# Kernel optimization log

Measured on AMD Instinct MI355X. Metric: run time of the kernel, lower is better.

The kernel has to match this reference:

```python
"""One inference step of a 4-layer hybrid decoder trunk for a prompt group and a sample group
that share every weight array.

Layer pattern (post-norm DeepNorm residual, then a Gemma-3n style per-layer input embedding):
  even layers: gated DeltaNet (4 heads, short causal conv on q/k/v, per-head decay) in parallel with
               sliding-window GQA with learned sinks (8 q heads / 2 kv heads, window 128, partial rotary),
               one combined input projection and one output projection;
  odd layers:  HGRN2 gated linear recurrence with state expansion (8 heads, 128 x 128 state per head).
Every branch has a SiLU gate path of its own width multiplying its output before the output projection.

Inputs:
  x_prompt (BATCH, SEQ, D_MODEL)            positions 0..SEQ-1
  x_sample (DEC_BATCH, DEC_SEQ, D_MODEL)    positions PAST_LEN..PAST_LEN+DEC_SEQ-1
  state_conv_a  (N_EVEN, DEC_BATCH, A_CONV-1, A_CONV_CH)        last pre-conv q|k|v rows
  state_delta_a (N_EVEN, DEC_BATCH, A_HEADS, A_DK, A_DV)        gated-delta matrix states
  cache_win_k   (N_EVEN, DEC_BATCH, WINDOW, B_KV_HEADS, B_HD)   last WINDOW rotated keys
  cache_win_v   (N_EVEN, DEC_BATCH, WINDOW, B_KV_HEADS, B_HD)   last WINDOW values
  state_hgrn_c  (N_ODD, DEC_BATCH, C_HEADS, C_DK, C_DV)         HGRN2 matrix states
  p_prompt (DEPTH, BATCH, SEQ, PLE_DIM), p_sample (DEPTH, DEC_BATCH, DEC_SEQ, PLE_DIM)
  then the weights.
Output tuple:
  (y_prompt (BATCH, SEQ, D_MODEL), y_sample (DEC_BATCH, DEC_SEQ, D_MODEL),
   conv_a_prompt (N_EVEN, BATCH, A_CONV-1, A_CONV_CH), conv_a_sample (N_EVEN, DEC_BATCH, A_CONV-1, A_CONV_CH),
   delta_a_prompt (N_EVEN, BATCH, A_HEADS, A_DK, A_DV), delta_a_sample (N_EVEN, DEC_BATCH, A_HEADS, A_DK, A_DV),
   win_k_prompt (N_EVEN, BATCH, WINDOW, B_KV_HEADS, B_HD), win_k_sample (N_EVEN, DEC_BATCH, WINDOW, B_KV_HEADS, B_HD),
   win_v_prompt (N_EVEN, BATCH, WINDOW, B_KV_HEADS, B_HD), win_v_sample (N_EVEN, DEC_BATCH, WINDOW, B_KV_HEADS, B_HD),
   hgrn_c_prompt (N_ODD, BATCH, C_HEADS, C_DK, C_DV), hgrn_c_sample (N_ODD, DEC_BATCH, C_HEADS, C_DK, C_DV))
"""
import math
import jax
import jax.numpy as jnp
from jax import lax

D_MODEL = 1024
BATCH = 4
SEQ = 4096
DEPTH = 4
DEC_BATCH = 128
DEC_SEQ = 8
PAST_LEN = 8192

F32 = jnp.float32
N_EVEN = (DEPTH + 1) // 2
N_ODD = DEPTH // 2
PLE_DIM = 256
NORM_EPS = 1e-6
MASK_NEG = -1e30
F_FLOOR = 1e-30
DEEPNORM_ALPHA = (2 * DEPTH) ** 0.25
DEEPNORM_BETA = (8 * DEPTH) ** -0.25

A_HEADS = 4
A_DK = 128
A_DV = 128
A_CONV = 4
A_CHUNK = 64
A_QK = A_HEADS * A_DK
A_VW = A_HEADS * A_DV
A_CONV_CH = 2 * A_QK + A_VW

B_HEADS = 8
B_KV_HEADS = 2
B_HD = 64
B_GROUP = B_HEADS // B_KV_HEADS
B_QW = B_HEADS * B_HD
B_KVW = B_KV_HEADS * B_HD
WINDOW = 128
ROT_DIM = B_HD // 4
ROPE_THETA = 500000.0

OFF_A_GATE = A_CONV_CH
OFF_A_DECAY = OFF_A_GATE + A_VW
OFF_A_BETA = OFF_A_DECAY + A_HEADS
OFF_B_Q = OFF_A_BETA + A_HEADS
OFF_B_K = OFF_B_Q + B_QW
OFF_B_V = OFF_B_K + B_KVW
OFF_B_GATE = OFF_B_V + B_KVW
EVEN_IN = OFF_B_GATE + B_QW
EVEN_SPLITS = (OFF_A_GATE, OFF_A_DECAY, OFF_A_BETA, OFF_B_Q, OFF_B_K, OFF_B_V, OFF_B_GATE)

C_HEADS = 8
C_DK = D_MODEL // C_HEADS
C_DV = D_MODEL // C_HEADS
C_CHUNK = 32
ODD_IN = 4 * D_MODEL


def layer_norm(x, g, b):
    xf = x.astype(F32)
    mu = jnp.mean(xf, -1, keepdims=True)
    xc = xf - mu
    var = jnp.mean(xc * xc, -1, keepdims=True)
    return (xc * lax.rsqrt(var + NORM_EPS) * g.astype(F32) + b.astype(F32)).astype(x.dtype)


def rms_norm(x, g):
    xf = x.astype(F32)
    return (xf * lax.rsqrt(jnp.mean(xf * xf, -1, keepdims=True) + NORM_EPS) * g.astype(F32)).astype(x.dtype)


def l2_normalize(t):
    tf = t.astype(F32)
    return (tf * lax.rsqrt(jnp.sum(tf * tf, -1, keepdims=True) + NORM_EPS)).astype(t.dtype)


def masked_exp(mask, d):
    return jnp.where(mask, jnp.exp(jnp.where(mask, d, 0.0)), 0.0)


def causal_conv(x, buf, w):
    l = x.shape[1]
    xp = jnp.concatenate([buf.astype(x.dtype), x], axis=1)
    y = sum(xp[:, j:j + l] * w[j] for j in range(A_CONV))
    return jax.nn.silu(y), xp[:, xp.shape[1] - (A_CONV - 1):]


def rotary(x, pos):
    inv = ROPE_THETA ** (-jnp.arange(0, ROT_DIM, 2, dtype=F32) / ROT_DIM)
    ang = pos.astype(F32)[:, None] * inv[None, :]
    cos = jnp.cos(ang)[None, :, None, :]
    sin = jnp.sin(ang)[None, :, None, :]
    xf = x.astype(F32)
    x1 = xf[..., :ROT_DIM // 2]
    x2 = xf[..., ROT_DIM // 2:ROT_DIM]
    rot = jnp.concatenate([x1 * cos - x2 * sin, x2 * cos + x1 * sin], -1).astype(x.dtype)
    return jnp.concatenate([rot, x[..., ROT_DIM:]], -1)


def pad_chunks(t, c, nc, l):
    t = jnp.pad(t, [(0, 0), (0, nc * c - l)] + [(0, 0)] * (t.ndim - 2))
    t = t.reshape((t.shape[0], nc, c) + t.shape[2:])
    return jnp.moveaxis(t, 3, 1)


def unchunk(o, l):
    nc, n, h, c, dv = o.shape
    return o.transpose(1, 0, 3, 2, 4).reshape(n, nc * c, h, dv)[:, :l]


def gated_delta_rule(q, k, v, g, beta, s0):
    '''S_t = a_t (I - b_t k_t k_t^T) S_{t-1} + b_t k_t v_t^T, o_t = S_t^T q_t / sqrt(dk), chunkwise (WY form).
    q, k (N, L, H, dk) unit norm; v (N, L, H, dv); g = log a_t (N, L, H); beta (N, L, H); s0 (N, H, dk, dv).'''
    n, l, h, dk = q.shape
    out_dtype = v.dtype
    c = min(A_CHUNK, l)
    nc = -(-l // c)
    q, k, v, g, beta = (pad_chunks(t.astype(F32), c, nc, l) for t in (q, k, v, g, beta))
    q = q * dk ** -0.5
    G = jnp.cumsum(g, axis=-1)
    idx = jnp.arange(c)
    causal = idx[:, None] >= idx[None, :]
    strict = idx[:, None] > idx[None, :]
    decay = masked_exp(causal, G[..., :, None] - G[..., None, :])
    kb = k * beta[..., None]
    a_mat = jnp.where(strict, jnp.einsum('nhcid,nhcjd->nhcij', kb, k) * decay, 0.0)
    eye = jnp.eye(c, dtype=F32)
    t_inv = lax.linalg.triangular_solve(a_mat + eye, jnp.broadcast_to(eye, a_mat.shape), left_side=True, lower=True)
    eG = jnp.exp(G)
    u = jnp.einsum('nhcij,nhcje->nhcie', t_inv, v * beta[..., None])
    w = jnp.einsum('nhcij,nhcjd->nhcid', t_inv, kb * eG[..., None])
    qk = jnp.einsum('nhcid,nhcjd->nhcij', q, k) * decay
    q_dec = q * eG[..., None]
    k_dec = k * jnp.exp(G[..., -1:] - G)[..., None]
    g_last = eG[..., -1]

    def step(s, xs):
        qk_c, q_c, k_c, u_c, w_c, gl = xs
        v_new = u_c - jnp.einsum('nhid,nhde->nhie', w_c, s)
        o = jnp.einsum('nhid,nhde->nhie', q_c, s) + jnp.einsum('nhij,nhje->nhie', qk_c, v_new)
        s = s * gl[..., None, None] + jnp.einsum('nhid,nhie->nhde', k_c, v_new)
        return s, o

    xs = tuple(jnp.moveaxis(t, 2, 0) for t in (qk, q_dec, k_dec, u, w, g_last))
    s, o = lax.scan(step, s0.astype(F32), xs)
    return unchunk(o, l).astype(out_dtype), s.astype(s0.dtype)


def hgrn2_recurrence(q, k, v, logf, s0):
    '''S_t = diag(f_t) S_{t-1} + k_t v_t^T (k_t = 1 - f_t), o_t = S_t^T q_t / sqrt(dk), chunkwise.
    q, k, logf (N, L, H, dk); v (N, L, H, dv); s0 (N, H, dk, dv).'''
    n, l, h, dk = q.shape
    out_dtype = v.dtype
    c = min(C_CHUNK, l)
    nc = -(-l // c)
    q, k, v, logf = (pad_chunks(t.astype(F32), c, nc, l) for t in (q, k, v, logf))
    q = q * dk ** -0.5
    G = jnp.cumsum(logf, axis=-2)
    idx = jnp.arange(c)
    causal = (idx[:, None] >= idx[None, :])[..., None]

    def step(s, xs):
        q_c, k_c, v_c, G_c = xs
        dec = masked_exp(causal, G_c[:, :, :, None, :] - G_c[:, :, None, :, :])
        a = jnp.einsum('nhid,nhijd,nhjd->nhij', q_c, dec, k_c)
        o = jnp.einsum('nhid,nhde->nhie', q_c * jnp.exp(G_c), s) + jnp.einsum('nhij,nhje->nhie', a, v_c)
        gl = G_c[:, :, -1]
        s = s * jnp.exp(gl)[..., None] + jnp.einsum('nhid,nhie->nhde', k_c * jnp.exp(gl[:, :, None] - G_c), v_c)
        return s, o

    xs = tuple(jnp.moveaxis(t, 2, 0) for t in (q, k, v, G))
    s, o = lax.scan(step, s0.astype(F32), xs)
    return unchunk(o, l).astype(out_dtype), s.astype(s0.dtype)


def sink_attention(q, k, v, mask, sinks):
    s = jnp.einsum('...qhgd,...khd->...hgqk', q, k).astype(F32) * B_HD ** -0.5
    s = jnp.where(mask, s, MASK_NEG)
    sink = sinks.astype(F32).reshape(B_KV_HEADS, B_GROUP, 1, 1)
    m = jnp.maximum(jnp.max(s, -1, keepdims=True), sink)
    p = jnp.where(mask, jnp.exp(s - m), 0.0)
    probs = p / (jnp.sum(p, -1, keepdims=True) + jnp.exp(sink - m))
    return jnp.einsum('...hgqk,...khd->...qhgd', probs.astype(v.dtype), v)


def swa_prompt(q, k, v, sinks):
    n, l = q.shape[:2]
    nb = l // WINDOW
    qb = q.reshape(n, nb, WINDOW, B_KV_HEADS, B_GROUP, B_HD)
    kb = k.reshape(n, nb, WINDOW, B_KV_HEADS, B_HD)
    vb = v.reshape(n, nb, WINDOW, B_KV_HEADS, B_HD)
    shift = lambda t: jnp.concatenate([jnp.zeros_like(t[:, :1]), t[:, :-1]], axis=1)
    kx = jnp.concatenate([shift(kb), kb], axis=2)
    vx = jnp.concatenate([shift(vb), vb], axis=2)
    qi = jnp.arange(WINDOW)[:, None] + WINDOW
    kj = jnp.arange(2 * WINDOW)[None, :]
    rel = qi - kj
    band = (rel >= 0) & (rel <= WINDOW)
    valid = (jnp.arange(nb)[:, None, None] > 0) | (kj >= WINDOW)[None]
    mask = (band[None] & valid)[:, None, None]
    return sink_attention(qb, kx, vx, mask, sinks).reshape(n, l, B_QW)


def swa_sample(q, k, v, k_buf, v_buf, sinks):
    n, l = q.shape[:2]
    kx = jnp.concatenate([k_buf.astype(k.dtype), k], axis=1)
    vx = jnp.concatenate([v_buf.astype(v.dtype), v], axis=1)
    qi = jnp.arange(l)[:, None] + WINDOW
    kj = jnp.arange(WINDOW + l)[None, :]
    rel = qi - kj
    mask = (rel >= 0) & (rel <= WINDOW)
    o = sink_attention(q.reshape(n, l, B_KV_HEADS, B_GROUP, B_HD), kx, vx, mask, sinks)
    return o.reshape(n, l, B_QW), kx[:, l:], vx[:, l:]


def even_mixer(x, pos, conv_buf, s0, win_k, win_v, w_in, conv_w, a_log, dt_bias, norm_g, sinks, w_out):
    n, l, _ = x.shape
    qkv_a, gate_a, a_in, b_in, q_b, k_b, v_b, gate_b = jnp.split(x @ w_in, EVEN_SPLITS, axis=-1)
    qkv_a, new_conv = causal_conv(qkv_a, conv_buf, conv_w)
    q_a, k_a, v_a = jnp.split(qkv_a, (A_QK, 2 * A_QK), axis=-1)
    q_a = l2_normalize(q_a.reshape(n, l, A_HEADS, A_DK))
    k_a = l2_normalize(k_a.reshape(n, l, A_HEADS, A_DK))
    v_a = v_a.reshape(n, l, A_HEADS, A_DV)
    log_decay = -jnp.exp(a_log.astype(F32)) * jax.nn.softplus(a_in.astype(F32) + dt_bias.astype(F32))
    beta = jax.nn.sigmoid(b_in.astype(F32))
    o_a, new_s = gated_delta_rule(q_a, k_a, v_a, log_decay, beta, s0)
    o_a = rms_norm(o_a, norm_g).reshape(n, l, A_VW) * jax.nn.silu(gate_a)
    q_b = rotary(q_b.reshape(n, l, B_HEADS, B_HD), pos)
    k_b = rotary(k_b.reshape(n, l, B_KV_HEADS, B_HD), pos)
    v_b = v_b.reshape(n, l, B_KV_HEADS, B_HD)
    if win_k is None:
        o_b = swa_prompt(q_b, k_b, v_b, sinks)
        new_k, new_v = k_b[:, l - WINDOW:], v_b[:, l - WINDOW:]
    else:
        o_b, new_k, new_v = swa_sample(q_b, k_b, v_b, win_k, win_v, sinks)
    o_b = o_b * jax.nn.silu(gate_b)
    y = jnp.concatenate([o_a, o_b], axis=-1) @ w_out
    return y, new_conv, new_s, new_k, new_v


def odd_mixer(x, s0, lb, w_in, norm_g, w_out):
    n, l, _ = x.shape
    q, f, i, gate = jnp.split(x @ w_in, 4, axis=-1)
    q = jax.nn.silu(q).reshape(n, l, C_HEADS, C_DK)
    zf = f.astype(F32)
    fg = lb + (1.0 - lb) * jax.nn.sigmoid(zf)
    logf = jnp.log(jnp.maximum(fg, F_FLOOR)).reshape(n, l, C_HEADS, C_DK)
    k = ((1.0 - lb) * jax.nn.sigmoid(-zf)).reshape(n, l, C_HEADS, C_DK)
    v = i.reshape(n, l, C_HEADS, C_DV)
    o, new_s = hgrn2_recurrence(q, k, v, logf, s0)
    o = rms_norm(o, norm_g).reshape(n, l, D_MODEL) * jax.nn.silu(gate)
    return o @ w_out, new_s


def post_layer(x, y, p, g, b, w_ple_proj, w_ple_gate):
    h = layer_norm(DEEPNORM_ALPHA * x + y, g, b)
    return h + jax.nn.sigmoid(h @ w_ple_gate) * (p @ w_ple_proj)


def setup_inputs(seed: int = 0) -> dict:
    key = jax.random.key(seed)
    ks = jax.random.split(key, 32)
    nrm = lambda k, shape, scale=1.0: scale * jax.random.normal(k, shape, dtype=F32)
    a_log = jnp.log(jax.random.uniform(ks[11], (N_EVEN, A_HEADS), F32, 1.0, 16.0))
    dt = jnp.exp(jax.random.uniform(ks[12], (N_EVEN, A_HEADS), F32, math.log(1e-3), math.log(1e-1)))
    dt_bias = dt + jnp.log(-jnp.expm1(-dt))
    return {
        'x_prompt': nrm(ks[0], (BATCH, SEQ, D_MODEL)),
        'x_sample': nrm(ks[1], (DEC_BATCH, DEC_SEQ, D_MODEL)),
        'state_conv_a': nrm(ks[2], (N_EVEN, DEC_BATCH, A_CONV - 1, A_CONV_CH)),
        'state_delta_a': nrm(ks[3], (N_EVEN, DEC_BATCH, A_HEADS, A_DK, A_DV), 0.3),
        'cache_win_k': nrm(ks[4], (N_EVEN, DEC_BATCH, WINDOW, B_KV_HEADS, B_HD)),
        'cache_win_v': nrm(ks[5], (N_EVEN, DEC_BATCH, WINDOW, B_KV_HEADS, B_HD)),
        'state_hgrn_c': nrm(ks[6], (N_ODD, DEC_BATCH, C_HEADS, C_DK, C_DV), 0.3),
        'p_prompt': nrm(ks[7], (DEPTH, BATCH, SEQ, PLE_DIM)),
        'p_sample': nrm(ks[8], (DEPTH, DEC_BATCH, DEC_SEQ, PLE_DIM)),
        'w_in_even': nrm(ks[9], (N_EVEN, D_MODEL, EVEN_IN), D_MODEL ** -0.5),
        'conv_w_a': nrm(ks[10], (N_EVEN, A_CONV, A_CONV_CH), A_CONV ** -0.5),
        'a_log': a_log,
        'dt_bias': dt_bias,
        'norm_a': 1.0 + nrm(ks[13], (N_EVEN, A_DV), 0.02),
        'sinks_b': nrm(ks[14], (N_EVEN, B_HEADS)),
        'w_out_even': nrm(ks[15], (N_EVEN, D_MODEL, D_MODEL), DEEPNORM_BETA * D_MODEL ** -0.5),
        'w_in_odd': nrm(ks[16], (N_ODD, D_MODEL, ODD_IN), D_MODEL ** -0.5),
        'lb_raw': 1.0 + nrm(ks[17], (N_ODD, D_MODEL), 0.1),
        'norm_c': 1.0 + nrm(ks[18], (N_ODD, C_DV), 0.02),
        'w_out_odd': nrm(ks[19], (N_ODD, D_MODEL, D_MODEL), DEEPNORM_BETA * D_MODEL ** -0.5),
        'ln_g': 1.0 + nrm(ks[20], (DEPTH, D_MODEL), 0.02),
        'ln_b': nrm(ks[21], (DEPTH, D_MODEL), 0.02),
        'w_ple_proj': nrm(ks[22], (DEPTH, PLE_DIM, D_MODEL), PLE_DIM ** -0.5),
        'w_ple_gate': nrm(ks[23], (DEPTH, D_MODEL, D_MODEL), D_MODEL ** -0.5),
    }


def reference(x_prompt, x_sample, state_conv_a, state_delta_a, cache_win_k, cache_win_v, state_hgrn_c,
              p_prompt, p_sample, w_in_even, conv_w_a, a_log, dt_bias, norm_a, sinks_b, w_out_even,
              w_in_odd, lb_raw, norm_c, w_out_odd, ln_g, ln_b, w_ple_proj, w_ple_gate):
    n_p, l_p = x_prompt.shape[:2]
    l_s = x_sample.shape[1]
    pos_p = jnp.arange(l_p)
    pos_s = PAST_LEN + jnp.arange(l_s)
    lb_sm = jax.nn.softmax(lb_raw.astype(F32), axis=0)
    lb_all = jnp.cumsum(lb_sm, axis=0) - lb_sm[0]
    conv_p, conv_s, delta_p, delta_s = [], [], [], []
    wk_p, wk_s, wv_p, wv_s, hg_p, hg_s = [], [], [], [], [], []
    hp, hs = x_prompt, x_sample
    for layer in range(DEPTH):
        j = layer // 2
        if layer % 2 == 0:
            wts = (w_in_even[j], conv_w_a[j], a_log[j], dt_bias[j], norm_a[j], sinks_b[j], w_out_even[j])
            conv0 = jnp.zeros((n_p, A_CONV - 1, A_CONV_CH), hp.dtype)
            s0 = jnp.zeros((n_p, A_HEADS, A_DK, A_DV), hp.dtype)
            yp, c1, s1, k1, v1 = even_mixer(hp, pos_p, conv0, s0, None, None, *wts)
            ys, c2, s2, k2, v2 = even_mixer(hs, pos_s, state_conv_a[j], state_delta_a[j],
                                            cache_win_k[j], cache_win_v[j], *wts)
            conv_p.append(c1); conv_s.append(c2)
            delta_p.append(s1); delta_s.append(s2)
            wk_p.append(k1); wk_s.append(k2)
            wv_p.append(v1); wv_s.append(v2)
        else:
            s0 = jnp.zeros((n_p, C_HEADS, C_DK, C_DV), hp.dtype)
            yp, s1 = odd_mixer(hp, s0, lb_all[j], w_in_odd[j], norm_c[j], w_out_odd[j])
            ys, s2 = odd_mixer(hs, state_hgrn_c[j], lb_all[j], w_in_odd[j], norm_c[j], w_out_odd[j])
            hg_p.append(s1); hg_s.append(s2)
        hp = post_layer(hp, yp, p_prompt[layer], ln_g[layer], ln_b[layer], w_ple_proj[layer], w_ple_gate[layer])
        hs = post_layer(hs, ys, p_sample[layer], ln_g[layer], ln_b[layer], w_ple_proj[layer], w_ple_gate[layer])
    return (hp, hs, jnp.stack(conv_p), jnp.stack(conv_s), jnp.stack(delta_p), jnp.stack(delta_s),
            jnp.stack(wk_p), jnp.stack(wk_s), jnp.stack(wv_p), jnp.stack(wv_s), jnp.stack(hg_p), jnp.stack(hg_s))
```

## Files before the change

### kernel.hip

```cpp
#include <hip/hip_runtime.h>
#include <hip/hip_cooperative_groups.h>
#include <cstdio>
namespace cg = cooperative_groups;
#include <stdint.h>
#include <math.h>

typedef unsigned short bf16_t;
typedef __attribute__((ext_vector_type(8))) short bf16x8;
typedef __attribute__((ext_vector_type(4))) float f32x4;

constexpr int D = 1024;
constexpr int NB = 4, SEQ = 4096, NS = 128, LS = 8;
constexpr int TP = NB * SEQ;
constexpr int TS = NS * LS;
constexpr int T = TP + TS;
constexpr int PLE = 256;
constexpr int EVEN_IN = 3336, EVEN_LD = 3456, ODD_LD = 4096;
constexpr int CONV_CH = 1536;
constexpr int C_QKV = 0, C_GA = 1536, C_QB = 2048, C_KB = 2560, C_VB = 2688, C_GB = 2816, C_AB = 3328;
constexpr float ALPHA = 1.681792830507429f;
constexpr float EPS = 1e-6f;

typedef __bf16 hw_bf16x2 __attribute__((ext_vector_type(2)));
typedef float hw_f32x2 __attribute__((ext_vector_type(2)));
__device__ __forceinline__ bf16_t f2bf(float f) { return __builtin_bit_cast(unsigned short, (__bf16)f); }
__device__ __forceinline__ unsigned pack_bf16(float lo, float hi) { const hw_f32x2 v = {lo, hi}; return __builtin_bit_cast(unsigned, __builtin_convertvector(v, hw_bf16x2)); }
__device__ __forceinline__ float4 unpack4(uint2 v) {
    float4 r; r.x = __uint_as_float(v.x << 16); r.y = __uint_as_float(v.x & 0xffff0000u); r.z = __uint_as_float(v.y << 16); r.w = __uint_as_float(v.y & 0xffff0000u); return r;
}
__device__ __forceinline__ void unpack8(const uint4 v, float (&f)[8]) {
    f[0] = __uint_as_float(v.x << 16); f[1] = __uint_as_float(v.x & 0xffff0000u); f[2] = __uint_as_float(v.y << 16); f[3] = __uint_as_float(v.y & 0xffff0000u);
    f[4] = __uint_as_float(v.z << 16); f[5] = __uint_as_float(v.z & 0xffff0000u); f[6] = __uint_as_float(v.w << 16); f[7] = __uint_as_float(v.w & 0xffff0000u);
}
__device__ __forceinline__ float bf2f(bf16_t h) { return __uint_as_float(((unsigned)h) << 16); }
__device__ __forceinline__ float sigmoidf_(float x) { return 1.0f / (1.0f + __expf(-x)); }
__device__ __forceinline__ float siluf_(float x) { return x / (1.0f + __expf(-x)); }
__device__ __forceinline__ float softplusf_(float x) { return fmaxf(x, 0.0f) + log1pf(__expf(-fabsf(x))); }

__shared__ __attribute__((aligned(16))) char g_smem[65536];

__device__ __forceinline__ int tid_opaque() { int t = threadIdx.x; asm volatile("" : "+v"(t)); return t; }

#define MEMFENCE() asm volatile("" ::: "memory")
#define LAUNDER(ptr) asm volatile("" : "+v"(ptr))

#define LAS __attribute__((address_space(3)))
__device__ __forceinline__ unsigned lds_base_addr() { return (unsigned)(size_t)(LAS char*)g_smem; }
__device__ __forceinline__ void glds16_asm(const void* gsrc, unsigned lds_dst) {
    unsigned keep;
    asm volatile("s_mov_b32 %0, m0\n\ts_mov_b32 m0, %2\n\ts_nop 0\n\tglobal_load_lds_dwordx4 %1, off\n\ts_mov_b32 m0, %0" : "=&s"(keep) : "v"(gsrc), "s"(lds_dst) : "memory");
}

struct Params {
    const float* x_prompt; const float* x_sample; const float* state_conv; const float* state_delta;
    const float* cache_k; const float* cache_v; const float* state_hgrn; const float* p_prompt; const float* p_sample;
    const float* w_in_even; const float* conv_w; const float* a_log; const float* dt_bias; const float* norm_a; const float* sinks;
    const float* w_out_even; const float* w_in_odd; const float* lb_raw; const float* norm_c; const float* w_out_odd;
    const float* ln_g; const float* ln_b; const float* w_ple_proj; const float* w_ple_gate;
    float* y_prompt; float* y_sample; float* conv_p; float* conv_s; float* delta_p; float* delta_s;
    float* wk_p; float* wk_s; float* wv_p; float* wv_s; float* hg_p; float* hg_s;
    bf16_t* wt_in_even; bf16_t* wt_out_even; bf16_t* wt_in_odd; bf16_t* wt_out_odd; bf16_t* wt_gate; bf16_t* wt_proj;
    bf16_t* p2; bf16_t* xb; bf16_t* qb; bf16_t* pb; bf16_t* proj; float* aux; float* rope;
    bf16_t* dnqkv; float* dngb; float* dno; bf16_t* qr; float* kr; bf16_t* krb; bf16_t* vT; bf16_t* kcat; bf16_t* vTcat; float* hgo; char* hgrec; char* hgv; char* dnrec; char* dnsp; float* dngl; unsigned* bar;
};

__device__ __forceinline__ int even_col_map(int n) {
    if (n < 2048) return n;
    if (n < 3328) return n + 8;
    if (n < 3336) return n - 3328 + 2048;
    return -1;
}
__device__ __forceinline__ void ph_transpose(const float* __restrict__ src, bf16_t* __restrict__ dst, int K, int Nsrc, int Ndst, int remap, char* smem, int bid, int nblk) {
    const int tidx = tid_opaque();
    float (*tile)[65] = (float (*)[65])smem;
    const int ntn = Ndst / 64, ntk = K / 64;
    for (int tIdx = bid; tIdx < ntn * ntk; tIdx += nblk) {
        const int tn = tIdx % ntn, tk = tIdx / ntn;
        const int n0 = tn * 64, k0 = tk * 64;
#pragma unroll
        for (int u = 0; u < 4; ++u) {
            const int e = tidx + 256 * u, kk = e >> 4, n4 = (e & 15) * 4;
            const int n = n0 + n4;
            const int sn = remap ? even_col_map(n) : n;
            float4 v = make_float4(0.f, 0.f, 0.f, 0.f);
            if (sn >= 0 && sn + 3 < Nsrc) v = *(const float4*)(src + (size_t)(k0 + kk) * Nsrc + sn);
            tile[kk][n4] = v.x; tile[kk][n4 + 1] = v.y; tile[kk][n4 + 2] = v.z; tile[kk][n4 + 3] = v.w;
        }
        __syncthreads();
#pragma unroll
        for (int u = 0; u < 2; ++u) {
            const int e = tidx + 256 * u, nn = e >> 3, kc = (e & 7) * 8;
            uint4 o;
            o.x = pack_bf16(tile[kc][nn], tile[kc + 1][nn]); o.y = pack_bf16(tile[kc + 2][nn], tile[kc + 3][nn]);
            o.z = pack_bf16(tile[kc + 4][nn], tile[kc + 5][nn]); o.w = pack_bf16(tile[kc + 6][nn], tile[kc + 7][nn]);
            *(uint4*)(dst + (size_t)(n0 + nn) * K + k0 + kc) = o;
        }
        __syncthreads();
    }
}

__device__ __forceinline__ void ph_weights(const Params& p, int layer, char* smem, int bid, int nblk) {
    const int j = layer >> 1;
    __syncthreads();
    if ((layer & 1) == 0) {
        ph_transpose(p.w_in_even + (size_t)j * D * EVEN_IN, p.wt_in_even + (size_t)j * EVEN_LD * D, D, EVEN_IN, EVEN_LD, 1, smem, bid, nblk);
        ph_transpose(p.w_out_even + (size_t)j * D * D, p.wt_out_even + (size_t)j * D * D, D, D, D, 0, smem, bid, nblk);
    } else {
        ph_transpose(p.w_in_odd + (size_t)j * D * ODD_LD, p.wt_in_odd + (size_t)j * ODD_LD * D, D, ODD_LD, ODD_LD, 0, smem, bid, nblk);
        ph_transpose(p.w_out_odd + (size_t)j * D * D, p.wt_out_odd + (size_t)j * D * D, D, D, D, 0, smem, bid, nblk);
    }
    ph_transpose(p.w_ple_gate + (size_t)layer * D * D, p.wt_gate + (size_t)layer * D * D, D, D, D, 0, smem, bid, nblk);
    ph_transpose(p.w_ple_proj + (size_t)layer * PLE * D, p.wt_proj + (size_t)layer * D * PLE, PLE, D, D, 0, smem, bid, nblk);
}

__device__ __forceinline__ void ph_prep_act(const Params& p) {
    const int tidx = tid_opaque();
    const size_t gtid = (size_t)blockIdx.x * 256 + tidx, gsz = (size_t)gridDim.x * 256;
    for (size_t i = gtid; i < (size_t)T * D / 4; i += gsz) {
        const size_t e = i * 4; const int t = (int)(e / D);
        const float4 v = (t < TP) ? *(const float4*)(p.x_prompt + e) : *(const float4*)(p.x_sample + (e - (size_t)TP * D));
        ushort4 o; o.x = f2bf(v.x); o.y = f2bf(v.y); o.z = f2bf(v.z); o.w = f2bf(v.w);
        *(ushort4*)(p.xb + e) = o;
    }
    for (size_t i = gtid; i < (size_t)(SEQ + LS) * 8; i += gsz) {
        const int pi = (int)(i / 8), fi = (int)(i % 8);
        const float pos = (pi < SEQ) ? (float)pi : (float)(8192 + pi - SEQ);
        const float inv = powf(500000.0f, -(float)(2 * fi) / 16.0f);
        const float ang = pos * inv;
        float s, c; sincosf(ang, &s, &c);
        p.rope[(size_t)pi * 16 + fi] = c; p.rope[(size_t)pi * 16 + 8 + fi] = s;
    }
}

template <int TS>
__device__ __forceinline__ void gemm_mainloop(f32x4 (&acc)[TS / 32][TS / 32], const bf16_t* __restrict__ A, int lda, const bf16_t* __restrict__ Bt, int ldb,
                                              int K, int row0, int col0, char* smem) {
    constexpr int NI = TS / 64, F = TS / 32, WT = TS / 2, OPB = TS * 64, SS = 2 * OPB;
    const int tidx = tid_opaque();
    const int lane = tidx & 63, wid = tidx >> 6;
    const int wr = wid >> 1, wc = wid & 1;
    const int nk = K / 32;
    const int srow = wid * (16 * NI) + (lane >> 2), schk = (lane & 3) ^ (2 * (lane >> 5));
    const bf16_t* gA = A + (size_t)(row0 + srow) * lda + schk * 8;
    const bf16_t* gB = Bt + (size_t)(col0 + srow) * ldb + schk * 8;
    const unsigned lbase = __builtin_amdgcn_readfirstlane(lds_base_addr() + wid * (NI * 1024));
#define GSTAGE(stage, kt_) { const unsigned d_ = lbase + (stage) * SS; const int k0_ = (kt_) * 32; \
        glds16_asm(gA + k0_, d_); if (NI == 2) glds16_asm(gA + (size_t)16 * lda + k0_, d_ + 1024); \
        glds16_asm(gB + k0_, d_ + OPB); if (NI == 2) glds16_asm(gB + (size_t)16 * ldb + k0_, d_ + OPB + 1024); }
    const int fr = lane & 15, fq = lane >> 4;
    const int foff = fr * 64 + ((fq ^ (2 * (fr >> 3))) << 4);
    __syncthreads();
    GSTAGE(0, 0);
    if (nk > 1) GSTAGE(1, 1);
    if (nk > 2) GSTAGE(2, 2);
#pragma unroll 1
    for (int kt = 0; kt < nk; ++kt) {
        if (NI == 2) {
            if (kt + 2 < nk) asm volatile("s_waitcnt vmcnt(8)" ::: "memory");
            else if (kt + 1 < nk) asm volatile("s_waitcnt vmcnt(4)" ::: "memory");
            else asm volatile("s_waitcnt vmcnt(0)" ::: "memory");
        } else {
            if (kt + 2 < nk) asm volatile("s_waitcnt vmcnt(4)" ::: "memory");
            else if (kt + 1 < nk) asm volatile("s_waitcnt vmcnt(2)" ::: "memory");
            else asm volatile("s_waitcnt vmcnt(0)" ::: "memory");
        }
        __builtin_amdgcn_s_barrier();
        MEMFENCE();
        if (kt + 3 < nk) GSTAGE((kt + 3) & 3, kt + 3);
        const char* sA = smem + (kt & 3) * SS + foff;
        const char* sB = sA + OPB;
        bf16x8 af[F], bfr[F];
#pragma unroll
        for (int m = 0; m < F; ++m) af[m] = *(const bf16x8*)(sA + (wr * WT + m * 16) * 64);
#pragma unroll
        for (int n = 0; n < F; ++n) bfr[n] = *(const bf16x8*)(sB + (wc * WT + n * 16) * 64);
#pragma unroll
        for (int m = 0; m < F; ++m)
#pragma unroll
            for (int n = 0; n < F; ++n)
                acc[m][n] = __builtin_amdgcn_mfma_f32_16x16x32_bf16(bfr[n], af[m], acc[m][n], 0, 0, 0);
    }
    asm volatile("s_waitcnt lgkmcnt(0)" ::: "memory");
    __syncthreads();
#undef GSTAGE
}

struct TileCtx { int x, lb, nlb; };
__device__ __forceinline__ bool gemm_next(const TileCtx& tc, int it, int ntn, int& pm, int& pn, int& quarter) {
    const int total = (tc.x < 0 ? 136 : 17) * ntn;
    const int full_rounds = total / tc.nlb, nfull = full_rounds * tc.nlb;
    int i;
    if (it < full_rounds) { i = tc.lb + it * tc.nlb; quarter = -1; }
    else {
        const int qi = tc.lb + (it - full_rounds) * tc.nlb;
        if (qi >= 4 * (total - nfull)) return false;
        i = nfull + (qi >> 2); quarter = qi & 3;
    }
    if (tc.x < 0) { pm = i / ntn; pn = i % ntn; return true; }
    const int g = i / (17 * 8);
    const int w = (ntn - g * 8) < 8 ? (ntn - g * 8) : 8;
    const int r = i - g * 17 * 8;
    pm = tc.x * 17 + r / w; pn = g * 8 + r % w;
    return true;
}

template <int EPI, int TS>
__device__ __forceinline__ void gemm_tile_body(const Params& p, const bf16_t* __restrict__ A, const bf16_t* __restrict__ Bt, int K, int layer, int row0, int col0, char* smem) {
    constexpr int F = TS / 32, WT = TS / 2, ELD = TS * 2 + 16, CH = TS / 8, RPP = 256 / CH, NP = TS / RPP;
    const int tidx = tid_opaque();
    const int lane = tidx & 63, wid = tidx >> 6, wr = wid >> 1, wc = wid & 1;
    f32x4 acc[F][F];
#pragma unroll
    for (int m = 0; m < F; ++m)
#pragma unroll
        for (int n = 0; n < F; ++n) acc[m][n] = (f32x4){0.f, 0.f, 0.f, 0.f};
    gemm_mainloop<TS>(acc, A, K, Bt, K, K, row0, col0, smem);
    if (EPI == 0) {
        const int j = layer >> 1;
        if ((col0 & ~127) == C_AB || col0 < CONV_CH) {
#pragma unroll
            for (int m = 0; m < F; ++m) {
                const int row = row0 + wr * WT + m * 16 + (lane & 15);
#pragma unroll
                for (int n = 0; n < F; ++n) {
                    const int col = col0 + wc * WT + n * 16 + 4 * (lane >> 4);
                    const f32x4 v = acc[m][n];
                    if (col >= C_AB && col < C_AB + 8) *(float4*)(p.aux + (size_t)row * 8 + (col - C_AB)) = make_float4(v[0], v[1], v[2], v[3]);
                    if (col < CONV_CH) {
                        if (row < TP) {
                            const int b = row / SEQ, sq = row % SEQ;
                            if (sq >= SEQ - 3) *(float4*)(p.conv_p + (((size_t)j * NB + b) * 3 + (sq - (SEQ - 3))) * CONV_CH + col) = make_float4(v[0], v[1], v[2], v[3]);
                        } else {
                            const int r2 = row - TP, nn = r2 / LS, sq = r2 % LS;
                            if (sq >= LS - 3) *(float4*)(p.conv_s + (((size_t)j * NS + nn) * 3 + (sq - (LS - 3))) * CONV_CH + col) = make_float4(v[0], v[1], v[2], v[3]);
                        }
                    }
                }
            }
        }
    }
#pragma unroll
    for (int m = 0; m < F; ++m) {
        const int r = wr * WT + m * 16 + (lane & 15);
#pragma unroll
        for (int n = 0; n < F; ++n) {
            const int c = wc * WT + n * 16 + 4 * (lane >> 4);
            uint2 o; o.x = pack_bf16(acc[m][n][0], acc[m][n][1]); o.y = pack_bf16(acc[m][n][2], acc[m][n][3]);
            *(uint2*)(smem + r * ELD + c * 2) = o;
        }
    }
    __syncthreads();
    const int chunk = tidx & (CH - 1), rbase = tidx / CH;
#pragma unroll
    for (int i = 0; i < NP; ++i) {
        const int rl = rbase + RPP * i, row = row0 + rl, col = col0 + chunk * 8;
        const uint4 sv = *(const uint4*)(smem + rl * ELD + chunk * 16);
        if (EPI == 0) *(uint4*)(p.proj + (size_t)row * EVEN_LD + col) = sv;
        else if (EPI == 1) *(uint4*)(p.proj + (size_t)row * ODD_LD + col) = sv;
        else if (EPI == 3) *(uint4*)(p.p2 + (size_t)row * D + col) = sv;
        else {
            const float4 a0 = unpack4(make_uint2(sv.x, sv.y)), a1 = unpack4(make_uint2(sv.z, sv.w));
            if (EPI == 2) {
                uint4* xp = (uint4*)(p.xb + (size_t)row * D + col);
                const uint4 xv = *xp;
                const float4 x0 = unpack4(make_uint2(xv.x, xv.y)), x1 = unpack4(make_uint2(xv.z, xv.w));
                uint4 o;
                o.x = pack_bf16(ALPHA * x0.x + a0.x, ALPHA * x0.y + a0.y); o.y = pack_bf16(ALPHA * x0.z + a0.z, ALPHA * x0.w + a0.w);
                o.z = pack_bf16(ALPHA * x1.x + a1.x, ALPHA * x1.y + a1.y); o.w = pack_bf16(ALPHA * x1.z + a1.z, ALPHA * x1.w + a1.w);
                *xp = o;
            } else {
                const uint4 hv = *(const uint4*)(p.qb + (size_t)row * D + col);
                const uint4 pv = *(const uint4*)(p.p2 + (size_t)row * D + col);
                const float4 x0 = unpack4(make_uint2(hv.x, hv.y)), x1 = unpack4(make_uint2(hv.z, hv.w));
                const float4 p0 = unpack4(make_uint2(pv.x, pv.y)), p1 = unpack4(make_uint2(pv.z, pv.w));
                float4 o0, o1;
                o0.x = x0.x + sigmoidf_(a0.x) * p0.x; o0.y = x0.y + sigmoidf_(a0.y) * p0.y; o0.z = x0.z + sigmoidf_(a0.z) * p0.z; o0.w = x0.w + sigmoidf_(a0.w) * p0.w;
                o1.x = x1.x + sigmoidf_(a1.x) * p1.x; o1.y = x1.y + sigmoidf_(a1.y) * p1.y; o1.z = x1.z + sigmoidf_(a1.z) * p1.z; o1.w = x1.w + sigmoidf_(a1.w) * p1.w;
                if (layer == 3) {
                    float* yp = (row < TP) ? p.y_prompt + (size_t)row * D + col : p.y_sample + (size_t)(row - TP) * D + col;
                    *(float4*)yp = o0; *(float4*)(yp + 4) = o1;
                } else {
                    uint4 ob; ob.x = pack_bf16(o0.x, o0.y); ob.y = pack_bf16(o0.z, o0.w); ob.z = pack_bf16(o1.x, o1.y); ob.w = pack_bf16(o1.z, o1.w);
                    *(uint4*)(p.xb + (size_t)row * D + col) = ob;
                }
            }
        }
    }
}

__device__ __forceinline__ void gemm_mainloop_256(f32x4 (&acc)[8][4], const bf16_t* __restrict__ A, int lda, const bf16_t* __restrict__ Bt, int ldb,
                                                  int K, int row0, int col0, char* smem) {
    const int tidx = tid_opaque();
    const int lane = tidx & 63, wid = tidx >> 6;
    const int wr = wid >> 1, wc = wid & 1;
    const int nk = K / 32;
    const int schk = (lane & 3) ^ (2 * (lane >> 5));
    const bf16_t* gA = A + (size_t)(row0 + wid * 64 + (lane >> 2)) * lda + schk * 8;
    const bf16_t* gB = Bt + (size_t)(col0 + wid * 32 + (lane >> 2)) * ldb + schk * 8;
    const unsigned lA = __builtin_amdgcn_readfirstlane(lds_base_addr() + wid * 4096);
    const unsigned lB = __builtin_amdgcn_readfirstlane(lds_base_addr() + 16384 + wid * 2048);
#define GSTAGE2(stage, kt_) { const int k0_ = (kt_) * 32; const unsigned so_ = (stage) * 24576; \
        glds16_asm(gA + k0_, lA + so_); glds16_asm(gA + (size_t)16 * lda + k0_, lA + so_ + 1024); glds16_asm(gA + (size_t)32 * lda + k0_, lA + so_ + 2048); glds16_asm(gA + (size_t)48 * lda + k0_, lA + so_ + 3072); \
        glds16_asm(gB + k0_, lB + so_); glds16_asm(gB + (size_t)16 * ldb + k0_, lB + so_ + 1024); }
    const int fr = lane & 15, fq = lane >> 4;
    const int foff = fr * 64 + ((fq ^ (2 * (fr >> 3))) << 4);
    __syncthreads();
    GSTAGE2(0, 0);
#pragma unroll 1
    for (int kt = 0; kt < nk; ++kt) {
        asm volatile("s_waitcnt vmcnt(0)" ::: "memory");
        __builtin_amdgcn_s_barrier();
        MEMFENCE();
        if (kt + 1 < nk) GSTAGE2((kt + 1) & 1, kt + 1);
        const char* sA = smem + (kt & 1) * 24576 + foff;
        const char* sB = sA + 16384;
        bf16x8 bfr[4];
#pragma unroll
        for (int n = 0; n < 4; ++n) bfr[n] = *(const bf16x8*)(sB + (wc * 64 + n * 16) * 64);
#pragma unroll
        for (int m = 0; m < 8; ++m) {
            const bf16x8 af = *(const bf16x8*)(sA + (wr * 128 + m * 16) * 64);
#pragma unroll
            for (int n = 0; n < 4; ++n)
                acc[m][n] = __builtin_amdgcn_mfma_f32_16x16x32_bf16(bfr[n], af, acc[m][n], 0, 0, 0);
        }
    }
    asm volatile("s_waitcnt lgkmcnt(0)" ::: "memory");
    __syncthreads();
#undef GSTAGE2
}

template <int EPI>
__device__ __forceinline__ void gemm_tile_256(const Params& p, const bf16_t* __restrict__ A, const bf16_t* __restrict__ Bt, int K, int layer, int row0, int col0, char* smem) {
    constexpr int ELD = 272;
    const int tidx = tid_opaque();
    const int lane = tidx & 63, wid = tidx >> 6, wr = wid >> 1, wc = wid & 1;
    f32x4 acc[8][4];
#pragma unroll
    for (int m = 0; m < 8; ++m)
#pragma unroll
        for (int n = 0; n < 4; ++n) acc[m][n] = (f32x4){0.f, 0.f, 0.f, 0.f};
    gemm_mainloop_256(acc, A, K, Bt, K, K, row0, col0, smem);
    if (EPI == 0) {
        const int j = layer >> 1;
        if (col0 == C_AB || col0 < CONV_CH) {
#pragma unroll
            for (int m = 0; m < 8; ++m) {
                const int row = row0 + wr * 128 + m * 16 + (lane & 15);
#pragma unroll
                for (int n = 0; n < 4; ++n) {
                    const int col = col0 + wc * 64 + n * 16 + 4 * (lane >> 4);
                    const f32x4 v = acc[m][n];
                    if (col >= C_AB && col < C_AB + 8) *(float4*)(p.aux + (size_t)row * 8 + (col - C_AB)) = make_float4(v[0], v[1], v[2], v[3]);
                    if (col < CONV_CH) {
                        if (row < TP) {
                            const int b = row / SEQ, sq = row % SEQ;
                            if (sq >= SEQ - 3) *(float4*)(p.conv_p + (((size_t)j * NB + b) * 3 + (sq - (SEQ - 3))) * CONV_CH + col) = make_float4(v[0], v[1], v[2], v[3]);
                        } else {
                            const int r2 = row - TP, nn = r2 / LS, sq = r2 % LS;
                            if (sq >= LS - 3) *(float4*)(p.conv_s + (((size_t)j * NS + nn) * 3 + (sq - (LS - 3))) * CONV_CH + col) = make_float4(v[0], v[1], v[2], v[3]);
                        }
                    }
                }
            }
        }
    }
#pragma unroll
    for (int hf = 0; hf < 2; ++hf) {
        if (wr == hf) {
#pragma unroll
            for (int m = 0; m < 8; ++m) {
                const int r = m * 16 + (lane & 15);
#pragma unroll
                for (int n = 0; n < 4; ++n) {
                    const int c = wc * 64 + n * 16 + 4 * (lane >> 4);
                    uint2 o; o.x = pack_bf16(acc[m][n][0], acc[m][n][1]); o.y = pack_bf16(acc[m][n][2], acc[m][n][3]);
                    *(uint2*)(smem + r * ELD + c * 2) = o;
                }
            }
        }
        __syncthreads();
        const int chunk = tidx & 15, rbase = tidx >> 4;
#pragma unroll
        for (int i = 0; i < 8; ++i) {
            const int rl = rbase + 16 * i, row = row0 + hf * 128 + rl, col = col0 + chunk * 8;
            const uint4 sv = *(const uint4*)(smem + rl * ELD + chunk * 16);
            if (EPI == 0) *(uint4*)(p.proj + (size_t)row * EVEN_LD + col) = sv;
            else *(uint4*)(p.proj + (size_t)row * ODD_LD + col) = sv;
        }
        __syncthreads();
    }
}

template <int EPI>
__device__ __forceinline__ void ph_gemm_in(const Params& p, const bf16_t* __restrict__ A, const bf16_t* __restrict__ Bt, int N, int K, int layer, char* smem) {
    const int ntn = N / 128, nt = 68 * ntn, G = gridDim.x;
    const int full = nt / G;
    for (int it = 0; it < full; ++it) {
        const int i = blockIdx.x + it * G;
        gemm_tile_256<EPI>(p, A, Bt, K, layer, (i / ntn) * 256, (i % ntn) * 128, smem);
    }
    const int rem = nt - full * G;
    for (int q = blockIdx.x; q < 2 * rem; q += G) {
        const int i = full * G + (q >> 1);
        gemm_tile_body<EPI, 128>(p, A, Bt, K, layer, (i / ntn) * 256 + (q & 1) * 128, (i % ntn) * 128, smem);
    }
}

template <int EPI>
__device__ __forceinline__ void ph_gemm(const Params& p, const TileCtx& tc, const bf16_t* __restrict__ A, const bf16_t* __restrict__ Bt, int N, int K, int layer, char* smem) {
    const int ntn = N / 128;
    for (int it = 0;; ++it) {
        int pm, pn, quarter;
        if (!gemm_next(tc, it, ntn, pm, pn, quarter)) break;
        if (quarter < 0) gemm_tile_body<EPI, 128>(p, A, Bt, K, layer, pm * 128, pn * 128, smem);
        else gemm_tile_body<EPI, 64>(p, A, Bt, K, layer, pm * 128 + (quarter >> 1) * 64, pn * 128 + (quarter & 1) * 64, smem);
    }
}

__device__ __forceinline__ void ph_layernorm(const Params& p, int layer, char* smem) {
    const int tidx = tid_opaque();
    const float* g = p.ln_g + (size_t)layer * D; const float* b = p.ln_b + (size_t)layer * D;
    const int lane = tidx & 63;
    const int wave = blockIdx.x * 4 + (tidx >> 6), nw = gridDim.x * 4;
    for (int row = wave; row < T; row += nw) {
        const bf16_t* xr = p.xb + (size_t)row * D + lane * 8;
        float v[2][8];
#pragma unroll
        for (int u = 0; u < 2; ++u) unpack8(*(const uint4*)(xr + u * 512), v[u]);
        float s = 0.f;
#pragma unroll
        for (int u = 0; u < 2; ++u)
#pragma unroll
            for (int i = 0; i < 8; ++i) s += v[u][i];
        for (int o = 32; o > 0; o >>= 1) s += __shfl_xor(s, o);
        const float mu = s * (1.0f / D);
        float q = 0.f;
#pragma unroll
        for (int u = 0; u < 2; ++u)
#pragma unroll
            for (int i = 0; i < 8; ++i) { v[u][i] -= mu; q += v[u][i] * v[u][i]; }
        for (int o = 32; o > 0; o >>= 1) q += __shfl_xor(q, o);
        const float rs = rsqrtf(q * (1.0f / D) + EPS);
#pragma unroll
        for (int u = 0; u < 2; ++u) {
            const float* gp = g + lane * 8 + u * 512; const float* bp = b + lane * 8 + u * 512;
            const float4 g0 = *(const float4*)gp, g1 = *(const float4*)(gp + 4), b0 = *(const float4*)bp, b1 = *(const float4*)(bp + 4);
            uint4 ob;
            ob.x = pack_bf16(v[u][0] * rs * g0.x + b0.x, v[u][1] * rs * g0.y + b0.y); ob.y = pack_bf16(v[u][2] * rs * g0.z + b0.z, v[u][3] * rs * g0.w + b0.w);
            ob.z = pack_bf16(v[u][4] * rs * g1.x + b1.x, v[u][5] * rs * g1.y + b1.y); ob.w = pack_bf16(v[u][6] * rs * g1.z + b1.z, v[u][7] * rs * g1.w + b1.w);
            *(uint4*)(p.qb + (size_t)row * D + lane * 8 + u * 512) = ob;
        }
    }
}

__device__ __forceinline__ void ph_conv_p(const Params& p, int layer) {
    const int tidx = tid_opaque();
    const size_t gtid = (size_t)blockIdx.x * 256 + tidx, gsz = (size_t)gridDim.x * 256;
    for (size_t i = gtid; i < (size_t)T * PLE / 4; i += gsz) {
        const size_t e = i * 4;
        const int t = (int)(e / PLE);
        const float4 v = (t < TP) ? *(const float4*)(p.p_prompt + (size_t)layer * TP * PLE + e) : *(const float4*)(p.p_sample + (size_t)layer * TS * PLE + (e - (size_t)TP * PLE));
        ushort4 o; o.x = f2bf(v.x); o.y = f2bf(v.y); o.z = f2bf(v.z); o.w = f2bf(v.w);
        *(ushort4*)(p.pb + e) = o;
    }
}

__device__ __forceinline__ void tok_info(int t, int& smp, int& seq, int& s) {
    if (t < TP) { smp = 0; seq = t / SEQ; s = t % SEQ; } else { smp = 1; seq = (t - TP) / LS; s = (t - TP) % LS; }
}

__device__ __forceinline__ void ph_dn_pre(const Params& p, int j) {
    const int tidx = tid_opaque();
    const int lane = tidx & 63;
    const int wave = blockIdx.x * 4 + (tidx >> 6), nw = gridDim.x * 4;
    const float* cw = p.conv_w + (size_t)j * 4 * CONV_CH;
    for (int item = TP * 4 + wave; item < T * 4; item += nw) {
        const int t = item >> 2, h = item & 3;
        int smp, seq, s; tok_info(t, smp, seq, s);
        float out[3][2];
#pragma unroll
        for (int part = 0; part < 3; ++part) {
#pragma unroll
            for (int u = 0; u < 2; ++u) {
                const int c = part * 512 + h * 128 + lane + 64 * u;
                float y = 0.f;
#pragma unroll
                for (int jj = 0; jj < 4; ++jj) {
                    const int sp = s - 3 + jj;
                    float xv;
                    if (sp >= 0) xv = bf2f(p.proj[(size_t)(t - 3 + jj) * EVEN_LD + C_QKV + c]);
                    else if (smp) xv = p.state_conv[(((size_t)j * NS + seq) * 3 + (sp + 3)) * CONV_CH + c];
                    else xv = 0.f;
                    y += cw[jj * CONV_CH + c] * xv;
                }
                out[part][u] = siluf_(y);
            }
        }
#pragma unroll
        for (int part = 0; part < 2; ++part) {
            float ss = out[part][0] * out[part][0] + out[part][1] * out[part][1];
            for (int o = 32; o > 0; o >>= 1) ss += __shfl_xor(ss, o);
            const float r = rsqrtf(ss + EPS);
            out[part][0] *= r; out[part][1] *= r;
        }
#pragma unroll
        for (int part = 0; part < 3; ++part)
#pragma unroll
            for (int u = 0; u < 2; ++u)
                p.dnqkv[(size_t)(t - TP) * CONV_CH + part * 512 + h * 128 + lane + 64 * u] = f2bf(out[part][u]);
        if (lane == 0) {
            const float a_in = p.aux[(size_t)t * 8 + h], b_in = p.aux[(size_t)t * 8 + 4 + h];
            const float g = -__expf(p.a_log[j * 4 + h]) * softplusf_(a_in + p.dt_bias[j * 4 + h]);
            p.dngb[(size_t)(t - TP) * 8 + h] = g;
            p.dngb[(size_t)(t - TP) * 8 + 4 + h] = sigmoidf_(b_in);
        }
    }
}

__device__ __forceinline__ void ph_dn_rec(const Params& p, int j, int bid, int nblk) {
    const int tidx = tid_opaque();
    const int lane = tidx & 63;
    const int wave = (tidx >> 6) * nblk + bid, nw = nblk * 4;
    const int e = lane & 3, dg = lane >> 2;
    const int nitems = (NB + NS) * 4 * 32;
    for (int item = NB * 4 * 32 + wave; item < nitems; item += nw) {
        const int es = item & 31, h = (item >> 5) & 3, st = item >> 7;
        const int smp = st >= NB, seq = smp ? st - NB : st;
        const int t0 = smp ? TP + seq * LS : seq * SEQ, len = smp ? LS : SEQ;
        const int ec = es * 4 + e;
        float S[8];
        if (smp) {
            const float* s0 = p.state_delta + (((size_t)j * NS + seq) * 4 + h) * 128 * 128;
#pragma unroll
            for (int i = 0; i < 8; ++i) S[i] = s0[(size_t)(dg * 8 + i) * 128 + ec];
        } else {
#pragma unroll
            for (int i = 0; i < 8; ++i) S[i] = 0.f;
        }
        for (int s = 0; s < len; ++s) {
            const int t = t0 + s;
            const bf16x8 qv = *(const bf16x8*)(p.dnqkv + (size_t)(t - TP) * CONV_CH + h * 128 + dg * 8);
            const bf16x8 kv = *(const bf16x8*)(p.dnqkv + (size_t)(t - TP) * CONV_CH + 512 + h * 128 + dg * 8);
            const float v = bf2f(p.dnqkv[(size_t)(t - TP) * CONV_CH + 1024 + h * 128 + ec]);
            const float g = p.dngb[(size_t)(t - TP) * 8 + h], beta = p.dngb[(size_t)(t - TP) * 8 + 4 + h];
            float q[8], k[8];
#pragma unroll
            for (int i = 0; i < 8; ++i) { q[i] = bf2f((bf16_t)qv[i]); k[i] = bf2f((bf16_t)kv[i]); }
            float kS = 0.f, qS = 0.f, qk = 0.f;
#pragma unroll
            for (int i = 0; i < 8; ++i) { kS += k[i] * S[i]; qS += q[i] * S[i]; qk += q[i] * k[i]; }
            for (int o = 4; o < 64; o <<= 1) { kS += __shfl_xor(kS, o); qS += __shfl_xor(qS, o); qk += __shfl_xor(qk, o); }
            const float a = __expf(g);
            const float vn = beta * (v - a * kS);
            const float o = 0.08838834764831845f * (a * qS + qk * vn);
#pragma unroll
            for (int i = 0; i < 8; ++i) S[i] = a * S[i] + k[i] * vn;
            if (dg == 0) p.dno[(size_t)(t - TP) * 512 + h * 128 + ec] = o;
        }
        float* so = smp ? p.delta_s + (((size_t)j * NS + seq) * 4 + h) * 128 * 128 : p.delta_p + (((size_t)j * NB + seq) * 4 + h) * 128 * 128;
#pragma unroll
        for (int i = 0; i < 8; ++i) so[(size_t)(dg * 8 + i) * 128 + ec] = S[i];
    }
}

__device__ __forceinline__ void ph_dn_post(const Params& p, int j) {
    const int tidx = tid_opaque();
    const int lane = tidx & 63;
    const int wave = blockIdx.x * 4 + (tidx >> 6), nw = gridDim.x * 4;
    for (int item = TP * 4 + wave; item < T * 4; item += nw) {
        const int t = item >> 2, h = item & 3;
        const float o0 = p.dno[(size_t)(t - TP) * 512 + h * 128 + lane], o1 = p.dno[(size_t)(t - TP) * 512 + h * 128 + lane + 64];
        float ss = o0 * o0 + o1 * o1;
        for (int o = 32; o > 0; o >>= 1) ss += __shfl_xor(ss, o);
        const float r = rsqrtf(ss * (1.0f / 128.0f) + EPS);
        const float g0 = bf2f(p.proj[(size_t)t * EVEN_LD + C_GA + h * 128 + lane]), g1 = bf2f(p.proj[(size_t)t * EVEN_LD + C_GA + h * 128 + lane + 64]);
        p.qb[(size_t)t * D + h * 128 + lane] = f2bf(o0 * r * p.norm_a[j * 128 + lane] * siluf_(g0));
        p.qb[(size_t)t * D + h * 128 + lane + 64] = f2bf(o1 * r * p.norm_a[j * 128 + lane + 64] * siluf_(g1));
    }
}


constexpr int DR_N = 0, DR_B = 32768, DR_Q = 65536, DR_O = 81920, DR_SIZE = 98304;
constexpr int DN_R1 = 0, DN_R2 = 16384, DN_R3 = 32768, DN_R4 = 49152, DN_R5 = 58368;


__device__ __forceinline__ void ph_dn_prep(const Params& p, int j, char* smem) {
    char* const smem0 = smem;
    const float* cw = p.conv_w + (size_t)j * 4 * CONV_CH;
    for (int item = blockIdx.x; item < 16 * 64; item += gridDim.x) {
        const int st = item >> 6, c = item & 63, b = st >> 2, h = st & 3;
        const int t0 = b * SEQ + c * 64;
        char* rec = p.dnrec + (size_t)item * DR_SIZE;
        const int tidx = tid_opaque();
        char* smem = smem0; LAUNDER(smem);
        float* sG = (float*)(smem + DN_R5);
        float* sBeta = sG + 64;
        float* sRq = sBeta + 64;
        float* sRk = sRq + 64;
        float* sFw = sRk + 64;
        float* sFk = sFw + 64;
        float* sg0 = sFk + 64;
        float* sA = (float*)(smem + DN_R1);
        const int lane = tidx & 63, wid = tidx >> 6, n = lane & 15, q = lane >> 4;
        __syncthreads();
        if (tidx < 64) {
            const int t = t0 + tidx;
            const float a_in = p.aux[(size_t)t * 8 + h], b_in = p.aux[(size_t)t * 8 + 4 + h];
            sg0[tidx] = -__expf(p.a_log[j * 4 + h]) * softplusf_(a_in + p.dt_bias[j * 4 + h]);
            sBeta[tidx] = sigmoidf_(b_in);
        }
        __syncthreads();
        if (tidx < 64) {
            float G = 0.f;
            for (int k = 0; k <= tidx; ++k) G += sg0[k];
            sG[tidx] = G;
        }
        float X[64];
        {
            const int cch = tidx & 127;
            if (tidx < 128) {
                const int colq = h * 128 + cch, colk = 512 + h * 128 + cch;
                const float wq0 = cw[colq], wq1 = cw[CONV_CH + colq], wq2 = cw[2 * CONV_CH + colq], wq3 = cw[3 * CONV_CH + colq];
                const float wk0 = cw[colk], wk1 = cw[CONV_CH + colk], wk2 = cw[2 * CONV_CH + colk], wk3 = cw[3 * CONV_CH + colk];
                float q0 = 0.f, q1 = 0.f, q2 = 0.f, k0 = 0.f, k1 = 0.f, k2 = 0.f;
                if (c > 0) {
                    const bf16_t* r0 = p.proj + (size_t)(t0 - 3) * EVEN_LD + C_QKV;
                    q0 = bf2f(r0[colq]); q1 = bf2f(r0[EVEN_LD + colq]); q2 = bf2f(r0[2 * EVEN_LD + colq]);
                    k0 = bf2f(r0[colk]); k1 = bf2f(r0[EVEN_LD + colk]); k2 = bf2f(r0[2 * EVEN_LD + colk]);
                }
                const bf16_t* r = p.proj + (size_t)t0 * EVEN_LD + C_QKV + colq;
                bf16_t lq[8], lk[8], nq[8], nk[8];
#pragma unroll
                for (int u = 0; u < 8; ++u) { lq[u] = r[(size_t)u * EVEN_LD]; lk[u] = r[(size_t)u * EVEN_LD + 512]; }
#pragma unroll
                for (int bb = 0; bb < 8; ++bb) {
                    if (bb < 7) {
#pragma unroll
                        for (int u = 0; u < 8; ++u) { nq[u] = r[(size_t)(bb * 8 + 8 + u) * EVEN_LD]; nk[u] = r[(size_t)(bb * 8 + 8 + u) * EVEN_LD + 512]; }
                    }
#pragma unroll
                    for (int u = 0; u < 8; ++u) {
                        const int i = bb * 8 + u;
                        const float q3 = bf2f(lq[u]), k3 = bf2f(lk[u]);
                        const float yq = siluf_(wq0 * q0 + wq1 * q1 + wq2 * q2 + wq3 * q3);
                        const float yk = siluf_(wk0 * k0 + wk1 * k1 + wk2 * k2 + wk3 * k3);
                        q0 = q1; q1 = q2; q2 = q3; k0 = k1; k1 = k2; k2 = k3;
                        X[i] = yk;
                        *(bf16_t*)(smem + DN_R1 + i * 256 + ((((cch >> 3) ^ (i & 15)) << 4) | ((cch & 7) << 1))) = f2bf(yq);
                        *(bf16_t*)(smem + DN_R2 + i * 256 + ((((cch >> 3) ^ (i & 15)) << 4) | ((cch & 7) << 1))) = f2bf(yk);
                        *(bf16_t*)(smem + DN_R3 + cch * 128 + ((((i >> 3) ^ (cch & 7)) << 4) | ((i & 7) << 1))) = f2bf(yk);
                    }
#pragma unroll
                    for (int u = 0; u < 8; ++u) { lq[u] = nq[u]; lk[u] = nk[u]; asm volatile("" : "+v"(X[bb * 8 + u])); }
                    MEMFENCE();
                }
            } else {
                const int colv = 1024 + h * 128 + cch;
                const float w0 = cw[colv], w1 = cw[CONV_CH + colv], w2 = cw[2 * CONV_CH + colv], w3 = cw[3 * CONV_CH + colv];
                float v0 = 0.f, v1 = 0.f, v2 = 0.f;
                if (c > 0) {
                    const bf16_t* r0 = p.proj + (size_t)(t0 - 3) * EVEN_LD + C_QKV;
                    v0 = bf2f(r0[colv]); v1 = bf2f(r0[EVEN_LD + colv]); v2 = bf2f(r0[2 * EVEN_LD + colv]);
                }
                const bf16_t* r = p.proj + (size_t)t0 * EVEN_LD + C_QKV + colv;
                bf16_t lv[8], nv[8];
#pragma unroll
                for (int u = 0; u < 8; ++u) lv[u] = r[(size_t)u * EVEN_LD];
#pragma unroll
                for (int bb = 0; bb < 8; ++bb) {
                    if (bb < 7) {
#pragma unroll
                        for (int u = 0; u < 8; ++u) nv[u] = r[(size_t)(bb * 8 + 8 + u) * EVEN_LD];
                    }
#pragma unroll
                    for (int u = 0; u < 8; ++u) {
                        const float v3 = bf2f(lv[u]);
                        X[bb * 8 + u] = siluf_(w0 * v0 + w1 * v1 + w2 * v2 + w3 * v3);
                        v0 = v1; v1 = v2; v2 = v3;
                    }
#pragma unroll
                    for (int u = 0; u < 8; ++u) { lv[u] = nv[u]; asm volatile("" : "+v"(X[bb * 8 + u])); }
                    MEMFENCE();
                }
            }
        }
        __syncthreads();
        {
            const int i = tidx >> 2, qt = tidx & 3;
            float sq = 0.f, sk = 0.f;
#pragma unroll
            for (int u = 0; u < 4; ++u) {
                const int chn = (qt * 4 + u) ^ (i & 15);
                const bf16x8 a = *(const bf16x8*)(smem + DN_R1 + i * 256 + (chn << 4));
                const bf16x8 bb = *(const bf16x8*)(smem + DN_R2 + i * 256 + (chn << 4));
#pragma unroll
                for (int e = 0; e < 8; ++e) { const float x = bf2f((bf16_t)a[e]), y = bf2f((bf16_t)bb[e]); sq += x * x; sk += y * y; }
            }
            sq += __shfl_xor(sq, 1); sq += __shfl_xor(sq, 2);
            sk += __shfl_xor(sk, 1); sk += __shfl_xor(sk, 2);
            if (qt == 0) {
                const float rq = rsqrtf(sq + EPS) * 0.08838834764831845f, rk = rsqrtf(sk + EPS);
                const float G = sG[i], Gl = sG[63];
                sRq[i] = rq; sRk[i] = rk;
                sFw[i] = rk * sBeta[i] * __expf(G);
                sFk[i] = rk * __expf(Gl - G);
            }
        }
        __syncthreads();
        {
            const int dd = tidx & 127, cg = tidx >> 7;
#pragma unroll
            for (int u = 0; u < 4; ++u) {
                const int chn = cg * 4 + u;
                char* ptr = smem + DN_R3 + dd * 128 + ((chn ^ (dd & 7)) << 4);
                const uint4 v = *(const uint4*)ptr;
                const float* f = sFk + chn * 8;
                uint4 o;
                o.x = pack_bf16(__uint_as_float(v.x << 16) * f[0], __uint_as_float(v.x & 0xffff0000u) * f[1]);
                o.y = pack_bf16(__uint_as_float(v.y << 16) * f[2], __uint_as_float(v.y & 0xffff0000u) * f[3]);
                o.z = pack_bf16(__uint_as_float(v.z << 16) * f[4], __uint_as_float(v.z & 0xffff0000u) * f[5]);
                o.w = pack_bf16(__uint_as_float(v.w << 16) * f[6], __uint_as_float(v.w & 0xffff0000u) * f[7]);
                *(uint4*)ptr = o;
            }
        }
        const int irow = wid * 16 + n;
        {
            const float fq = sRq[irow] * __expf(sG[irow]);
#pragma unroll
            for (int kk = 0; kk < 4; ++kk) {
                uint4 o;
                {
                    const int chn = ((2 * kk) * 2 + (q >> 1)) ^ (irow & 15);
                    const float4 f = unpack4(*(const uint2*)(smem + DN_R1 + irow * 256 + (chn << 4) + ((q & 1) << 3)));
                    o.x = pack_bf16(f.x * fq, f.y * fq); o.y = pack_bf16(f.z * fq, f.w * fq);
                }
                {
                    const int chn = ((2 * kk + 1) * 2 + (q >> 1)) ^ (irow & 15);
                    const float4 f = unpack4(*(const uint2*)(smem + DN_R1 + irow * 256 + (chn << 4) + ((q & 1) << 3)));
                    o.z = pack_bf16(f.x * fq, f.y * fq); o.w = pack_bf16(f.z * fq, f.w * fq);
                }
                *(uint4*)(rec + DR_Q + (((wid * 4 + kk) * 64) + lane) * 16) = o;
            }
        }
        {
            bf16x8 kfi[4], qfi[4];
#pragma unroll
            for (int kk = 0; kk < 4; ++kk) {
                const int chn = (kk * 4 + q) ^ (irow & 15);
                kfi[kk] = *(const bf16x8*)(smem + DN_R2 + irow * 256 + (chn << 4));
                qfi[kk] = *(const bf16x8*)(smem + DN_R1 + irow * 256 + (chn << 4));
            }
            const float Gi = sG[irow], bi = sBeta[irow], rki = sRk[irow], rqi = sRq[irow];
            __syncthreads();
#pragma unroll
            for (int jt = 0; jt < 4; ++jt) {
                f32x4 aA = {0.f, 0.f, 0.f, 0.f}, aQ = {0.f, 0.f, 0.f, 0.f};
                if (jt <= wid) {
                    const int jrow = jt * 16 + n;
#pragma unroll
                    for (int kk = 0; kk < 4; ++kk) {
                        const int chn = (kk * 4 + q) ^ (jrow & 15);
                        const bf16x8 kfj = *(const bf16x8*)(smem + DN_R2 + jrow * 256 + (chn << 4));
                        aA = __builtin_amdgcn_mfma_f32_16x16x32_bf16(kfj, kfi[kk], aA, 0, 0, 0);
                        aQ = __builtin_amdgcn_mfma_f32_16x16x32_bf16(kfj, qfi[kk], aQ, 0, 0, 0);
                    }
                }
                float qkv[4], av[4];
#pragma unroll
                for (int rr = 0; rr < 4; ++rr) {
                    const int jj = jt * 16 + 4 * q + rr;
                    const float dec = (jj <= irow) ? __expf(Gi - sG[jj]) : 0.f;
                    const float rkj = sRk[jj];
                    qkv[rr] = rqi * rkj * aQ[rr] * dec;
                    av[rr] = (jj < irow) ? bi * rki * rkj * aA[rr] * dec : 0.f;
                }
                uint2 o; o.x = pack_bf16(qkv[0], qkv[1]); o.y = pack_bf16(qkv[2], qkv[3]);
                *(uint2*)(smem + DN_R4 + irow * 144 + (jt * 16 + 4 * q) * 2) = o;
                *(float4*)(sA + irow * 64 + jt * 16 + 4 * q) = make_float4(av[0], av[1], av[2], av[3]);
            }
        }
        __syncthreads();
        {
            const float* fac = (tidx < 128) ? sFw : sBeta;
            const float* sAl = sA;
            asm volatile("" : "+v"(sAl));
#pragma unroll
            for (int i4 = 0; i4 < 16; ++i4) {
                const float4 f = *(const float4*)(fac + i4 * 4);
                X[i4 * 4] *= f.x; X[i4 * 4 + 1] *= f.y; X[i4 * 4 + 2] *= f.z; X[i4 * 4 + 3] *= f.w;
            }
#pragma unroll
            for (int ib = 0; ib < 8; ++ib) {
                float a[8];
#pragma unroll
                for (int r = 0; r < 8; ++r) a[r] = X[8 * ib + r];
#pragma unroll
                for (int jb = 0; jb < 2 * ib; ++jb) {
#pragma unroll
                    for (int r = 0; r < 8; ++r) {
                        const float4 av = *(const float4*)(sAl + (8 * ib + r) * 64 + 4 * jb);
                        a[r] -= av.x * X[4 * jb]; a[r] -= av.y * X[4 * jb + 1]; a[r] -= av.z * X[4 * jb + 2]; a[r] -= av.w * X[4 * jb + 3];
                    }
                }
#pragma unroll
                for (int r = 1; r < 8; ++r) {
                    const float4 d0 = *(const float4*)(sAl + (8 * ib + r) * 64 + 8 * ib), d1 = *(const float4*)(sAl + (8 * ib + r) * 64 + 8 * ib + 4);
                    const float dv[8] = {d0.x, d0.y, d0.z, d0.w, d1.x, d1.y, d1.z, d1.w};
#pragma unroll
                    for (int c = 0; c < 8; ++c) if (c < r) a[r] -= dv[c] * a[c];
                }
#pragma unroll
                for (int r = 0; r < 8; ++r) X[8 * ib + r] = a[r];
                asm volatile("" : "+v"(X[8 * ib]), "+v"(X[8 * ib + 1]), "+v"(X[8 * ib + 2]), "+v"(X[8 * ib + 3]), "+v"(X[8 * ib + 4]), "+v"(X[8 * ib + 5]), "+v"(X[8 * ib + 6]), "+v"(X[8 * ib + 7]) :: "memory");
            }
        }
        __syncthreads();
        {
            const int cch = tidx & 127;
            char* base = smem + ((tidx < 128) ? DN_R2 : DN_R1) + cch * 128;
#pragma unroll
            for (int chn = 0; chn < 8; ++chn) {
                uint4 o;
                o.x = pack_bf16(X[chn * 8 + 0], X[chn * 8 + 1]); o.y = pack_bf16(X[chn * 8 + 2], X[chn * 8 + 3]);
                o.z = pack_bf16(X[chn * 8 + 4], X[chn * 8 + 5]); o.w = pack_bf16(X[chn * 8 + 6], X[chn * 8 + 7]);
                *(uint4*)(base + ((chn ^ (cch & 7)) << 4)) = o;
            }
        }
        if (tidx == 0) p.dngl[item] = __expf(sG[63]);
        __syncthreads();
#define TFRAG(REG, r0, kj) (*(const bf16x8*)(smem + (REG) + ((r0) + n) * 128 + (((((kj) * 4 + q)) ^ (((r0) + n) & 7)) << 4)))
        {
            f32x4 acc[2][8];
#pragma unroll
            for (int a = 0; a < 2; ++a)
#pragma unroll
                for (int nt = 0; nt < 8; ++nt) acc[a][nt] = (f32x4){0.f, 0.f, 0.f, 0.f};
#pragma unroll
            for (int kj = 0; kj < 2; ++kj) {
                const bf16x8 kd0 = TFRAG(DN_R3, (2 * wid) * 16, kj), kd1 = TFRAG(DN_R3, (2 * wid + 1) * 16, kj);
#pragma unroll
                for (int nt = 0; nt < 8; ++nt) {
                    const bf16x8 wf = TFRAG(DN_R2, nt * 16, kj);
                    acc[0][nt] = __builtin_amdgcn_mfma_f32_16x16x32_bf16(wf, kd0, acc[0][nt], 0, 0, 0);
                    acc[1][nt] = __builtin_amdgcn_mfma_f32_16x16x32_bf16(wf, kd1, acc[1][nt], 0, 0, 0);
                }
            }
#pragma unroll
            for (int a = 0; a < 2; ++a)
#pragma unroll
                for (int kk = 0; kk < 4; ++kk) {
                    const f32x4 lo = acc[a][2 * kk], hi = acc[a][2 * kk + 1];
                    uint4 o;
                    o.x = pack_bf16(-lo[0], -lo[1]); o.y = pack_bf16(-lo[2], -lo[3]); o.z = pack_bf16(-hi[0], -hi[1]); o.w = pack_bf16(-hi[2], -hi[3]);
                    *(uint4*)(rec + DR_N + ((((2 * wid + a) * 4 + kk) * 64) + lane) * 16) = o;
                }
        }
        {
            f32x4 acc[8][2];
#pragma unroll
            for (int mt = 0; mt < 8; ++mt) { acc[mt][0] = (f32x4){0.f, 0.f, 0.f, 0.f}; acc[mt][1] = (f32x4){0.f, 0.f, 0.f, 0.f}; }
#pragma unroll
            for (int kj = 0; kj < 2; ++kj) {
                const bf16x8 u0 = TFRAG(DN_R1, (2 * wid) * 16, kj), u1 = TFRAG(DN_R1, (2 * wid + 1) * 16, kj);
#pragma unroll
                for (int mt = 0; mt < 8; ++mt) {
                    const bf16x8 kd = TFRAG(DN_R3, mt * 16, kj);
                    acc[mt][0] = __builtin_amdgcn_mfma_f32_16x16x32_bf16(kd, u0, acc[mt][0], 0, 0, 0);
                    acc[mt][1] = __builtin_amdgcn_mfma_f32_16x16x32_bf16(kd, u1, acc[mt][1], 0, 0, 0);
                }
            }
#pragma unroll
            for (int mt = 0; mt < 8; ++mt)
#pragma unroll
                for (int a = 0; a < 2; ++a) {
                    uint2 o; o.x = pack_bf16(acc[mt][a][0], acc[mt][a][1]); o.y = pack_bf16(acc[mt][a][2], acc[mt][a][3]);
                    *(uint2*)(rec + DR_B + ((((2 * wid + a) * 8 + mt) * 64) + lane) * 8) = o;
                }
        }
        {
            bf16x8 qkf[2];
#pragma unroll
            for (int kj = 0; kj < 2; ++kj) qkf[kj] = *(const bf16x8*)(smem + DN_R4 + irow * 144 + (kj * 32 + 8 * q) * 2);
            f32x4 pq[8];
#pragma unroll
            for (int dt = 0; dt < 8; ++dt) {
                pq[dt] = (f32x4){0.f, 0.f, 0.f, 0.f};
#pragma unroll
                for (int kj = 0; kj < 2; ++kj) pq[dt] = __builtin_amdgcn_mfma_f32_16x16x32_bf16(TFRAG(DN_R2, dt * 16, kj), qkf[kj], pq[dt], 0, 0, 0);
            }
#pragma unroll
            for (int kk = 0; kk < 4; ++kk) {
                uint4* qp = (uint4*)(rec + DR_Q + (((wid * 4 + kk) * 64) + lane) * 16);
                const uint4 qv = *qp;
                const float4 lo = unpack4(make_uint2(qv.x, qv.y)), hi = unpack4(make_uint2(qv.z, qv.w));
                uint4 o;
                o.x = pack_bf16(lo.x - pq[2 * kk][0], lo.y - pq[2 * kk][1]);
                o.y = pack_bf16(lo.z - pq[2 * kk][2], lo.w - pq[2 * kk][3]);
                o.z = pack_bf16(hi.x - pq[2 * kk + 1][0], hi.y - pq[2 * kk + 1][1]);
                o.w = pack_bf16(hi.z - pq[2 * kk + 1][2], hi.w - pq[2 * kk + 1][3]);
                *qp = o;
            }
#pragma unroll
            for (int et = 0; et < 8; ++et) {
                f32x4 po = {0.f, 0.f, 0.f, 0.f};
#pragma unroll
                for (int kj = 0; kj < 2; ++kj) po = __builtin_amdgcn_mfma_f32_16x16x32_bf16(TFRAG(DN_R1, et * 16, kj), qkf[kj], po, 0, 0, 0);
                uint2 o; o.x = pack_bf16(po[0], po[1]); o.y = pack_bf16(po[2], po[3]);
                *(uint2*)(rec + DR_O + (((wid * 8 + et) * 64) + lane) * 8) = o;
            }
        }
#undef TFRAG
    }
}

__device__ __forceinline__ void ph_dn_scan(const Params& p, int j, char* smem, int item0) {
    const int tidx = tid_opaque();
    const int lane = tidx & 63, wid = tidx >> 6, n = lane & 15, q = lane >> 4;
    const unsigned lbase = __builtin_amdgcn_readfirstlane(lds_base_addr() + wid * 1024);
    for (int item = item0; item < 32; item += gridDim.x) {
        const int st = item >> 1, et = (item & 1) * 4 + wid;
        const int b = st >> 2, h = st & 3;
        f32x4 acc[8];
#pragma unroll
        for (int mt = 0; mt < 8; ++mt) acc[mt] = (f32x4){0.f, 0.f, 0.f, 0.f};
        const char* rec = p.dnrec + (size_t)st * 64 * DR_SIZE;
        const char* nsrc = rec + DR_N + tidx * 16;
        char* sp = p.dnsp + (size_t)st * 64 * 32768 + (et >> 1) * 8192 + (et & 1) * 1024 + lane * 16;
        const char* brec = rec + DR_B + (size_t)et * 8 * 512 + lane * 8;
        __syncthreads();
#pragma unroll
        for (int k = 0; k < 8; ++k) glds16_asm(nsrc + k * 4096, lbase + k * 4096);
        uint2 bcur[8];
#pragma unroll
        for (int mt = 0; mt < 8; ++mt) bcur[mt] = *(const uint2*)(brec + mt * 512);
        float gl = p.dngl[st * 64];
        asm volatile("s_waitcnt vmcnt(0)" ::: "memory");
        __syncthreads();
#pragma unroll 1
        for (int c = 0; c < 64; ++c) {
            const char* slot = smem + (c & 1) * 32768;
            bf16x8 sB[4];
#pragma unroll
            for (int kk = 0; kk < 4; ++kk) {
                const f32x4 lo = acc[2 * kk], hi = acc[2 * kk + 1];
                uint4 cu;
                cu.x = pack_bf16(lo[0], lo[1]); cu.y = pack_bf16(lo[2], lo[3]); cu.z = pack_bf16(hi[0], hi[1]); cu.w = pack_bf16(hi[2], hi[3]);
                sB[kk] = __builtin_bit_cast(bf16x8, cu);
                *(uint4*)(sp + (size_t)c * 32768 + kk * 2048) = cu;
            }
#pragma unroll
            for (int mt = 0; mt < 8; ++mt) {
                const float4 b0 = unpack4(bcur[mt]);
                acc[mt][0] = gl * acc[mt][0] + b0.x; acc[mt][1] = gl * acc[mt][1] + b0.y; acc[mt][2] = gl * acc[mt][2] + b0.z; acc[mt][3] = gl * acc[mt][3] + b0.w;
            }
            {
                const int cn = (c + 1 < 64) ? c + 1 : c;
                const char* nb = brec + (size_t)cn * DR_SIZE;
#pragma unroll
                for (int mt = 0; mt < 8; ++mt) bcur[mt] = *(const uint2*)(nb + mt * 512);
                gl = p.dngl[st * 64 + cn];
                if (c + 1 < 64) {
                    const unsigned dst = lbase + ((c + 1) & 1) * 32768;
#pragma unroll
                    for (int k = 0; k < 8; ++k) glds16_asm(nsrc + (size_t)(c + 1) * DR_SIZE + k * 4096, dst + k * 4096);
                }
            }
#pragma unroll
            for (int mt = 0; mt < 8; ++mt) {
                f32x4 c0 = acc[mt];
#pragma unroll
                for (int kk = 0; kk < 4; ++kk) {
                    const bf16x8 nf = *(const bf16x8*)(slot + ((mt * 4 + kk) * 64 + lane) * 16);
                    c0 = __builtin_amdgcn_mfma_f32_16x16x32_bf16(nf, sB[kk], c0, 0, 0, 0);
                }
                acc[mt] = c0;
            }
            asm volatile("s_waitcnt vmcnt(0) lgkmcnt(0)" ::: "memory");
            __builtin_amdgcn_s_barrier();
            MEMFENCE();
        }
        float* so = p.delta_p + (((size_t)j * NB + b) * 4 + h) * 128 * 128;
#pragma unroll
        for (int mt = 0; mt < 8; ++mt)
#pragma unroll
            for (int rr = 0; rr < 4; ++rr) so[(size_t)(mt * 16 + 4 * q + rr) * 128 + et * 16 + n] = acc[mt][rr];
    }
}

__device__ __forceinline__ void ph_dn_out(const Params& p, int j) {
    const int tidx = tid_opaque();
    const int lane = tidx & 63, wid = tidx >> 6, n = lane & 15, q = lane >> 4;
    for (int item = blockIdx.x; item < 16 * 64; item += gridDim.x) {
        const int st = item >> 6, c = item & 63, b = st >> 2, h = st & 3;
        const char* rec = p.dnrec + (size_t)item * DR_SIZE;
        const char* sp = p.dnsp + (size_t)item * 32768 + lane * 16;
        bf16x8 qf[4];
#pragma unroll
        for (int kk = 0; kk < 4; ++kk) qf[kk] = *(const bf16x8*)(rec + DR_Q + (((wid * 4 + kk) * 64) + lane) * 16);
        f32x4 o[8];
        float ss = 0.f;
#pragma unroll
        for (int et = 0; et < 8; ++et) {
            const float4 oi = unpack4(*(const uint2*)(rec + DR_O + (((wid * 8 + et) * 64) + lane) * 8));
            f32x4 a = {oi.x, oi.y, oi.z, oi.w};
#pragma unroll
            for (int kk = 0; kk < 4; ++kk) {
                const bf16x8 sf = *(const bf16x8*)(sp + (et >> 1) * 8192 + (kk * 2 + (et & 1)) * 1024);
                a = __builtin_amdgcn_mfma_f32_16x16x32_bf16(sf, qf[kk], a, 0, 0, 0);
            }
            o[et] = a;
            ss += a[0] * a[0] + a[1] * a[1] + a[2] * a[2] + a[3] * a[3];
        }
        ss += __shfl_xor(ss, 16); ss += __shfl_xor(ss, 32);
        const float r = rsqrtf(ss * (1.0f / 128.0f) + EPS);
        const int t = b * SEQ + c * 64 + wid * 16 + n;
#pragma unroll
        for (int et = 0; et < 8; ++et) {
            const int e0 = et * 16 + 4 * q;
            const float4 g = unpack4(*(const uint2*)(p.proj + (size_t)t * EVEN_LD + C_GA + h * 128 + e0));
            const float4 na = *(const float4*)(p.norm_a + j * 128 + e0);
            uint2 w;
            w.x = pack_bf16(o[et][0] * r * na.x * siluf_(g.x), o[et][1] * r * na.y * siluf_(g.y));
            w.y = pack_bf16(o[et][2] * r * na.z * siluf_(g.z), o[et][3] * r * na.w * siluf_(g.w));
            *(uint2*)(p.qb + (size_t)t * D + h * 128 + e0) = w;
        }
    }
}

__device__ __forceinline__ void rope_chunk(float (&x)[8], int chunk_in_head, const float* rp, int lane) {
    float o[8];
#pragma unroll
    for (int i = 0; i < 8; ++i) o[i] = __shfl_xor(x[i], 1);
    if (chunk_in_head < 2) {
        const float4 c0 = *(const float4*)rp, c1 = *(const float4*)(rp + 4), s0 = *(const float4*)(rp + 8), s1 = *(const float4*)(rp + 12);
        const float c[8] = {c0.x, c0.y, c0.z, c0.w, c1.x, c1.y, c1.z, c1.w}, sn[8] = {s0.x, s0.y, s0.z, s0.w, s1.x, s1.y, s1.z, s1.w};
        const float sg = chunk_in_head == 0 ? -1.f : 1.f;
#pragma unroll
        for (int i = 0; i < 8; ++i) x[i] = x[i] * c[i] + sg * o[i] * sn[i];
    }
}

__device__ __forceinline__ void ph_swa_pre(const Params& p, int j) {
    const int tidx = tid_opaque();
    const int lane = tidx & 63;
    const int wave = blockIdx.x * 4 + (tidx >> 6), nw = gridDim.x * 4;
    for (int t = wave; t < T; t += nw) {
        int smp, seq, s; tok_info(t, smp, seq, s);
        const int pi = smp ? SEQ + s : s;
        const float* rp = p.rope + (size_t)pi * 16;
        const bf16_t* row = p.proj + (size_t)t * EVEN_LD;
        {
            float x[8]; unpack8(*(const uint4*)(row + C_QB + lane * 8), x);
            rope_chunk(x, lane & 7, rp, lane);
            uint4 o; o.x = pack_bf16(x[0], x[1]); o.y = pack_bf16(x[2], x[3]); o.z = pack_bf16(x[4], x[5]); o.w = pack_bf16(x[6], x[7]);
            *(uint4*)(p.qr + (size_t)t * 512 + lane * 8) = o;
        }
        {
            const int l32 = lane & 31, isv = (lane >> 4) & 1, l16 = lane & 15;
            float x[8]; unpack8(*(const uint4*)(row + (isv ? C_VB : C_KB) + l16 * 8), x);
            float xr[8];
#pragma unroll
            for (int i = 0; i < 8; ++i) xr[i] = x[i];
            rope_chunk(xr, l16 & 7, rp, lane);
            if (lane < 32) {
                const int kh = l16 >> 3, d0 = (l16 & 7) * 8;
                if (!isv) {
                    uint4 o; o.x = pack_bf16(xr[0], xr[1]); o.y = pack_bf16(xr[2], xr[3]); o.z = pack_bf16(xr[4], xr[5]); o.w = pack_bf16(xr[6], xr[7]);
                    if (!smp) *(uint4*)(p.krb + (size_t)t * 128 + l16 * 8) = o;
                    else *(uint4*)(p.kcat + (((size_t)seq * 2 + kh) * 144 + 128 + s) * 64 + d0) = o;
                }
                float src[8];
#pragma unroll
                for (int i = 0; i < 8; ++i) src[i] = isv ? x[i] : xr[i];
                float* dst = nullptr;
                if (!smp) { if (s >= SEQ - 128) dst = (isv ? p.wv_p : p.wk_p) + ((((size_t)j * NB + seq) * 128 + (s - (SEQ - 128))) * 2 + kh) * 64 + d0; }
                else dst = (isv ? p.wv_s : p.wk_s) + ((((size_t)j * NS + seq) * 128 + (120 + s)) * 2 + kh) * 64 + d0;
                if (dst) { *(float4*)dst = make_float4(src[0], src[1], src[2], src[3]); *(float4*)(dst + 4) = make_float4(src[4], src[5], src[6], src[7]); }
                (void)l32;
            }
        }
    }
    const size_t gtid = (size_t)blockIdx.x * 256 + tidx, gsz = (size_t)gridDim.x * 256;
    for (size_t i = gtid; i < (size_t)NS * 120 * 128; i += gsz) {
        const int nn = (int)(i / (120 * 128)); const int rem = (int)(i % (120 * 128));
        const size_t src = ((size_t)j * NS + nn) * 128 * 128 + 8 * 128 + rem;
        const size_t dst = ((size_t)j * NS + nn) * 128 * 128 + rem;
        p.wk_s[dst] = p.cache_k[src];
        p.wv_s[dst] = p.cache_v[src];
    }
}

__device__ __forceinline__ void ph_swa_attn(const Params& p, int j) {
    const int tidx = tid_opaque();
    const int lane = tidx & 63;
    const int wave = blockIdx.x * 4 + (tidx >> 6), nw = gridDim.x * 4;
    for (int item = wave; item < T * 8; item += nw) {
        const int t = item >> 3, hq = item & 7, kh = hq >> 2;
        int smp, seq, s; tok_info(t, smp, seq, s);
        const int t0 = t - s;
        float q[64];
        {
            const bf16_t* qp = p.qr + (size_t)t * 512 + hq * 64;
#pragma unroll
            for (int c = 0; c < 8; ++c) {
                const bf16x8 v = *(const bf16x8*)(qp + c * 8);
#pragma unroll
                for (int i = 0; i < 8; ++i) q[c * 8 + i] = bf2f((bf16_t)v[i]);
            }
        }
        const float sink = p.sinks[j * 8 + hq];
        float sc[3]; bool valid[3];
        float mx = -1e30f;
#pragma unroll
        for (int rr = 0; rr < 3; ++rr) {
            const int r = lane + 64 * rr;
            const int kp = s - 128 + r;
            bool ok = (r <= 128);
            const float* kptr = nullptr;
            if (ok) {
                if (kp >= 0) kptr = p.kr + (size_t)(t0 + kp) * 128 + kh * 64;
                else if (smp) kptr = p.cache_k + ((((size_t)j * NS + seq) * 128 + (128 + kp)) * 2 + kh) * 64;
                else ok = false;
            }
            float d = 0.f;
            if (ok) {
#pragma unroll
                for (int c = 0; c < 16; ++c) {
                    const float4 kv = *(const float4*)(kptr + c * 4);
                    d += q[c * 4] * kv.x + q[c * 4 + 1] * kv.y + q[c * 4 + 2] * kv.z + q[c * 4 + 3] * kv.w;
                }
                d *= 0.125f;
                mx = fmaxf(mx, d);
            }
            sc[rr] = d; valid[rr] = ok;
        }
        for (int o = 32; o > 0; o >>= 1) mx = fmaxf(mx, __shfl_xor(mx, o));
        const float m = fmaxf(mx, sink);
        float pr[3]; float sum = 0.f;
#pragma unroll
        for (int rr = 0; rr < 3; ++rr) { pr[rr] = valid[rr] ? __expf(sc[rr] - m) : 0.f; sum += pr[rr]; }
        for (int o = 32; o > 0; o >>= 1) sum += __shfl_xor(sum, o);
        const float denom = sum + __expf(sink - m);
        float acc = 0.f;
        for (int r = 0; r <= 128; ++r) {
            const float pj = __shfl(r < 64 ? pr[0] : (r < 128 ? pr[1] : pr[2]), r & 63);
            const int kp = s - 128 + r;
            float vv = 0.f;
            if (kp >= 0) vv = bf2f(p.proj[(size_t)(t0 + kp) * EVEN_LD + C_VB + kh * 64 + lane]);
            else if (smp) vv = p.cache_v[((((size_t)j * NS + seq) * 128 + (128 + kp)) * 2 + kh) * 64 + lane];
            acc += pj * vv;
        }
        const float o = acc / denom;
        const float g = bf2f(p.proj[(size_t)t * EVEN_LD + C_GB + hq * 64 + lane]);
        p.qb[(size_t)t * D + 512 + hq * 64 + lane] = f2bf(o * siluf_(g));
    }
}


__device__ __forceinline__ void ph_swa_prep2(const Params& p, int j, char* smem) {
    const int tidx = tid_opaque();
    bf16_t* tile = (bf16_t*)smem;
    for (int item = blockIdx.x; item < NB * (SEQ / 64); item += gridDim.x) {
        const int b = item / (SEQ / 64), pt = item % (SEQ / 64);
        const int t0 = b * SEQ + pt * 64;
        __syncthreads();
#pragma unroll
        for (int u = 0; u < 4; ++u) {
            const int cidx = tidx + 256 * u, tok = cidx >> 4, ch = cidx & 15;
            *(uint4*)(tile + tok * 128 + ch * 8) = *(const uint4*)(p.proj + (size_t)(t0 + tok) * EVEN_LD + C_VB + ch * 8);
        }
        __syncthreads();
#pragma unroll
        for (int u = 0; u < 8; ++u) {
            const int pidx = tidx + 256 * u;
            const int ln = pidx & 63, dt = (pidx >> 6) & 3, kvh = (pidx >> 8) & 1, Tl = pidx >> 9;
            const int n = ln & 15, q = ln >> 4;
            const int col = kvh * 64 + dt * 16 + n, tk = Tl * 16 + 4 * q;
            uint2 w;
            w.x = (unsigned)tile[tk * 128 + col] | ((unsigned)tile[(tk + 1) * 128 + col] << 16);
            w.y = (unsigned)tile[(tk + 2) * 128 + col] | ((unsigned)tile[(tk + 3) * 128 + col] << 16);
            *(uint2*)(p.vT + ((((size_t)(b * 2 + kvh) * 256 + pt * 4 + Tl) * 4 + dt) * 64 + ln) * 4) = w;
        }
    }
    for (int item = blockIdx.x; item < NS; item += gridDim.x) {
        const int nn = item;
        __syncthreads();
        for (int e = tidx; e < 128 * 32; e += 256) {
            const int c = e >> 5, k4 = e & 31;
            const size_t src = (((size_t)j * NS + nn) * 128 + c) * 128 + k4 * 4;
            const float4 kv = *(const float4*)(p.cache_k + src), vv = *(const float4*)(p.cache_v + src);
            const int kvh = k4 >> 4, d0 = (k4 & 15) * 4;
            ushort4 ko; ko.x = f2bf(kv.x); ko.y = f2bf(kv.y); ko.z = f2bf(kv.z); ko.w = f2bf(kv.w);
            *(ushort4*)(p.kcat + (((size_t)nn * 2 + kvh) * 144 + c) * 64 + d0) = ko;
            bf16_t* tp_ = tile + c * 130 + k4 * 4;
            tp_[0] = f2bf(vv.x); tp_[1] = f2bf(vv.y); tp_[2] = f2bf(vv.z); tp_[3] = f2bf(vv.w);
        }
        for (int e = tidx; e < 8 * 128; e += 256) {
            const int c = e >> 7, kd = e & 127;
            tile[(128 + c) * 130 + kd] = p.proj[(size_t)(TP + nn * LS + c) * EVEN_LD + C_VB + kd];
            p.kcat[(((size_t)nn * 2 + (kd >> 6)) * 144 + 136 + c) * 64 + (kd & 63)] = 0;
        }
        __syncthreads();
        for (int pidx = tidx; pidx < 10 * 2 * 4 * 64; pidx += 256) {
            const int ln = pidx & 63, dt = (pidx >> 6) & 3, kvh = (pidx >> 8) & 1, Tl = pidx >> 9;
            const int n = ln & 15, q = ln >> 4;
            const int col = kvh * 64 + dt * 16 + n, tk = Tl * 16 + 4 * q;
            unsigned v4[4];
#pragma unroll
            for (int e = 0; e < 4; ++e) v4[e] = (tk + e < 136) ? (unsigned)tile[(tk + e) * 130 + col] : 0u;
            uint2 w; w.x = v4[0] | (v4[1] << 16); w.y = v4[2] | (v4[3] << 16);
            *(uint2*)(p.vTcat + ((((size_t)(nn * 2 + kvh) * 10 + Tl) * 4 + dt) * 64 + ln) * 4) = w;
        }
    }
}

__device__ __forceinline__ void ph_swa_attn2(const Params& p, int j, int bid, int nblk) {
    const int tidx = tid_opaque();
    const int lane = tidx & 63, n = lane & 15, q = lane >> 4;
    const int wave = bid * 4 + (tidx >> 6), nw = nblk * 4;
    const int nprompt = NB * (SEQ / 16) * 8;
    for (int item = wave; item < nprompt + NS * 8; item += nw) {
        int hq, qc0, tq0, kstride, kmax, vstride, vmax, nvalid;
        const bf16_t* Kb; const bf16_t* VTb;
        if (item < nprompt) {
            const int b = item / ((SEQ / 16) * 8), rem = item % ((SEQ / 16) * 8);
            hq = rem & 7; qc0 = (rem >> 3) * 16; tq0 = b * SEQ + qc0;
            Kb = p.krb + (size_t)b * SEQ * 128 + (hq >> 2) * 64; kstride = 128; kmax = SEQ - 1;
            VTb = p.vT + (size_t)(b * 2 + (hq >> 2)) * 256 * 4 * 64 * 4; vstride = 0; vmax = 255;
            nvalid = 16;
        } else {
            const int it2 = item - nprompt, nn = it2 >> 3;
            hq = it2 & 7; qc0 = 128; tq0 = TP + nn * LS;
            Kb = p.kcat + ((size_t)nn * 2 + (hq >> 2)) * 144 * 64; kstride = 64; kmax = 143;
            VTb = p.vTcat + (size_t)(nn * 2 + (hq >> 2)) * 10 * 4 * 64 * 4; vstride = 0; vmax = 9;
            nvalid = 8;
        }
        const int key0 = qc0 - 128;
        const int tq = tq0 + (n < nvalid ? n : nvalid - 1);
        bf16x8 qf[2];
        qf[0] = *(const bf16x8*)(p.qr + (size_t)tq * 512 + hq * 64 + 8 * q);
        qf[1] = *(const bf16x8*)(p.qr + (size_t)tq * 512 + hq * 64 + 32 + 8 * q);
        bf16x8 kf[20];
#pragma unroll
        for (int kt = 0; kt < 10; ++kt) {
            int kc = key0 + 16 * kt + n; kc = kc < 0 ? 0 : (kc > kmax ? kmax : kc);
            const bf16_t* kp = Kb + (size_t)kc * kstride + 8 * q;
            kf[2 * kt] = *(const bf16x8*)(kp); kf[2 * kt + 1] = *(const bf16x8*)(kp + 32);
        }
        uint2 vv[40];
#pragma unroll
        for (int k2 = 0; k2 < 5; ++k2) {
            int tA = (key0 >> 4) + 2 * k2, tB = tA + 1;
            tA = tA < 0 ? 0 : (tA > vmax ? vmax : tA); tB = tB < 0 ? 0 : (tB > vmax ? vmax : tB);
#pragma unroll
            for (int dt = 0; dt < 4; ++dt) {
                vv[(dt * 5 + k2) * 2] = *(const uint2*)(VTb + (((size_t)tA * 4 + dt) * 64 + lane) * 4);
                vv[(dt * 5 + k2) * 2 + 1] = *(const uint2*)(VTb + (((size_t)tB * 4 + dt) * 64 + lane) * 4);
            }
        }
        uint2 gg[4];
#pragma unroll
        for (int dt = 0; dt < 4; ++dt) gg[dt] = *(const uint2*)(p.proj + (size_t)tq * EVEN_LD + C_GB + hq * 64 + dt * 16 + 4 * q);
        const float sink = p.sinks[j * 8 + hq];
        __builtin_amdgcn_sched_barrier(0);
        f32x4 sc[10];
#pragma unroll
        for (int kt = 0; kt < 10; ++kt) {
            f32x4 a = {0.f, 0.f, 0.f, 0.f};
            a = __builtin_amdgcn_mfma_f32_16x16x32_bf16(kf[2 * kt], qf[0], a, 0, 0, 0);
            a = __builtin_amdgcn_mfma_f32_16x16x32_bf16(kf[2 * kt + 1], qf[1], a, 0, 0, 0);
            sc[kt] = a;
        }
        const int qc = qc0 + n;
        float mx = -1e30f;
#pragma unroll
        for (int kt = 0; kt < 10; ++kt)
#pragma unroll
            for (int rr = 0; rr < 4; ++rr) {
                const int kc = key0 + 16 * kt + 4 * q + rr, rel = qc - kc;
                const bool ok = (kc >= 0) && (rel >= 0) && (rel <= 128);
                const float sv = ok ? sc[kt][rr] * 0.125f : -1e30f;
                sc[kt][rr] = sv;
                mx = fmaxf(mx, sv);
            }
        mx = fmaxf(mx, __shfl_xor(mx, 16)); mx = fmaxf(mx, __shfl_xor(mx, 32));
        const float m = fmaxf(mx, sink);
        float sum = 0.f;
#pragma unroll
        for (int kt = 0; kt < 10; ++kt)
#pragma unroll
            for (int rr = 0; rr < 4; ++rr) {
                const float pv = (sc[kt][rr] > -1e29f) ? __expf(sc[kt][rr] - m) : 0.f;
                sc[kt][rr] = pv; sum += pv;
            }
        sum += __shfl_xor(sum, 16); sum += __shfl_xor(sum, 32);
        const float inv = 1.0f / (sum + __expf(sink - m));
        bf16x8 pf[5];
#pragma unroll
        for (int k2 = 0; k2 < 5; ++k2) {
            uint4 cu;
            cu.x = pack_bf16(sc[2 * k2][0], sc[2 * k2][1]); cu.y = pack_bf16(sc[2 * k2][2], sc[2 * k2][3]);
            cu.z = pack_bf16(sc[2 * k2 + 1][0], sc[2 * k2 + 1][1]); cu.w = pack_bf16(sc[2 * k2 + 1][2], sc[2 * k2 + 1][3]);
            pf[k2] = __builtin_bit_cast(bf16x8, cu);
        }
#pragma unroll
        for (int dt = 0; dt < 4; ++dt) {
            f32x4 o = {0.f, 0.f, 0.f, 0.f};
#pragma unroll
            for (int k2 = 0; k2 < 5; ++k2) {
                const uint2 va = vv[(dt * 5 + k2) * 2], vb = vv[(dt * 5 + k2) * 2 + 1];
                const bf16x8 vf = __builtin_bit_cast(bf16x8, make_uint4(va.x, va.y, vb.x, vb.y));
                o = __builtin_amdgcn_mfma_f32_16x16x32_bf16(vf, pf[k2], o, 0, 0, 0);
            }
            if (n < nvalid) {
                const int d0 = dt * 16 + 4 * q;
                const float4 g = unpack4(gg[dt]);
                uint2 w;
                w.x = pack_bf16(o[0] * inv * siluf_(g.x), o[1] * inv * siluf_(g.y));
                w.y = pack_bf16(o[2] * inv * siluf_(g.z), o[3] * inv * siluf_(g.w));
                *(uint2*)(p.qb + (size_t)tq * D + 512 + hq * 64 + d0) = w;
            }
        }
    }
}

__device__ __forceinline__ void ph_hg_rec(const Params& p, int j, int first_stream) {
    const int tidx = tid_opaque();
    const int lane = tidx & 63;
    const int wave = (tidx >> 6) * gridDim.x + blockIdx.x, nw = gridDim.x * 4;
    const int e = lane & 3, dg = lane >> 2;
    const int nitems = (NB + NS) * 8 * 32;
    for (int item = wave + first_stream * 8 * 32; item < nitems; item += nw) {
        const int es = item & 31, h = (item >> 5) & 7, st = item >> 8;
        const int smp = st >= NB, seq = smp ? st - NB : st;
        const int t0 = smp ? TP + seq * LS : seq * SEQ, len = smp ? LS : SEQ;
        const int ec = es * 4 + e;
        float lb[8];
#pragma unroll
        for (int i = 0; i < 8; ++i) {
            const int c = h * 128 + dg * 8 + i;
            if (j == 0) lb[i] = 0.f;
            else {
                const float r0 = p.lb_raw[c], r1 = p.lb_raw[D + c];
                const float mm = fmaxf(r0, r1);
                const float e0 = __expf(r0 - mm), e1 = __expf(r1 - mm);
                lb[i] = e1 / (e0 + e1);
            }
        }
        float S[8];
        if (smp) {
            const float* s0 = p.state_hgrn + (((size_t)j * NS + seq) * 8 + h) * 128 * 128;
#pragma unroll
            for (int i = 0; i < 8; ++i) S[i] = s0[(size_t)(dg * 8 + i) * 128 + ec];
        } else {
#pragma unroll
            for (int i = 0; i < 8; ++i) S[i] = 0.f;
        }
        for (int s = 0; s < len; ++s) {
            const int t = t0 + s;
            const bf16_t* row = p.proj + (size_t)t * ODD_LD;
            const bf16x8 qv = *(const bf16x8*)(row + h * 128 + dg * 8);
            const bf16x8 fv = *(const bf16x8*)(row + 1024 + h * 128 + dg * 8);
            const float v = bf2f(row[2048 + h * 128 + ec]);
            float o = 0.f;
#pragma unroll
            for (int i = 0; i < 8; ++i) {
                const float qq = siluf_(bf2f((bf16_t)qv[i])) * 0.08838834764831845f;
                const float z = bf2f((bf16_t)fv[i]);
                const float f = fmaxf(lb[i] + (1.0f - lb[i]) * sigmoidf_(z), 1e-30f);
                const float k = (1.0f - lb[i]) * sigmoidf_(-z);
                S[i] = f * S[i] + k * v;
                o += qq * S[i];
            }
            for (int off = 4; off < 64; off <<= 1) o += __shfl_xor(o, off);
            if (dg == 0) p.hgo[(size_t)t * D + h * 128 + ec] = o;
        }
        float* so = smp ? p.hg_s + (((size_t)j * NS + seq) * 8 + h) * 128 * 128 : p.hg_p + (((size_t)j * NB + seq) * 8 + h) * 128 * 128;
#pragma unroll
        for (int i = 0; i < 8; ++i) so[(size_t)(dg * 8 + i) * 128 + ec] = S[i];
    }
}


constexpr int REC_Q = 0, REC_KT = 8192, REC_A = 16384, REC_D = 18432, REC_BYTES = 18944, REC_SIZE = 19456, REC_V = 20480, HG_SLOT = 28672;

__device__ __forceinline__ void ph_hg_prep(const Params& p, int j, char* smem) {
    const int tidx = tid_opaque();
    const int lane = tidx & 63, wid = tidx >> 6;
    char* const smem0 = smem;
    const int d = tidx & 127, half = tidx >> 7;
    bf16_t rq[16], rz[16], rv[16];
#define HG_LOAD_RAW(it_) { const int st_ = (it_) >> 7, c_ = (it_) & 127; \
        const bf16_t* row_ = p.proj + (size_t)((st_ >> 3) * SEQ + c_ * 32 + half * 16) * ODD_LD + (st_ & 7) * 128 + d; \
        _Pragma("unroll") for (int ii = 0; ii < 16; ++ii) { rq[ii] = row_[(size_t)ii * ODD_LD]; rz[ii] = row_[(size_t)ii * ODD_LD + 1024]; rv[ii] = row_[(size_t)ii * ODD_LD + 2048]; } }
    if ((int)blockIdx.x < 32 * 128) HG_LOAD_RAW(blockIdx.x);
    for (int item = blockIdx.x; item < 32 * 128; item += gridDim.x) {
        const int st = item >> 7, c = item & 127, b = st >> 3, h = st & 7;
        const int ch = h * 128 + d;
        float lb = 0.f;
        if (j != 0) {
            const float r0 = p.lb_raw[ch], r1 = p.lb_raw[D + ch];
            const float mm = fmaxf(r0, r1);
            const float e0 = __expf(r0 - mm), e1 = __expf(r1 - mm);
            lb = e1 / (e0 + e1);
        }
        char* rec = p.hgrec + (size_t)item * REC_SIZE;
        char* vrec = p.hgv + (size_t)item * 8192;
        char* smem = smem0;
        float* sQ = (float*)smem;
        float* sK = sQ + 32 * 132;
        float* sG = sK + 32 * 132;
        bf16_t* sQh = (bf16_t*)(sG + 32 * 132);
        bf16_t* sKh = sQh + 16 * 128;
        float* sA = (float*)(sKh + 16 * 128);
        float* sTot = sA + 32 * 33;
        __syncthreads();
        float qv[16], kv[16], gl_[16];
        unsigned vb[8];
        float gacc = 0.f;
#pragma unroll
        for (int ii = 0; ii < 16; ++ii) {
            const int i = half * 16 + ii;
            const float qraw = bf2f(rq[ii]), z = bf2f(rz[ii]);
            const unsigned vraw = rv[ii];
            if (ii & 1) vb[ii >> 1] |= vraw << 16; else vb[ii >> 1] = vraw;
            const float sg = sigmoidf_(z);
            const float f = fmaxf(lb + (1.0f - lb) * sg, 1e-30f);
            gacc += __logf(f);
            qv[ii] = siluf_(qraw) * 0.08838834764831845f;
            kv[ii] = (1.0f - lb) * (1.0f - sg);
            gl_[ii] = gacc;
            sQ[i * 132 + d] = qv[ii];
            sK[i * 132 + d] = kv[ii];
        }
        if (item + (int)gridDim.x < 32 * 128) HG_LOAD_RAW(item + gridDim.x);
        sTot[half * 128 + d] = gacc;
#pragma unroll
        for (int ii = 0; ii < 16; ++ii) {
            const int off = ii * 128 + ((((d >> 3) ^ (ii & 7)) << 3) | (d & 7));
            if (half) sQh[off] = f2bf(qv[ii] * __expf(gl_[ii]));
            else sKh[off] = f2bf(kv[ii] * __expf(gacc - gl_[ii]));
        }
        for (int e = tidx; e < 32 * 33; e += 256) sA[e] = 0.f;
        __syncthreads();
        const float tot0 = sTot[d], tot1 = sTot[128 + d];
        const float glv = tot0 + tot1, goff = half ? tot0 : 0.f;
#pragma unroll
        for (int ii = 0; ii < 16; ++ii) { gl_[ii] += goff; sG[(half * 16 + ii) * 132 + d] = gl_[ii] * 1.4426950408889634f; }
#pragma unroll
        for (int g = 0; g < 2; ++g) {
            const int kg = 2 * half + g;
            uint4 w;
            w.x = pack_bf16(kv[g * 8 + 0] * __expf(glv - gl_[g * 8 + 0]), kv[g * 8 + 1] * __expf(glv - gl_[g * 8 + 1]));
            w.y = pack_bf16(kv[g * 8 + 2] * __expf(glv - gl_[g * 8 + 2]), kv[g * 8 + 3] * __expf(glv - gl_[g * 8 + 3]));
            w.z = pack_bf16(kv[g * 8 + 4] * __expf(glv - gl_[g * 8 + 4]), kv[g * 8 + 5] * __expf(glv - gl_[g * 8 + 5]));
            w.w = pack_bf16(kv[g * 8 + 6] * __expf(glv - gl_[g * 8 + 6]), kv[g * 8 + 7] * __expf(glv - gl_[g * 8 + 7]));
            *(uint4*)(rec + REC_KT + (((d >> 4) * 64) + kg * 16 + (d & 15)) * 16) = w;
            uint4 vv; vv.x = vb[g * 4 + 0]; vv.y = vb[g * 4 + 1]; vv.z = vb[g * 4 + 2]; vv.w = vb[g * 4 + 3];
            *(uint4*)(vrec + ((((d >> 5) * 2 + ((d >> 4) & 1)) * 64) + kg * 16 + (d & 15)) * 16) = vv;
        }
        if (half == 0) *(float*)(rec + REC_D + d * 4) = __expf(glv);
        __syncthreads();
#pragma unroll
        for (int u = 0; u < 2; ++u) {
            const int sidx = tidx + 256 * u;
            const int mt = sidx >> 8, kk = (sidx >> 6) & 3, ln = sidx & 63, r = ln & 15, q = ln >> 4;
            const int i = mt * 16 + r, dA = kk * 32 + 4 * q, dB = dA + 16;
            const float4 qa = *(const float4*)(sQ + i * 132 + dA), ga = *(const float4*)(sG + i * 132 + dA);
            const float4 qb_ = *(const float4*)(sQ + i * 132 + dB), gb_ = *(const float4*)(sG + i * 132 + dB);
            uint4 w;
            w.x = pack_bf16(qa.x * __builtin_amdgcn_exp2f(ga.x), qa.y * __builtin_amdgcn_exp2f(ga.y));
            w.y = pack_bf16(qa.z * __builtin_amdgcn_exp2f(ga.z), qa.w * __builtin_amdgcn_exp2f(ga.w));
            w.z = pack_bf16(qb_.x * __builtin_amdgcn_exp2f(gb_.x), qb_.y * __builtin_amdgcn_exp2f(gb_.y));
            w.w = pack_bf16(qb_.z * __builtin_amdgcn_exp2f(gb_.z), qb_.w * __builtin_amdgcn_exp2f(gb_.w));
            *(uint4*)(rec + REC_Q + sidx * 16) = w;
        }
        if (wid == 0) {
            f32x4 acc = {0.f, 0.f, 0.f, 0.f};
            const int r = lane & 15, kg = lane >> 4;
#pragma unroll
            for (int kk = 0; kk < 4; ++kk) {
                const int chn = kk * 4 + kg;
                const bf16x8 a = *(const bf16x8*)(sQh + r * 128 + ((chn ^ (r & 7)) << 3));
                const bf16x8 bb = *(const bf16x8*)(sKh + r * 128 + ((chn ^ (r & 7)) << 3));
                acc = __builtin_amdgcn_mfma_f32_16x16x32_bf16(a, bb, acc, 0, 0, 0);
            }
#pragma unroll
            for (int rr = 0; rr < 4; ++rr) sA[(16 + 4 * kg + rr) * 33 + r] = acc[rr];
        }
        {
            const int sl = tidx & 7;
#pragma unroll 1
            for (int pidx = tidx >> 3; pidx < 272; pidx += 32) {
                const int blk2 = pidx >= 136, tt = pidx - (blk2 ? 136 : 0);
                int r = (int)((__builtin_sqrtf(8.0f * tt + 1.0f) - 1.0f) * 0.5f);
                if ((r + 1) * (r + 2) / 2 <= tt) ++r;
                if (r * (r + 1) / 2 > tt) --r;
                const int cidx = tt - r * (r + 1) / 2;
                const int i = blk2 * 16 + r, jr = blk2 * 16 + cidx;
                float sum = 0.f;
#pragma unroll
                for (int u = 0; u < 4; ++u) {
                    const float4 qa = *(const float4*)(sQ + i * 132 + sl * 16 + u * 4), gi = *(const float4*)(sG + i * 132 + sl * 16 + u * 4);
                    const float4 kq = *(const float4*)(sK + jr * 132 + sl * 16 + u * 4), g = *(const float4*)(sG + jr * 132 + sl * 16 + u * 4);
                    sum += qa.x * kq.x * __builtin_amdgcn_exp2f(gi.x - g.x);
                    sum += qa.y * kq.y * __builtin_amdgcn_exp2f(gi.y - g.y);
                    sum += qa.z * kq.z * __builtin_amdgcn_exp2f(gi.z - g.z);
                    sum += qa.w * kq.w * __builtin_amdgcn_exp2f(gi.w - g.w);
                }
                sum += __shfl_xor(sum, 1); sum += __shfl_xor(sum, 2); sum += __shfl_xor(sum, 4);
                if (sl == 0) sA[i * 33 + jr] = sum;
            }
        }
        __syncthreads();
        if (tidx < 128) {
            const int mt = tidx >> 6, ln = tidx & 63, r = ln & 15, kg = ln >> 4;
            const float* ap = sA + (mt * 16 + r) * 33 + kg * 8;
            uint4 w;
            w.x = pack_bf16(ap[0], ap[1]); w.y = pack_bf16(ap[2], ap[3]); w.z = pack_bf16(ap[4], ap[5]); w.w = pack_bf16(ap[6], ap[7]);
            *(uint4*)(rec + REC_A + tidx * 16) = w;
        }
    }
}

__device__ __forceinline__ void ph_hg_scan(const Params& p, int j, char* smem, int item0) {
    const int tidx = tid_opaque();
    const int lane = tidx & 63, wid = tidx >> 6, n = lane & 15, q = lane >> 4;
    const unsigned lbase = __builtin_amdgcn_readfirstlane(lds_base_addr() + wid * 1024);
    for (int item = item0; item < 64; item += gridDim.x) {
        const int st = item >> 1, et = (item & 1) * 4 + wid;
        const int b = st >> 3, h = st & 7;
        f32x4 acc[8];
#pragma unroll
        for (int mt = 0; mt < 8; ++mt) acc[mt] = (f32x4){0.f, 0.f, 0.f, 0.f};
        const char* rec = p.hgrec + (size_t)st * 128 * REC_SIZE + tidx * 16;
        const char* vrec = p.hgv + (size_t)st * 128 * 8192 + tidx * 16;
        __syncthreads();
#pragma unroll
        for (int k = 0; k < 5; ++k) glds16_asm(rec + k * 4096, lbase + k * 4096);
#pragma unroll
        for (int k = 0; k < 2; ++k) glds16_asm(vrec + k * 4096, lbase + REC_V + k * 4096);
        asm volatile("s_waitcnt vmcnt(0)" ::: "memory");
        __syncthreads();
        f32x4 po[2];
        po[0] = (f32x4){0.f, 0.f, 0.f, 0.f}; po[1] = (f32x4){0.f, 0.f, 0.f, 0.f};
#pragma unroll 1
        for (int c = 0; c <= 128; ++c) {
            if (c > 0) {
                const int tc = b * SEQ + (c - 1) * 32;
#pragma unroll
                for (int mt = 0; mt < 2; ++mt)
#pragma unroll
                    for (int rr = 0; rr < 4; ++rr) p.hgo[(size_t)(tc + mt * 16 + 4 * q + rr) * D + h * 128 + et * 16 + n] = po[mt][rr];
            }
            if (c == 128) break;
            MEMFENCE();
            if (c + 1 < 128) {
                const unsigned dst = lbase + ((c + 1) & 1) * HG_SLOT;
#pragma unroll
                for (int k = 0; k < 5; ++k) glds16_asm(rec + (size_t)(c + 1) * REC_SIZE + k * 4096, dst + k * 4096);
#pragma unroll
                for (int k = 0; k < 2; ++k) glds16_asm(vrec + (size_t)(c + 1) * 8192 + k * 4096, dst + REC_V + k * 4096);
            }
            const char* slot = smem + (c & 1) * HG_SLOT;
            const bf16x8 vf = *(const bf16x8*)(slot + REC_V + et * 1024 + lane * 16);
            bf16x8 sB[4];
#pragma unroll
            for (int kk = 0; kk < 4; ++kk) {
                const f32x4 lo = acc[2 * kk], hi = acc[2 * kk + 1];
                uint4 cu;
                cu.x = pack_bf16(lo[0], lo[1]); cu.y = pack_bf16(lo[2], lo[3]); cu.z = pack_bf16(hi[0], hi[1]); cu.w = pack_bf16(hi[2], hi[3]);
                sB[kk] = __builtin_bit_cast(bf16x8, cu);
            }
#pragma unroll
            for (int mt = 0; mt < 2; ++mt) {
                const bf16x8 af = *(const bf16x8*)(slot + REC_A + (mt * 64 + lane) * 16);
                f32x4 o0 = {0.f, 0.f, 0.f, 0.f};
#pragma unroll
                for (int kk = 0; kk < 4; ++kk) {
                    const bf16x8 qf = *(const bf16x8*)(slot + REC_Q + ((mt * 4 + kk) * 64 + lane) * 16);
                    o0 = __builtin_amdgcn_mfma_f32_16x16x32_bf16(qf, sB[kk], o0, 0, 0, 0);
                }
                po[mt] = __builtin_amdgcn_mfma_f32_16x16x32_bf16(af, vf, o0, 0, 0, 0);
            }
#pragma unroll
            for (int mt = 0; mt < 8; ++mt) {
                const float4 dv = *(const float4*)(slot + REC_D + (mt * 16 + 4 * q) * 4);
                const bf16x8 kt = *(const bf16x8*)(slot + REC_KT + (mt * 64 + lane) * 16);
                f32x4 c0 = acc[mt];
                c0[0] *= dv.x; c0[1] *= dv.y; c0[2] *= dv.z; c0[3] *= dv.w;
                acc[mt] = __builtin_amdgcn_mfma_f32_16x16x32_bf16(kt, vf, c0, 0, 0, 0);
            }
            asm volatile("s_waitcnt vmcnt(0) lgkmcnt(0)" ::: "memory");
            __builtin_amdgcn_s_barrier();
            MEMFENCE();
        }
        float* so = p.hg_p + (((size_t)j * NB + b) * 8 + h) * 128 * 128;
#pragma unroll
        for (int mt = 0; mt < 8; ++mt)
#pragma unroll
            for (int rr = 0; rr < 4; ++rr) so[(size_t)(mt * 16 + 4 * q + rr) * 128 + et * 16 + n] = acc[mt][rr];
    }
}


__device__ __forceinline__ void ph_hg_rec2(const Params& p, int j, char* smem, int bid, int nblk) {
    const int tidx = tid_opaque();
    const int lane = tidx & 63, wid = tidx >> 6;
    float* sb = (float*)(smem + wid * 2048);
    const int wave = wid * nblk + bid, nw = nblk * 4;
    __syncthreads();
    for (int item = wave; item < NS * 8 * 2; item += nw) {
        const int hf = item & 1, h = (item >> 1) & 7, nn = item >> 4;
        const int e = hf * 64 + lane;
        float lb0 = 0.f, lb1 = 0.f;
        if (j != 0) {
            const int c0 = h * 128 + lane, c1 = c0 + 64;
            { const float r0 = p.lb_raw[c0], r1 = p.lb_raw[D + c0], mm = fmaxf(r0, r1), e0 = __expf(r0 - mm), e1 = __expf(r1 - mm); lb0 = e1 / (e0 + e1); }
            { const float r0 = p.lb_raw[c1], r1 = p.lb_raw[D + c1], mm = fmaxf(r0, r1), e0 = __expf(r0 - mm), e1 = __expf(r1 - mm); lb1 = e1 / (e0 + e1); }
        }
        const float* s0 = p.state_hgrn + (((size_t)j * NS + nn) * 8 + h) * 128 * 128 + e;
        float S[128];
#pragma unroll
        for (int d = 0; d < 128; ++d) S[d] = s0[(size_t)d * 128];
        for (int st = 0; st < LS; ++st) {
            const int t = TP + nn * LS + st;
            const bf16_t* row = p.proj + (size_t)t * ODD_LD + h * 128;
            {
                const float q0 = bf2f(row[lane]), q1 = bf2f(row[lane + 64]);
                const float z0 = bf2f(row[1024 + lane]), z1 = bf2f(row[1024 + lane + 64]);
                const float g0 = sigmoidf_(z0), g1 = sigmoidf_(z1);
                sb[lane] = siluf_(q0) * 0.08838834764831845f; sb[lane + 64] = siluf_(q1) * 0.08838834764831845f;
                sb[128 + lane] = fmaxf(lb0 + (1.0f - lb0) * g0, 1e-30f); sb[128 + lane + 64] = fmaxf(lb1 + (1.0f - lb1) * g1, 1e-30f);
                sb[256 + lane] = (1.0f - lb0) * (1.0f - g0); sb[256 + lane + 64] = (1.0f - lb1) * (1.0f - g1);
            }
            const float v = bf2f(row[2048 + e]);
            float o = 0.f;
#pragma unroll
            for (int d4 = 0; d4 < 32; ++d4) {
                const float4 qv = *(const float4*)(sb + d4 * 4), fv = *(const float4*)(sb + 128 + d4 * 4), kv = *(const float4*)(sb + 256 + d4 * 4);
                S[d4 * 4] = fv.x * S[d4 * 4] + kv.x * v; o += qv.x * S[d4 * 4];
                S[d4 * 4 + 1] = fv.y * S[d4 * 4 + 1] + kv.y * v; o += qv.y * S[d4 * 4 + 1];
                S[d4 * 4 + 2] = fv.z * S[d4 * 4 + 2] + kv.z * v; o += qv.z * S[d4 * 4 + 2];
                S[d4 * 4 + 3] = fv.w * S[d4 * 4 + 3] + kv.w * v; o += qv.w * S[d4 * 4 + 3];
                if ((d4 & 3) == 3) asm volatile("" : "+v"(o) :: "memory");
            }
            p.hgo[(size_t)t * D + h * 128 + e] = o;
        }
        float* so = p.hg_s + (((size_t)j * NS + nn) * 8 + h) * 128 * 128 + e;
#pragma unroll
        for (int d = 0; d < 128; ++d) so[(size_t)d * 128] = S[d];
    }
}

__device__ __forceinline__ void ph_dn_rec2(const Params& p, int j, char* smem, int bid, int nblk) {
    const int tidx = tid_opaque();
    const int lane = tidx & 63, wid = tidx >> 6;
    float* sb = (float*)(smem + wid * 2048);
    const int wave = wid * nblk + bid, nw = nblk * 4;
    for (int item = wave; item < NS * 4 * 2; item += nw) {
        const int hf = item & 1, h = (item >> 1) & 3, nn = item >> 3;
        const int e = hf * 64 + lane;
        const float* s0 = p.state_delta + (((size_t)j * NS + nn) * 4 + h) * 128 * 128 + e;
        float S[128];
#pragma unroll
        for (int d = 0; d < 128; ++d) S[d] = s0[(size_t)d * 128];
        for (int st = 0; st < LS; ++st) {
            const int ts = nn * LS + st;
            const bf16_t* row = p.dnqkv + (size_t)ts * CONV_CH + h * 128;
            const float q0 = bf2f(row[lane]), q1 = bf2f(row[lane + 64]), k0 = bf2f(row[512 + lane]), k1 = bf2f(row[512 + lane + 64]);
            sb[lane] = q0; sb[lane + 64] = q1; sb[128 + lane] = k0; sb[128 + lane + 64] = k1;
            float qk = q0 * k0 + q1 * k1;
            for (int off = 32; off > 0; off >>= 1) qk += __shfl_xor(qk, off);
            const float v = bf2f(row[1024 + e]);
            const float g = p.dngb[(size_t)ts * 8 + h], beta = p.dngb[(size_t)ts * 8 + 4 + h];
            float kS = 0.f, qS = 0.f;
#pragma unroll
            for (int d4 = 0; d4 < 32; ++d4) {
                const float4 qv = *(const float4*)(sb + d4 * 4), kv = *(const float4*)(sb + 128 + d4 * 4);
                kS += kv.x * S[d4 * 4] + kv.y * S[d4 * 4 + 1] + kv.z * S[d4 * 4 + 2] + kv.w * S[d4 * 4 + 3];
                qS += qv.x * S[d4 * 4] + qv.y * S[d4 * 4 + 1] + qv.z * S[d4 * 4 + 2] + qv.w * S[d4 * 4 + 3];
                if ((d4 & 3) == 3) asm volatile("" : "+v"(kS), "+v"(qS) :: "memory");
            }
            const float a = __expf(g);
            const float vn = beta * (v - a * kS);
            p.dno[(size_t)ts * 512 + h * 128 + e] = 0.08838834764831845f * (a * qS + qk * vn);
#pragma unroll
            for (int d4 = 0; d4 < 32; ++d4) {
                const float4 kv = *(const float4*)(sb + 128 + d4 * 4);
                S[d4 * 4] = a * S[d4 * 4] + kv.x * vn; S[d4 * 4 + 1] = a * S[d4 * 4 + 1] + kv.y * vn;
                S[d4 * 4 + 2] = a * S[d4 * 4 + 2] + kv.z * vn; S[d4 * 4 + 3] = a * S[d4 * 4 + 3] + kv.w * vn;
                if ((d4 & 3) == 3) asm volatile("" : "+v"(S[d4 * 4 + 3]) :: "memory");
            }
        }
        float* so = p.delta_s + (((size_t)j * NS + nn) * 4 + h) * 128 * 128 + e;
#pragma unroll
        for (int d = 0; d < 128; ++d) so[(size_t)d * 128] = S[d];
    }
}

__device__ __forceinline__ void ph_hg_post(const Params& p, int j) {
    const int tidx = tid_opaque();
    const int lane = tidx & 63, grp = lane >> 4, l16 = lane & 15;
    const int wave = blockIdx.x * 4 + (tidx >> 6), nw = gridDim.x * 4;
    const float4 nc0 = *(const float4*)(p.norm_c + j * 128 + l16 * 8), nc1 = *(const float4*)(p.norm_c + j * 128 + l16 * 8 + 4);
    for (int it = wave; it < T * 2; it += nw) {
        const int item = it * 4 + grp, t = item >> 3, h = item & 7;
        const float* op = p.hgo + (size_t)t * D + h * 128 + l16 * 8;
        const float4 a0 = *(const float4*)op, a1 = *(const float4*)(op + 4);
        const uint4 gv = *(const uint4*)(p.proj + (size_t)t * ODD_LD + 3072 + h * 128 + l16 * 8);
        float ss = a0.x * a0.x + a0.y * a0.y + a0.z * a0.z + a0.w * a0.w + a1.x * a1.x + a1.y * a1.y + a1.z * a1.z + a1.w * a1.w;
        ss += __shfl_xor(ss, 1); ss += __shfl_xor(ss, 2); ss += __shfl_xor(ss, 4); ss += __shfl_xor(ss, 8);
        const float r = rsqrtf(ss * (1.0f / 128.0f) + EPS);
        const float4 g0 = unpack4(make_uint2(gv.x, gv.y)), g1 = unpack4(make_uint2(gv.z, gv.w));
        uint4 o;
        o.x = pack_bf16(a0.x * r * nc0.x * siluf_(g0.x), a0.y * r * nc0.y * siluf_(g0.y));
        o.y = pack_bf16(a0.z * r * nc0.z * siluf_(g0.z), a0.w * r * nc0.w * siluf_(g0.w));
        o.z = pack_bf16(a1.x * r * nc1.x * siluf_(g1.x), a1.y * r * nc1.y * siluf_(g1.y));
        o.w = pack_bf16(a1.z * r * nc1.z * siluf_(g1.z), a1.w * r * nc1.w * siluf_(g1.w));
        *(uint4*)(p.qb + (size_t)t * D + h * 128 + l16 * 8) = o;
    }
}

#define XB_TMO      128
#define XB_XCNT(j)  (256  + 64 * (j))
#define XB_XSUB(j)  (1280 + 64 * (j))
#define XB_XGEN(j)  (2304 + 64 * (j))
#define XB_TOP      3328
#define XB_TOPGEN   3392
#define XB_CUCNT    3456
#define XB_CUIDX    7552
#define XB_NA       11648
#define XB_BAD      11649
#define XCD_BAR_WORDS 11712
#define XB_SPIN_CAP (1u << 20)
__device__ __forceinline__ unsigned xb_ld(unsigned* p)              { return __hip_atomic_load(p, __ATOMIC_RELAXED, __HIP_MEMORY_SCOPE_AGENT); }
__device__ __forceinline__ unsigned xb_add(unsigned* p, unsigned v) { return __hip_atomic_fetch_add(p, v, __ATOMIC_RELAXED, __HIP_MEMORY_SCOPE_AGENT); }
__device__ __forceinline__ unsigned xb_xcc_id() { return (unsigned)__builtin_amdgcn_s_getreg((3 << 11) | 20) & 0xFu; }
#define XB_SPIN(cond, bar) do { unsigned _sp = 0; while (cond) { __builtin_amdgcn_s_sleep(1); \
    if ((++_sp & 255u) == 0u) { if (xb_ld(&(bar)[XB_TMO])) break; if (_sp > XB_SPIN_CAP) { atomicAdd(&(bar)[XB_TMO], 1u); break; } } } } while (0)
__device__ __forceinline__ unsigned xb_cu_key() { return (unsigned)__builtin_amdgcn_s_getreg((7 << 11) | (8 << 6) | 4) & 0xFFu; }
struct XcdBarrier { unsigned* bar; unsigned x, nloc, nx, rank, even, cukey; int dn_item, dn_bid, hg_item, hg_bid, hg_nbk; };

__device__ __forceinline__ XcdBarrier xcd_setup(unsigned* bar, char* smem) {
    XcdBarrier b; b.bar = bar; b.x = xb_xcc_id();
    volatile unsigned* st = (volatile unsigned*)smem;
    if (threadIdx.x == 0) {
        {
            const unsigned key = b.x * 256u + xb_cu_key();
            const unsigned r = xb_add(&bar[XB_CUCNT + key], 1u);
            if (r == 0u) { const unsigned ia = xb_add(&bar[XB_NA], 1u); xb_add(&bar[XB_CUIDX + key], ia + 1u); }
            else if (r >= 2u) xb_add(&bar[XB_BAD], 1u);
            st[4] = key; st[5] = r;
        }
        st[2] = xb_add(&bar[XB_XCNT(b.x)], 1u);
        const unsigned G = gridDim.x;
        unsigned sum, cnt, mine, sp = 0u;
        for (;;) {
            sum = 0u; cnt = 0u; mine = 0u;
#pragma unroll
            for (unsigned jx = 0; jx < 16; ++jx) { const unsigned c = xb_ld(&bar[XB_XCNT(jx)]); sum += c; cnt += (c > 0u) ? 1u : 0u; mine = (jx == b.x) ? c : mine; }
            if (sum == G) break;
            __builtin_amdgcn_s_sleep(1);
            if ((++sp & 255u) == 0u) { if (xb_ld(&bar[XB_TMO])) break; if (sp > XB_SPIN_CAP) { atomicAdd(&bar[XB_TMO], 1u); break; } }
        }
        st[0] = mine > 0u ? mine : 1u; st[1] = cnt > 0u ? cnt : 1u;
        unsigned ev = (sum == G && cnt == 8u) ? 1u : 0u;
#pragma unroll
        for (unsigned jx = 0; jx < 16; ++jx) { const unsigned c = xb_ld(&bar[XB_XCNT(jx)]); if (c != 0u && c * 8u != G) ev = 0u; }
        st[3] = ev;
    }
    __syncthreads();
    b.nloc = __builtin_amdgcn_readfirstlane(st[0]); b.nx = __builtin_amdgcn_readfirstlane(st[1]); b.rank = __builtin_amdgcn_readfirstlane(st[2]); b.even = __builtin_amdgcn_readfirstlane(st[3]);
    b.cukey = __builtin_amdgcn_readfirstlane(st[4]) | (__builtin_amdgcn_readfirstlane(st[5]) << 16);
    b.dn_item = b.dn_bid = b.hg_item = b.hg_bid = b.hg_nbk = 0;
    __syncthreads();
    return b;
}

__device__ __forceinline__ void xcd_barrier(const XcdBarrier& b) {
    asm volatile("s_waitcnt vmcnt(0)" ::: "memory");
    __syncthreads();
    if (threadIdx.x == 0) {
        unsigned* bar = b.bar;
        __builtin_amdgcn_s_waitcnt(0);
        const unsigned nloc = b.nloc, nx = b.nx;
        const unsigned old = xb_add(&bar[XB_XSUB(b.x)], 1u);
        const unsigned gen = old / nloc;
        if (old + 1u == (gen + 1u) * nloc) {
            __builtin_amdgcn_fence(__ATOMIC_RELEASE, "agent");
            asm volatile("s_waitcnt vmcnt(0)" ::: "memory");
            const unsigned og = xb_add(&bar[XB_TOP], 1u);
            const unsigned tg = og / nx;
            if (og + 1u == (tg + 1u) * nx) xb_add(&bar[XB_TOPGEN], 1u);
            else XB_SPIN(xb_ld(&bar[XB_TOPGEN]) == tg, bar);
            __builtin_amdgcn_fence(__ATOMIC_ACQUIRE, "agent");
            xb_add(&bar[XB_XGEN(b.x)], 1u);
            asm volatile("s_waitcnt vmcnt(0)" ::: "memory");
        } else {
            XB_SPIN(xb_ld(&bar[XB_XGEN(b.x)]) == gen, bar);
            __builtin_amdgcn_fence(__ATOMIC_ACQUIRE, "agent");
            asm volatile("s_waitcnt vmcnt(0)" ::: "memory");
        }
    }
    __syncthreads();
}

__device__ __forceinline__ void xcd_roles(XcdBarrier& b, char* smem) {
    volatile unsigned* st = (volatile unsigned*)smem;
    const unsigned key = b.cukey & 0xFFFFu, r = b.cukey >> 16;
    if (threadIdx.x == 0) { st[0] = xb_ld(&b.bar[XB_CUIDX + key]); st[1] = xb_ld(&b.bar[XB_NA]); st[2] = xb_ld(&b.bar[XB_BAD]); }
    __syncthreads();
    const int ia = (int)__builtin_amdgcn_readfirstlane(st[0]) - 1, nA = (int)__builtin_amdgcn_readfirstlane(st[1]), bad = (int)__builtin_amdgcn_readfirstlane(st[2]);
    __syncthreads();
    const int G = gridDim.x;
    const bool paired = (bad == 0) && (nA * 2 == G) && (nA >= 64) && (ia >= 0) && (r < 2u);
    if (paired) {
        b.dn_item = (r == 0u && ia < 32) ? ia : -1; b.dn_bid = (r != 0u) ? ia : nA + (ia - 32);
        b.hg_item = (r == 0u && ia < 64) ? ia : -1; b.hg_bid = (ia < 64) ? -1 : ((r == 0u) ? ia - 64 : (nA - 64) + (ia - 64));
        b.hg_nbk = G - 128;
    } else {
        b.dn_item = ((int)blockIdx.x < 32) ? (int)blockIdx.x : -1; b.dn_bid = (int)blockIdx.x - 32;
        b.hg_item = ((int)blockIdx.x < 64) ? (int)blockIdx.x : -1; b.hg_bid = (int)blockIdx.x - 64; b.hg_nbk = G - 64;
    }
}

template <int LAYER>
__device__ __forceinline__ void run_layer(const Params& p, const XcdBarrier& xb, const TileCtx& tc, char* smem) {
    constexpr int layer = LAYER;
    constexpr int j = LAYER >> 1;
        if constexpr ((LAYER & 1) == 0) {
            ph_gemm_in<0>(p, p.xb, p.wt_in_even + (size_t)j * EVEN_LD * D, EVEN_LD, D, layer, smem);
            ph_conv_p(p, layer);
            xcd_barrier(xb);
            ph_dn_prep(p, j, smem);
            ph_dn_pre(p, j);
            ph_swa_pre(p, j);
            ph_swa_prep2(p, j, smem);
            xcd_barrier(xb);
            if (xb.dn_item >= 0) ph_dn_scan(p, j, smem, xb.dn_item);
            else { const int bid = __builtin_amdgcn_readfirstlane(xb.dn_bid), nbk = __builtin_amdgcn_readfirstlane((int)gridDim.x - 32); ph_dn_rec2(p, j, smem, bid, nbk); ph_swa_attn2(p, j, bid, nbk);
                   TileCtx ts; ts.x = -1; ts.lb = bid; ts.nlb = nbk;
                   ph_gemm<3>(p, ts, p.pb, p.wt_proj + (size_t)layer * D * PLE, D, PLE, layer, smem);
                   if (LAYER == 0) ph_weights(p, 1, smem, bid, nbk); }
            xcd_barrier(xb);
            ph_dn_out(p, j);
            ph_dn_post(p, j);
            xcd_barrier(xb);
            ph_gemm<2>(p, tc, p.qb, p.wt_out_even + (size_t)j * D * D, D, D, layer, smem);
        } else {
            ph_gemm_in<1>(p, p.xb, p.wt_in_odd + (size_t)j * ODD_LD * D, ODD_LD, D, layer, smem);
            ph_conv_p(p, layer);
            xcd_barrier(xb);
            ph_hg_prep(p, j, smem);
            xcd_barrier(xb);
            if (xb.hg_item >= 0) ph_hg_scan(p, j, smem, xb.hg_item);
            else if (xb.hg_bid >= 0) {
                const int bid = __builtin_amdgcn_readfirstlane(xb.hg_bid), nbk = __builtin_amdgcn_readfirstlane(xb.hg_nbk);
                TileCtx ts; ts.x = -1; ts.lb = bid; ts.nlb = nbk;
                ph_hg_rec2(p, j, smem, bid, nbk);
                ph_gemm<3>(p, ts, p.pb, p.wt_proj + (size_t)layer * D * PLE, D, PLE, layer, smem);
                if (LAYER == 1) { ph_weights(p, 2, smem, bid, nbk); ph_weights(p, 3, smem, bid, nbk); }
            }
            xcd_barrier(xb);
            ph_hg_post(p, j);
            xcd_barrier(xb);
            ph_gemm<2>(p, tc, p.qb, p.wt_out_odd + (size_t)j * D * D, D, D, layer, smem);
        }
        xcd_barrier(xb);
        ph_layernorm(p, layer, smem);
        xcd_barrier(xb);
        ph_gemm<4>(p, tc, p.qb, p.wt_gate + (size_t)layer * D * D, D, D, layer, smem);
        if (layer < 3) xcd_barrier(xb);
}

__global__ void __launch_bounds__(256, 2) mega(Params p) {
    char* smem = g_smem;
    XcdBarrier xb = xcd_setup(p.bar, smem);
    ph_weights(p, 0, smem, blockIdx.x, gridDim.x);
    ph_prep_act(p);
    xcd_barrier(xb);
    xcd_roles(xb, smem);
    TileCtx tc;
    if (xb.even) { tc.x = (int)xb.x; tc.lb = (int)xb.rank; tc.nlb = (int)xb.nloc; }
    else { tc.x = blockIdx.x & 7; tc.lb = blockIdx.x >> 3; tc.nlb = gridDim.x >> 3; }
    run_layer<0>(p, xb, tc, smem);
    run_layer<1>(p, xb, tc, smem);
    run_layer<2>(p, xb, tc, smem);
    run_layer<3>(p, xb, tc, smem);
}

static inline size_t align_up(size_t x) { return (x + 255) & ~(size_t)255; }

extern "C" void kernel_launch(void* const* d_in, const int* in_sizes, int n_in, void* d_out, int out_size, void* d_ws, size_t ws_size, hipStream_t stream) {
    Params p{};
    p.x_prompt = (const float*)d_in[0]; p.x_sample = (const float*)d_in[1]; p.state_conv = (const float*)d_in[2]; p.state_delta = (const float*)d_in[3];
    p.cache_k = (const float*)d_in[4]; p.cache_v = (const float*)d_in[5]; p.state_hgrn = (const float*)d_in[6]; p.p_prompt = (const float*)d_in[7]; p.p_sample = (const float*)d_in[8];
    p.w_in_even = (const float*)d_in[9]; p.conv_w = (const float*)d_in[10]; p.a_log = (const float*)d_in[11]; p.dt_bias = (const float*)d_in[12]; p.norm_a = (const float*)d_in[13];
    p.sinks = (const float*)d_in[14]; p.w_out_even = (const float*)d_in[15]; p.w_in_odd = (const float*)d_in[16]; p.lb_raw = (const float*)d_in[17]; p.norm_c = (const float*)d_in[18];
    p.w_out_odd = (const float*)d_in[19]; p.ln_g = (const float*)d_in[20]; p.ln_b = (const float*)d_in[21]; p.w_ple_proj = (const float*)d_in[22]; p.w_ple_gate = (const float*)d_in[23];
    float* o = (float*)d_out;
    p.y_prompt = o; o += (size_t)TP * D;
    p.y_sample = o; o += (size_t)TS * D;
    p.conv_p = o; o += (size_t)2 * NB * 3 * CONV_CH;
    p.conv_s = o; o += (size_t)2 * NS * 3 * CONV_CH;
    p.delta_p = o; o += (size_t)2 * NB * 4 * 128 * 128;
    p.delta_s = o; o += (size_t)2 * NS * 4 * 128 * 128;
    p.wk_p = o; o += (size_t)2 * NB * 128 * 128;
    p.wk_s = o; o += (size_t)2 * NS * 128 * 128;
    p.wv_p = o; o += (size_t)2 * NB * 128 * 128;
    p.wv_s = o; o += (size_t)2 * NS * 128 * 128;
    p.hg_p = o; o += (size_t)2 * NB * 8 * 128 * 128;
    p.hg_s = o; o += (size_t)2 * NS * 8 * 128 * 128;

    char* w = (char*)d_ws; size_t off = 0;
    auto carve = [&](size_t bytes) { char* r = w + off; off += align_up(bytes); return r; };
    p.wt_in_even = (bf16_t*)carve((size_t)2 * EVEN_LD * D * 2);
    p.wt_out_even = (bf16_t*)carve((size_t)2 * D * D * 2);
    p.wt_in_odd = (bf16_t*)carve((size_t)2 * ODD_LD * D * 2);
    p.wt_out_odd = (bf16_t*)carve((size_t)2 * D * D * 2);
    p.wt_gate = (bf16_t*)carve((size_t)4 * D * D * 2);
    p.wt_proj = (bf16_t*)carve((size_t)4 * D * PLE * 2);
    p.p2 = (bf16_t*)carve((size_t)T * D * 2);
    p.xb = (bf16_t*)carve((size_t)T * D * 2);
    p.qb = (bf16_t*)carve((size_t)T * D * 2);
    p.pb = (bf16_t*)carve((size_t)T * PLE * 2);
    p.proj = (bf16_t*)carve((size_t)T * ODD_LD * 2);
    p.aux = (float*)carve((size_t)T * 8 * 4);
    p.rope = (float*)carve((size_t)(SEQ + LS) * 16 * 4);
    p.bar = (unsigned*)carve((size_t)XCD_BAR_WORDS * 4);
    char* scr = w + off;
    {
        size_t o2 = 0;
        auto c2 = [&](size_t bytes) { char* r = scr + o2; o2 += align_up(bytes); return r; };
        p.dnqkv = (bf16_t*)c2((size_t)TS * CONV_CH * 2);
        p.dngb = (float*)c2((size_t)TS * 8 * 4);
        p.dno = (float*)c2((size_t)TS * 512 * 4);
        p.qr = (bf16_t*)c2((size_t)T * 512 * 2);
        p.dnrec = c2((size_t)16 * 64 * DR_SIZE);
        p.dnsp = c2((size_t)16 * 64 * 32768);
        p.dngl = (float*)c2((size_t)16 * 64 * 4);
        p.krb = (bf16_t*)c2((size_t)TP * 128 * 2);
        p.vT = (bf16_t*)c2((size_t)NB * 128 * SEQ * 2);
        p.kcat = (bf16_t*)c2((size_t)NS * 2 * 144 * 64 * 2);
        p.vTcat = (bf16_t*)c2((size_t)NS * 128 * 160 * 2);
    }
    p.hgo = (float*)scr;
    p.hgrec = scr + align_up((size_t)T * D * 4);
    p.hgv = p.hgrec + (size_t)32 * 128 * REC_SIZE;

    static int grid_blocks = 0;
    if (!grid_blocks) {
        int dev = 0, cus = 0, per_cu = 0;
        hipGetDevice(&dev);
        hipDeviceGetAttribute(&cus, hipDeviceAttributeMultiprocessorCount, dev);
        hipOccupancyMaxActiveBlocksPerMultiprocessor(&per_cu, mega, 256, 0);
        if (per_cu > 2) per_cu = 2;
        grid_blocks = cus * per_cu;
    }
    hipMemsetAsync(p.bar, 0, (size_t)XCD_BAR_WORDS * 4, stream);
    void* args[] = {&p};
    hipError_t e = hipLaunchCooperativeKernel((void*)mega, dim3(grid_blocks), dim3(256), args, 0, stream);
    if (e != hipSuccess) fprintf(stderr, "cooperative launch failed: %s (grid %d)\n", hipGetErrorString(e), grid_blocks);
}
```

Measured before the change: 2.953 ms.

## Add 256x192 and 272-row GEMM tiles, batch loads in prep and post phases

Adds a 256x192 tile GEMM path for the input projections, with a narrow 128-column tail, plus a new 272-row tile variant feeding an N=1024 GEMM path for the output and gate projections. It also factors the epilogue into load and finish helpers, unrolls the activation conversion and HGRN post-norm loops to issue several loads before a sched barrier, and makes gridDim and role indices wave-uniform via readfirstlane. The larger tiles aim to raise data reuse and cut tile-count imbalance across the persistent grid, at the cost of more accumulator registers and different LDS layouts.

```diff
diff --git a/kernel.hip b/kernel.hip
--- a/kernel.hip
+++ b/kernel.hip
@@ -39,6 +39,7 @@
 
 __shared__ __attribute__((aligned(16))) char g_smem[65536];
 
+#define GRID_X ((int)__builtin_amdgcn_readfirstlane((int)gridDim.x))
 __device__ __forceinline__ int tid_opaque() { int t = threadIdx.x; asm volatile("" : "+v"(t)); return t; }
 
 #define MEMFENCE() asm volatile("" ::: "memory")
@@ -115,12 +116,22 @@
 
 __device__ __forceinline__ void ph_prep_act(const Params& p) {
     const int tidx = tid_opaque();
-    const size_t gtid = (size_t)blockIdx.x * 256 + tidx, gsz = (size_t)gridDim.x * 256;
-    for (size_t i = gtid; i < (size_t)T * D / 4; i += gsz) {
-        const size_t e = i * 4; const int t = (int)(e / D);
-        const float4 v = (t < TP) ? *(const float4*)(p.x_prompt + e) : *(const float4*)(p.x_sample + (e - (size_t)TP * D));
-        ushort4 o; o.x = f2bf(v.x); o.y = f2bf(v.y); o.z = f2bf(v.z); o.w = f2bf(v.w);
-        *(ushort4*)(p.xb + e) = o;
+    const size_t gtid = (size_t)blockIdx.x * 256 + tidx, gsz = (size_t)GRID_X * 256;
+    for (size_t i0 = gtid; i0 < (size_t)T * D / 4; i0 += 4 * gsz) {
+        float4 v[4]; size_t e[4];
+#pragma unroll
+        for (int u = 0; u < 4; ++u) {
+            size_t i = i0 + u * gsz; i = i < (size_t)T * D / 4 ? i : (size_t)T * D / 4 - 1;
+            e[u] = i * 4;
+            const float* src = (e[u] < (size_t)TP * D) ? p.x_prompt + e[u] : p.x_sample + (e[u] - (size_t)TP * D);
+            v[u] = *(const float4*)src;
+        }
+        __builtin_amdgcn_sched_barrier(0);
+#pragma unroll
+        for (int u = 0; u < 4; ++u) {
+            ushort4 o; o.x = f2bf(v[u].x); o.y = f2bf(v[u].y); o.z = f2bf(v[u].z); o.w = f2bf(v[u].w);
+            *(ushort4*)(p.xb + e[u]) = o;
+        }
     }
     for (size_t i = gtid; i < (size_t)(SEQ + LS) * 8; i += gsz) {
         const int pi = (int)(i / 8), fi = (int)(i % 8);
@@ -204,6 +215,46 @@
     return true;
 }
 
+template <int EPI>
+__device__ __forceinline__ void epi_load(const Params& p, int row, int col, uint4& ia, uint4& ib) {
+    if (EPI == 2) ia = *(const uint4*)(p.xb + (size_t)row * D + col);
+    else if (EPI == 4) { ia = *(const uint4*)(p.qb + (size_t)row * D + col); ib = *(const uint4*)(p.p2 + (size_t)row * D + col); }
+}
+template <int EPI>
+__device__ __forceinline__ void epi_finish(const Params& p, int layer, int row, int col, const uint4 sv, const uint4 ia, const uint4 ib) {
+    if (EPI == 0) *(uint4*)(p.proj + (size_t)row * EVEN_LD + col) = sv;
+    else if (EPI == 1) *(uint4*)(p.proj + (size_t)row * ODD_LD + col) = sv;
+    else if (EPI == 3) *(uint4*)(p.p2 + (size_t)row * D + col) = sv;
+    else {
+        const float4 a0 = unpack4(make_uint2(sv.x, sv.y)), a1 = unpack4(make_uint2(sv.z, sv.w));
+        const float4 x0 = unpack4(make_uint2(ia.x, ia.y)), x1 = unpack4(make_uint2(ia.z, ia.w));
+        if (EPI == 2) {
+            uint4 o;
+            o.x = pack_bf16(ALPHA * x0.x + a0.x, ALPHA * x0.y + a0.y); o.y = pack_bf16(ALPHA * x0.z + a0.z, ALPHA * x0.w + a0.w);
+            o.z = pack_bf16(ALPHA * x1.x + a1.x, ALPHA * x1.y + a1.y); o.w = pack_bf16(ALPHA * x1.z + a1.z, ALPHA * x1.w + a1.w);
+            *(uint4*)(p.xb + (size_t)row * D + col) = o;
+        } else {
+            const float4 p0 = unpack4(make_uint2(ib.x, ib.y)), p1 = unpack4(make_uint2(ib.z, ib.w));
+            float4 o0, o1;
+            o0.x = x0.x + sigmoidf_(a0.x) * p0.x; o0.y = x0.y + sigmoidf_(a0.y) * p0.y; o0.z = x0.z + sigmoidf_(a0.z) * p0.z; o0.w = x0.w + sigmoidf_(a0.w) * p0.w;
+            o1.x = x1.x + sigmoidf_(a1.x) * p1.x; o1.y = x1.y + sigmoidf_(a1.y) * p1.y; o1.z = x1.z + sigmoidf_(a1.z) * p1.z; o1.w = x1.w + sigmoidf_(a1.w) * p1.w;
+            if (layer == 3) {
+                float* yp = (row < TP) ? p.y_prompt + (size_t)row * D + col : p.y_sample + (size_t)(row - TP) * D + col;
+                *(float4*)yp = o0; *(float4*)(yp + 4) = o1;
+            } else {
+                uint4 ob; ob.x = pack_bf16(o0.x, o0.y); ob.y = pack_bf16(o0.z, o0.w); ob.z = pack_bf16(o1.x, o1.y); ob.w = pack_bf16(o1.z, o1.w);
+                *(uint4*)(p.xb + (size_t)row * D + col) = ob;
+            }
+        }
+    }
+}
+template <int EPI>
+__device__ __forceinline__ void epi_store(const Params& p, int layer, int row, int col, const uint4 sv) {
+    uint4 ia = make_uint4(0u, 0u, 0u, 0u), ib = ia;
+    epi_load<EPI>(p, row, col, ia, ib);
+    epi_finish<EPI>(p, layer, row, col, sv, ia, ib);
+}
+
 template <int EPI, int TS>
 __device__ __forceinline__ void gemm_tile_body(const Params& p, const bf16_t* __restrict__ A, const bf16_t* __restrict__ Bt, int K, int layer, int row0, int col0, char* smem) {
     constexpr int F = TS / 32, WT = TS / 2, ELD = TS * 2 + 16, CH = TS / 8, RPP = 256 / CH, NP = TS / RPP;
@@ -255,36 +306,7 @@
     for (int i = 0; i < NP; ++i) {
         const int rl = rbase + RPP * i, row = row0 + rl, col = col0 + chunk * 8;
         const uint4 sv = *(const uint4*)(smem + rl * ELD + chunk * 16);
-        if (EPI == 0) *(uint4*)(p.proj + (size_t)row * EVEN_LD + col) = sv;
-        else if (EPI == 1) *(uint4*)(p.proj + (size_t)row * ODD_LD + col) = sv;
-        else if (EPI == 3) *(uint4*)(p.p2 + (size_t)row * D + col) = sv;
-        else {
-            const float4 a0 = unpack4(make_uint2(sv.x, sv.y)), a1 = unpack4(make_uint2(sv.z, sv.w));
-            if (EPI == 2) {
-                uint4* xp = (uint4*)(p.xb + (size_t)row * D + col);
-                const uint4 xv = *xp;
-                const float4 x0 = unpack4(make_uint2(xv.x, xv.y)), x1 = unpack4(make_uint2(xv.z, xv.w));
-                uint4 o;
-                o.x = pack_bf16(ALPHA * x0.x + a0.x, ALPHA * x0.y + a0.y); o.y = pack_bf16(ALPHA * x0.z + a0.z, ALPHA * x0.w + a0.w);
-                o.z = pack_bf16(ALPHA * x1.x + a1.x, ALPHA * x1.y + a1.y); o.w = pack_bf16(ALPHA * x1.z + a1.z, ALPHA * x1.w + a1.w);
-                *xp = o;
-            } else {
-                const uint4 hv = *(const uint4*)(p.qb + (size_t)row * D + col);
-                const uint4 pv = *(const uint4*)(p.p2 + (size_t)row * D + col);
-                const float4 x0 = unpack4(make_uint2(hv.x, hv.y)), x1 = unpack4(make_uint2(hv.z, hv.w));
-                const float4 p0 = unpack4(make_uint2(pv.x, pv.y)), p1 = unpack4(make_uint2(pv.z, pv.w));
-                float4 o0, o1;
-                o0.x = x0.x + sigmoidf_(a0.x) * p0.x; o0.y = x0.y + sigmoidf_(a0.y) * p0.y; o0.z = x0.z + sigmoidf_(a0.z) * p0.z; o0.w = x0.w + sigmoidf_(a0.w) * p0.w;
-                o1.x = x1.x + sigmoidf_(a1.x) * p1.x; o1.y = x1.y + sigmoidf_(a1.y) * p1.y; o1.z = x1.z + sigmoidf_(a1.z) * p1.z; o1.w = x1.w + sigmoidf_(a1.w) * p1.w;
-                if (layer == 3) {
-                    float* yp = (row < TP) ? p.y_prompt + (size_t)row * D + col : p.y_sample + (size_t)(row - TP) * D + col;
-                    *(float4*)yp = o0; *(float4*)(yp + 4) = o1;
-                } else {
-                    uint4 ob; ob.x = pack_bf16(o0.x, o0.y); ob.y = pack_bf16(o0.z, o0.w); ob.z = pack_bf16(o1.x, o1.y); ob.w = pack_bf16(o1.z, o1.w);
-                    *(uint4*)(p.xb + (size_t)row * D + col) = ob;
-                }
-            }
-        }
+        epi_store<EPI>(p, layer, row, col, sv);
     }
 }
 
@@ -385,6 +407,109 @@
         for (int i = 0; i < 8; ++i) {
             const int rl = rbase + 16 * i, row = row0 + hf * 128 + rl, col = col0 + chunk * 8;
             const uint4 sv = *(const uint4*)(smem + rl * ELD + chunk * 16);
+            epi_store<EPI>(p, layer, row, col, sv);
+        }
+        __syncthreads();
+    }
+}
+
+__device__ __forceinline__ void gemm_mainloop_192(f32x4 (&acc)[8][6], const bf16_t* __restrict__ A, int lda, const bf16_t* __restrict__ Bt, int ldb,
+                                                  int K, int row0, int col0, char* smem) {
+    const int tidx = tid_opaque();
+    const int lane = tidx & 63, wid = tidx >> 6;
+    const int wr = wid >> 1, wc = wid & 1;
+    const int nk = K / 32;
+    const int schk = (lane & 3) ^ (2 * (lane >> 5));
+    const bf16_t* gA = A + (size_t)(row0 + wid * 64 + (lane >> 2)) * lda + schk * 8;
+    const bf16_t* gB = Bt + (size_t)(col0 + wid * 48 + (lane >> 2)) * ldb + schk * 8;
+    const unsigned lA = __builtin_amdgcn_readfirstlane(lds_base_addr() + wid * 4096);
+    const unsigned lB = __builtin_amdgcn_readfirstlane(lds_base_addr() + 16384 + wid * 3072);
+#define GSTAGE3(stage, kt_) { const int k0_ = (kt_) * 32; const unsigned so_ = (stage) * 28672; \
+        glds16_asm(gA + k0_, lA + so_); glds16_asm(gA + (size_t)16 * lda + k0_, lA + so_ + 1024); glds16_asm(gA + (size_t)32 * lda + k0_, lA + so_ + 2048); glds16_asm(gA + (size_t)48 * lda + k0_, lA + so_ + 3072); \
+        glds16_asm(gB + k0_, lB + so_); glds16_asm(gB + (size_t)16 * ldb + k0_, lB + so_ + 1024); glds16_asm(gB + (size_t)32 * ldb + k0_, lB + so_ + 2048); }
+    const int fr = lane & 15, fq = lane >> 4;
+    const int foff = fr * 64 + ((fq ^ (2 * (fr >> 3))) << 4);
+    __syncthreads();
+    GSTAGE3(0, 0);
+#pragma unroll 1
+    for (int kt = 0; kt < nk; ++kt) {
+        asm volatile("s_waitcnt vmcnt(0)" ::: "memory");
+        __builtin_amdgcn_s_barrier();
+        MEMFENCE();
+        if (kt + 1 < nk) GSTAGE3((kt + 1) & 1, kt + 1);
+        const char* sA = smem + (kt & 1) * 28672 + foff;
+        const char* sB = sA + 16384;
+        bf16x8 bfr[6];
+#pragma unroll
+        for (int n = 0; n < 6; ++n) bfr[n] = *(const bf16x8*)(sB + (wc * 96 + n * 16) * 64);
+#pragma unroll
+        for (int m = 0; m < 8; ++m) {
+            const bf16x8 af = *(const bf16x8*)(sA + (wr * 128 + m * 16) * 64);
+#pragma unroll
+            for (int n = 0; n < 6; ++n)
+                acc[m][n] = __builtin_amdgcn_mfma_f32_16x16x32_bf16(bfr[n], af, acc[m][n], 0, 0, 0);
+        }
+    }
+    asm volatile("s_waitcnt lgkmcnt(0)" ::: "memory");
+    __syncthreads();
+#undef GSTAGE3
+}
+
+template <int EPI>
+__device__ __forceinline__ void gemm_tile_192(const Params& p, const bf16_t* __restrict__ A, const bf16_t* __restrict__ Bt, int K, int layer, int row0, int col0, char* smem) {
+    constexpr int ELD = 400;
+    const int tidx = tid_opaque();
+    const int lane = tidx & 63, wid = tidx >> 6, wr = wid >> 1, wc = wid & 1;
+    f32x4 acc[8][6];
+#pragma unroll
+    for (int m = 0; m < 8; ++m)
+#pragma unroll
+        for (int n = 0; n < 6; ++n) acc[m][n] = (f32x4){0.f, 0.f, 0.f, 0.f};
+    gemm_mainloop_192(acc, A, K, Bt, K, K, row0, col0, smem);
+    if (EPI == 0) {
+        const int j = layer >> 1;
+        if ((col0 <= C_AB && C_AB < col0 + 192) || col0 < CONV_CH) {
+#pragma unroll
+            for (int m = 0; m < 8; ++m) {
+                const int row = row0 + wr * 128 + m * 16 + (lane & 15);
+#pragma unroll
+                for (int n = 0; n < 6; ++n) {
+                    const int col = col0 + wc * 96 + n * 16 + 4 * (lane >> 4);
+                    const f32x4 v = acc[m][n];
+                    if (col >= C_AB && col < C_AB + 8) *(float4*)(p.aux + (size_t)row * 8 + (col - C_AB)) = make_float4(v[0], v[1], v[2], v[3]);
+                    if (col < CONV_CH) {
+                        if (row < TP) {
+                            const int b = row / SEQ, sq = row % SEQ;
+                            if (sq >= SEQ - 3) *(float4*)(p.conv_p + (((size_t)j * NB + b) * 3 + (sq - (SEQ - 3))) * CONV_CH + col) = make_float4(v[0], v[1], v[2], v[3]);
+                        } else {
+                            const int r2 = row - TP, nn = r2 / LS, sq = r2 % LS;
+                            if (sq >= LS - 3) *(float4*)(p.conv_s + (((size_t)j * NS + nn) * 3 + (sq - (LS - 3))) * CONV_CH + col) = make_float4(v[0], v[1], v[2], v[3]);
+                        }
+                    }
+                }
+            }
+        }
+    }
+#pragma unroll
+    for (int hf = 0; hf < 2; ++hf) {
+        if (wr == hf) {
+#pragma unroll
+            for (int m = 0; m < 8; ++m) {
+                const int r = m * 16 + (lane & 15);
+#pragma unroll
+                for (int n = 0; n < 6; ++n) {
+                    const int c = wc * 96 + n * 16 + 4 * (lane >> 4);
+                    uint2 o; o.x = pack_bf16(acc[m][n][0], acc[m][n][1]); o.y = pack_bf16(acc[m][n][2], acc[m][n][3]);
+                    *(uint2*)(smem + r * ELD + c * 2) = o;
+                }
+            }
+        }
+        __syncthreads();
+#pragma unroll
+        for (int i = 0; i < 12; ++i) {
+            const int seg = tidx + 256 * i, rl = seg / 24, chunk = seg - rl * 24;
+            const int row = row0 + hf * 128 + rl, col = col0 + chunk * 8;
+            const uint4 sv = *(const uint4*)(smem + rl * ELD + chunk * 16);
             if (EPI == 0) *(uint4*)(p.proj + (size_t)row * EVEN_LD + col) = sv;
             else *(uint4*)(p.proj + (size_t)row * ODD_LD + col) = sv;
         }
@@ -393,8 +518,22 @@
 }
 
 template <int EPI>
+__device__ __forceinline__ void ph_gemm_in192(const Params& p, const bf16_t* __restrict__ A, const bf16_t* __restrict__ Bt, int N, int K, int layer, char* smem) {
+    const int G = GRID_X;
+    int ntn = N / 192;
+    if (ntn * 192 != N) ntn -= 1;
+    const int nt = 68 * ntn, c0 = ntn * 192;
+    for (int i = blockIdx.x; i < nt; i += G)
+        gemm_tile_192<EPI>(p, A, Bt, K, layer, (i / ntn) * 256, (i % ntn) * 192, smem);
+    const int ncol = (N - c0) / 128, nnar = 68 * ncol, first = nt % G, ns = G - first;
+    if ((int)blockIdx.x >= first)
+        for (int q = (int)blockIdx.x - first; q < nnar; q += ns)
+            gemm_tile_256<EPI>(p, A, Bt, K, layer, (q / ncol) * 256, c0 + (q % ncol) * 128, smem);
+}
+
+template <int EPI>
 __device__ __forceinline__ void ph_gemm_in(const Params& p, const bf16_t* __restrict__ A, const bf16_t* __restrict__ Bt, int N, int K, int layer, char* smem) {
-    const int ntn = N / 128, nt = 68 * ntn, G = gridDim.x;
+    const int ntn = N / 128, nt = 68 * ntn, G = GRID_X;
     const int full = nt / G;
     for (int it = 0; it < full; ++it) {
         const int i = blockIdx.x + it * G;
@@ -405,6 +544,105 @@
         const int i = full * G + (q >> 1);
         gemm_tile_body<EPI, 128>(p, A, Bt, K, layer, (i / ntn) * 256 + (q & 1) * 128, (i % ntn) * 128, smem);
     }
+}
+
+__device__ __forceinline__ void gemm_mainloop_272(f32x4 (&acc)[9][4], const bf16_t* __restrict__ A, int lda, const bf16_t* __restrict__ Bt, int ldb,
+                                                  int K, int row0, int col0, char* smem) {
+    const int tidx = tid_opaque();
+    const int lane = tidx & 63, wid = __builtin_amdgcn_readfirstlane(tidx >> 6);
+    const int wr = wid >> 1, wc = wid & 1;
+    const int nk = K / 32;
+    const int schk = (lane & 3) ^ (2 * (lane >> 5));
+    const bf16_t* gA = A + (size_t)(row0 + wid * 64 + (lane >> 2)) * lda + schk * 8;
+    const bf16_t* gB = Bt + (size_t)(col0 + wid * 32 + (lane >> 2)) * ldb + schk * 8;
+    const unsigned lA = __builtin_amdgcn_readfirstlane(lds_base_addr() + wid * 4096);
+    const unsigned lB = __builtin_amdgcn_readfirstlane(lds_base_addr() + 17408 + wid * 2048);
+#define GSTAGE4(stage, kt_) { const int k0_ = (kt_) * 32; const unsigned so_ = (stage) * 25600; \
+        glds16_asm(gA + k0_, lA + so_); glds16_asm(gA + (size_t)16 * lda + k0_, lA + so_ + 1024); glds16_asm(gA + (size_t)32 * lda + k0_, lA + so_ + 2048); glds16_asm(gA + (size_t)48 * lda + k0_, lA + so_ + 3072); \
+        if (wid == 0) glds16_asm(gA + (size_t)256 * lda + k0_, lA + so_ + 16384); \
+        glds16_asm(gB + k0_, lB + so_); glds16_asm(gB + (size_t)16 * ldb + k0_, lB + so_ + 1024); }
+    const int fr = lane & 15, fq = lane >> 4;
+    const int foff = fr * 64 + ((fq ^ (2 * (fr >> 3))) << 4);
+    __syncthreads();
+    GSTAGE4(0, 0);
+#pragma unroll 1
+    for (int kt = 0; kt < nk; ++kt) {
+        asm volatile("s_waitcnt vmcnt(0)" ::: "memory");
+        __builtin_amdgcn_s_barrier();
+        MEMFENCE();
+        if (kt + 1 < nk) GSTAGE4((kt + 1) & 1, kt + 1);
+        const char* sA = smem + (kt & 1) * 25600 + foff;
+        const char* sB = sA + 17408;
+        bf16x8 bfr[4];
+#pragma unroll
+        for (int n = 0; n < 4; ++n) bfr[n] = *(const bf16x8*)(sB + (wc * 64 + n * 16) * 64);
+#pragma unroll
+        for (int m = 0; m < 9; ++m) {
+            const bf16x8 af = *(const bf16x8*)(sA + (wr * 144 + m * 16) * 64);
+#pragma unroll
+            for (int n = 0; n < 4; ++n)
+                acc[m][n] = __builtin_amdgcn_mfma_f32_16x16x32_bf16(bfr[n], af, acc[m][n], 0, 0, 0);
+        }
+    }
+    asm volatile("s_waitcnt lgkmcnt(0)" ::: "memory");
+    __syncthreads();
+#undef GSTAGE4
+}
+
+template <int EPI>
+__device__ __forceinline__ void gemm_tile_272(const Params& p, const bf16_t* __restrict__ A, const bf16_t* __restrict__ Bt, int K, int layer, int row0, int col0, char* smem) {
+    constexpr int ELD = 272;
+    const int tidx = tid_opaque();
+    const int lane = tidx & 63, wid = tidx >> 6, wr = wid >> 1, wc = wid & 1;
+    f32x4 acc[9][4];
+#pragma unroll
+    for (int m = 0; m < 9; ++m)
+#pragma unroll
+        for (int n = 0; n < 4; ++n) acc[m][n] = (f32x4){0.f, 0.f, 0.f, 0.f};
+    gemm_mainloop_272(acc, A, K, Bt, K, K, row0, col0, smem);
+#pragma unroll
+    for (int ps = 0; ps < 2; ++ps) {
+        if (wr == ps) {
+#pragma unroll
+            for (int m = 0; m < 9; ++m) {
+                if (ps == 1 && m == 8) continue;
+                const int r = m * 16 + (lane & 15);
+#pragma unroll
+                for (int n = 0; n < 4; ++n) {
+                    const int c = wc * 64 + n * 16 + 4 * (lane >> 4);
+                    uint2 o; o.x = pack_bf16(acc[m][n][0], acc[m][n][1]); o.y = pack_bf16(acc[m][n][2], acc[m][n][3]);
+                    *(uint2*)(smem + r * ELD + c * 2) = o;
+                }
+            }
+        }
+        __syncthreads();
+        const int chunk = tidx & 15, rbase = tidx >> 4;
+        uint4 ia[9], ib[9];
+#pragma unroll
+        for (int i = 0; i < 9; ++i) {
+            ia[i] = make_uint4(0u, 0u, 0u, 0u); ib[i] = ia[i];
+            if (ps == 1 && i == 8) continue;
+            epi_load<EPI>(p, row0 + ps * 144 + rbase + 16 * i, col0 + chunk * 8, ia[i], ib[i]);
+        }
+        __builtin_amdgcn_sched_barrier(0);
+#pragma unroll
+        for (int i = 0; i < 9; ++i) {
+            if (ps == 1 && i == 8) continue;
+            const int rl = rbase + 16 * i, row = row0 + ps * 144 + rl, col = col0 + chunk * 8;
+            const uint4 sv = *(const uint4*)(smem + rl * ELD + chunk * 16);
+            epi_finish<EPI>(p, layer, row, col, sv, ia[i], ib[i]);
+        }
+        __syncthreads();
+    }
+}
+
+template <int EPI>
+__device__ __forceinline__ void ph_gemm(const Params& p, const TileCtx& tc, const bf16_t* __restrict__ A, const bf16_t* __restrict__ Bt, int N, int K, int layer, char* smem);
+template <int EPI>
+__device__ __forceinline__ void ph_gemm_n1024(const Params& p, const TileCtx& tc, const bf16_t* __restrict__ A, const bf16_t* __restrict__ Bt, int K, int layer, char* smem) {
+    if (tc.x >= 0 && tc.nlb == 64 && GRID_X == 512) {
+        gemm_tile_272<EPI>(p, A, Bt, K, layer, tc.x * 2176 + (tc.lb >> 3) * 272, (tc.lb & 7) * 128, smem);
+    } else ph_gemm<EPI>(p, tc, A, Bt, 1024, K, layer, smem);
 }
 
 template <int EPI>
@@ -418,51 +656,71 @@
     }
 }
 
+__device__ __forceinline__ void ln_row(const Params& p, const float4 (&gv)[4], const float4 (&bv)[4], int row, int lane, const uint4 x0, const uint4 x1) {
+    float v[2][8];
+    unpack8(x0, v[0]); unpack8(x1, v[1]);
+    float s = 0.f;
+#pragma unroll
+    for (int u = 0; u < 2; ++u)
+#pragma unroll
+        for (int i = 0; i < 8; ++i) s += v[u][i];
+    for (int o = 32; o > 0; o >>= 1) s += __shfl_xor(s, o);
+    const float mu = s * (1.0f / D);
+    float q = 0.f;
+#pragma unroll
+    for (int u = 0; u < 2; ++u)
+#pragma unroll
+        for (int i = 0; i < 8; ++i) { v[u][i] -= mu; q += v[u][i] * v[u][i]; }
+    for (int o = 32; o > 0; o >>= 1) q += __shfl_xor(q, o);
+    const float rs = rsqrtf(q * (1.0f / D) + EPS);
+#pragma unroll
+    for (int u = 0; u < 2; ++u) {
+        const float4 g0 = gv[2 * u], g1 = gv[2 * u + 1], b0 = bv[2 * u], b1 = bv[2 * u + 1];
+        uint4 ob;
+        ob.x = pack_bf16(v[u][0] * rs * g0.x + b0.x, v[u][1] * rs * g0.y + b0.y); ob.y = pack_bf16(v[u][2] * rs * g0.z + b0.z, v[u][3] * rs * g0.w + b0.w);
+        ob.z = pack_bf16(v[u][4] * rs * g1.x + b1.x, v[u][5] * rs * g1.y + b1.y); ob.w = pack_bf16(v[u][6] * rs * g1.z + b1.z, v[u][7] * rs * g1.w + b1.w);
+        *(uint4*)(p.qb + (size_t)row * D + lane * 8 + u * 512) = ob;
+    }
+}
 __device__ __forceinline__ void ph_layernorm(const Params& p, int layer, char* smem) {
     const int tidx = tid_opaque();
     const float* g = p.ln_g + (size_t)layer * D; const float* b = p.ln_b + (size_t)layer * D;
     const int lane = tidx & 63;
-    const int wave = blockIdx.x * 4 + (tidx >> 6), nw = gridDim.x * 4;
-    for (int row = wave; row < T; row += nw) {
+    const int wave = blockIdx.x * 4 + (tidx >> 6), nw = GRID_X * 4;
+    float4 gv[4], bv[4];
+#pragma unroll
+    for (int u = 0; u < 2; ++u) {
+        gv[2 * u] = *(const float4*)(g + lane * 8 + u * 512); gv[2 * u + 1] = *(const float4*)(g + lane * 8 + u * 512 + 4);
+        bv[2 * u] = *(const float4*)(b + lane * 8 + u * 512); bv[2 * u + 1] = *(const float4*)(b + lane * 8 + u * 512 + 4);
+    }
+    for (int r2 = wave; r2 < T / 2; r2 += nw) {
+        const int row = 2 * r2;
         const bf16_t* xr = p.xb + (size_t)row * D + lane * 8;
-        float v[2][8];
-#pragma unroll
-        for (int u = 0; u < 2; ++u) unpack8(*(const uint4*)(xr + u * 512), v[u]);
-        float s = 0.f;
-#pragma unroll
-        for (int u = 0; u < 2; ++u)
-#pragma unroll
-            for (int i = 0; i < 8; ++i) s += v[u][i];
-        for (int o = 32; o > 0; o >>= 1) s += __shfl_xor(s, o);
-        const float mu = s * (1.0f / D);
-        float q = 0.f;
-#pragma unroll
-        for (int u = 0; u < 2; ++u)
-#pragma unroll
-            for (int i = 0; i < 8; ++i) { v[u][i] -= mu; q += v[u][i] * v[u][i]; }
-        for (int o = 32; o > 0; o >>= 1) q += __shfl_xor(q, o);
-        const float rs = rsqrtf(q * (1.0f / D) + EPS);
-#pragma unroll
-        for (int u = 0; u < 2; ++u) {
-            const float* gp = g + lane * 8 + u * 512; const float* bp = b + lane * 8 + u * 512;
-            const float4 g0 = *(const float4*)gp, g1 = *(const float4*)(gp + 4), b0 = *(const float4*)bp, b1 = *(const float4*)(bp + 4);
-            uint4 ob;
-            ob.x = pack_bf16(v[u][0] * rs * g0.x + b0.x, v[u][1] * rs * g0.y + b0.y); ob.y = pack_bf16(v[u][2] * rs * g0.z + b0.z, v[u][3] * rs * g0.w + b0.w);
-            ob.z = pack_bf16(v[u][4] * rs * g1.x + b1.x, v[u][5] * rs * g1.y + b1.y); ob.w = pack_bf16(v[u][6] * rs * g1.z + b1.z, v[u][7] * rs * g1.w + b1.w);
-            *(uint4*)(p.qb + (size_t)row * D + lane * 8 + u * 512) = ob;
-        }
+        const uint4 a0 = *(const uint4*)xr, a1 = *(const uint4*)(xr + 512), c0 = *(const uint4*)(xr + D), c1 = *(const uint4*)(xr + D + 512);
+        __builtin_amdgcn_sched_barrier(0);
+        ln_row(p, gv, bv, row, lane, a0, a1);
+        ln_row(p, gv, bv, row + 1, lane, c0, c1);
     }
 }
 
 __device__ __forceinline__ void ph_conv_p(const Params& p, int layer) {
     const int tidx = tid_opaque();
-    const size_t gtid = (size_t)blockIdx.x * 256 + tidx, gsz = (size_t)gridDim.x * 256;
-    for (size_t i = gtid; i < (size_t)T * PLE / 4; i += gsz) {
-        const size_t e = i * 4;
-        const int t = (int)(e / PLE);
-        const float4 v = (t < TP) ? *(const float4*)(p.p_prompt + (size_t)layer * TP * PLE + e) : *(const float4*)(p.p_sample + (size_t)layer * TS * PLE + (e - (size_t)TP * PLE));
-        ushort4 o; o.x = f2bf(v.x); o.y = f2bf(v.y); o.z = f2bf(v.z); o.w = f2bf(v.w);
-        *(ushort4*)(p.pb + e) = o;
+    const size_t gtid = (size_t)blockIdx.x * 256 + tidx, gsz = (size_t)GRID_X * 256;
+    for (size_t i0 = gtid; i0 < (size_t)T * PLE / 4; i0 += 4 * gsz) {
+        float4 v[4]; size_t e[4];
+#pragma unroll
+        for (int u = 0; u < 4; ++u) {
+            size_t i = i0 + u * gsz; i = i < (size_t)T * PLE / 4 ? i : (size_t)T * PLE / 4 - 1;
+            e[u] = i * 4;
+            const float* src = (e[u] < (size_t)TP * PLE) ? p.p_prompt + (size_t)layer * TP * PLE + e[u] : p.p_sample + (size_t)layer * TS * PLE + (e[u] - (size_t)TP * PLE);
+            v[u] = *(const float4*)src;
+        }
+        __builtin_amdgcn_sched_barrier(0);
+#pragma unroll
+        for (int u = 0; u < 4; ++u) {
+            ushort4 o; o.x = f2bf(v[u].x); o.y = f2bf(v[u].y); o.z = f2bf(v[u].z); o.w = f2bf(v[u].w);
+            *(ushort4*)(p.pb + e[u]) = o;
+        }
     }
 }
 
@@ -473,7 +731,7 @@
 __device__ __forceinline__ void ph_dn_pre(const Params& p, int j) {
     const int tidx = tid_opaque();
     const int lane = tidx & 63;
-    const int wave = blockIdx.x * 4 + (tidx >> 6), nw = gridDim.x * 4;
+    const int wave = blockIdx.x * 4 + (tidx >> 6), nw = GRID_X * 4;
     const float* cw = p.conv_w + (size_t)j * 4 * CONV_CH;
     for (int item = TP * 4 + wave; item < T * 4; item += nw) {
         const int t = item >> 2, h = item & 3;
@@ -567,7 +825,7 @@
 __device__ __forceinline__ void ph_dn_post(const Params& p, int j) {
     const int tidx = tid_opaque();
     const int lane = tidx & 63;
-    const int wave = blockIdx.x * 4 + (tidx >> 6), nw = gridDim.x * 4;
+    const int wave = blockIdx.x * 4 + (tidx >> 6), nw = GRID_X * 4;
     for (int item = TP * 4 + wave; item < T * 4; item += nw) {
         const int t = item >> 2, h = item & 3;
         const float o0 = p.dno[(size_t)(t - TP) * 512 + h * 128 + lane], o1 = p.dno[(size_t)(t - TP) * 512 + h * 128 + lane + 64];
@@ -588,12 +846,13 @@
 __device__ __forceinline__ void ph_dn_prep(const Params& p, int j, char* smem) {
     char* const smem0 = smem;
     const float* cw = p.conv_w + (size_t)j * 4 * CONV_CH;
-    for (int item = blockIdx.x; item < 16 * 64; item += gridDim.x) {
+    for (int item = blockIdx.x; item < 16 * 64; item += GRID_X) {
         const int st = item >> 6, c = item & 63, b = st >> 2, h = st & 3;
         const int t0 = b * SEQ + c * 64;
         char* rec = p.dnrec + (size_t)item * DR_SIZE;
         const int tidx = tid_opaque();
-        char* smem = smem0; LAUNDER(smem);
+        unsigned soff = 0; asm volatile("" : "+v"(soff));
+        char* smem = smem0 + soff;
         float* sG = (float*)(smem + DN_R5);
         float* sBeta = sG + 64;
         float* sRq = sBeta + 64;
@@ -725,6 +984,7 @@
             }
         }
         const int irow = wid * 16 + n;
+        uint4 qkeep[4];
         {
             const float fq = sRq[irow] * __expf(sG[irow]);
 #pragma unroll
@@ -740,7 +1000,7 @@
                     const float4 f = unpack4(*(const uint2*)(smem + DN_R1 + irow * 256 + (chn << 4) + ((q & 1) << 3)));
                     o.z = pack_bf16(f.x * fq, f.y * fq); o.w = pack_bf16(f.z * fq, f.w * fq);
                 }
-                *(uint4*)(rec + DR_Q + (((wid * 4 + kk) * 64) + lane) * 16) = o;
+                qkeep[kk] = o;
             }
         }
         {
@@ -783,8 +1043,8 @@
         __syncthreads();
         {
             const float* fac = (tidx < 128) ? sFw : sBeta;
-            const float* sAl = sA;
-            asm volatile("" : "+v"(sAl));
+            unsigned aoff = 0; asm volatile("" : "+v"(aoff));
+            const float* sAl = (const float*)((const char*)sA + aoff);
 #pragma unroll
             for (int i4 = 0; i4 < 16; ++i4) {
                 const float4 f = *(const float4*)(fac + i4 * 4);
@@ -892,7 +1152,7 @@
 #pragma unroll
             for (int kk = 0; kk < 4; ++kk) {
                 uint4* qp = (uint4*)(rec + DR_Q + (((wid * 4 + kk) * 64) + lane) * 16);
-                const uint4 qv = *qp;
+                const uint4 qv = qkeep[kk];
                 const float4 lo = unpack4(make_uint2(qv.x, qv.y)), hi = unpack4(make_uint2(qv.z, qv.w));
                 uint4 o;
                 o.x = pack_bf16(lo.x - pq[2 * kk][0], lo.y - pq[2 * kk][1]);
@@ -918,7 +1178,7 @@
     const int tidx = tid_opaque();
     const int lane = tidx & 63, wid = tidx >> 6, n = lane & 15, q = lane >> 4;
     const unsigned lbase = __builtin_amdgcn_readfirstlane(lds_base_addr() + wid * 1024);
-    for (int item = item0; item < 32; item += gridDim.x) {
+    for (int item = item0; item < 32; item += GRID_X) {
         const int st = item >> 1, et = (item & 1) * 4 + wid;
         const int b = st >> 2, h = st & 3;
         f32x4 acc[8];
@@ -991,43 +1251,72 @@
 __device__ __forceinline__ void ph_dn_out(const Params& p, int j) {
     const int tidx = tid_opaque();
     const int lane = tidx & 63, wid = tidx >> 6, n = lane & 15, q = lane >> 4;
-    for (int item = blockIdx.x; item < 16 * 64; item += gridDim.x) {
+    float4 na[8];
+#pragma unroll
+    for (int et = 0; et < 8; ++et) na[et] = *(const float4*)(p.norm_a + j * 128 + et * 16 + 4 * q);
+    for (int item = blockIdx.x; item < 16 * 64; item += GRID_X) {
         const int st = item >> 6, c = item & 63, b = st >> 2, h = st & 3;
         const char* rec = p.dnrec + (size_t)item * DR_SIZE;
         const char* sp = p.dnsp + (size_t)item * 32768 + lane * 16;
+        const int t = b * SEQ + c * 64 + wid * 16 + n;
         bf16x8 qf[4];
 #pragma unroll
         for (int kk = 0; kk < 4; ++kk) qf[kk] = *(const bf16x8*)(rec + DR_Q + (((wid * 4 + kk) * 64) + lane) * 16);
+        uint2 oi[8], gg[8];
+#pragma unroll
+        for (int et = 0; et < 8; ++et) {
+            oi[et] = *(const uint2*)(rec + DR_O + (((wid * 8 + et) * 64) + lane) * 8);
+            gg[et] = *(const uint2*)(p.proj + (size_t)t * EVEN_LD + C_GA + h * 128 + et * 16 + 4 * q);
+        }
         f32x4 o[8];
         float ss = 0.f;
 #pragma unroll
-        for (int et = 0; et < 8; ++et) {
-            const float4 oi = unpack4(*(const uint2*)(rec + DR_O + (((wid * 8 + et) * 64) + lane) * 8));
-            f32x4 a = {oi.x, oi.y, oi.z, oi.w};
-#pragma unroll
-            for (int kk = 0; kk < 4; ++kk) {
-                const bf16x8 sf = *(const bf16x8*)(sp + (et >> 1) * 8192 + (kk * 2 + (et & 1)) * 1024);
-                a = __builtin_amdgcn_mfma_f32_16x16x32_bf16(sf, qf[kk], a, 0, 0, 0);
-            }
-            o[et] = a;
-            ss += a[0] * a[0] + a[1] * a[1] + a[2] * a[2] + a[3] * a[3];
+        for (int hf = 0; hf < 2; ++hf) {
+            bf16x8 sf[16];
+#pragma unroll
+            for (int e2 = 0; e2 < 4; ++e2)
+#pragma unroll
+                for (int kk = 0; kk < 4; ++kk) {
+                    const int et = hf * 4 + e2;
+                    sf[e2 * 4 + kk] = *(const bf16x8*)(sp + (et >> 1) * 8192 + (kk * 2 + (et & 1)) * 1024);
+                }
+            __builtin_amdgcn_sched_barrier(0);
+#pragma unroll
+            for (int e2 = 0; e2 < 4; ++e2) {
+                const int et = hf * 4 + e2;
+                const float4 of = unpack4(oi[et]);
+                f32x4 a = {of.x, of.y, of.z, of.w};
+#pragma unroll
+                for (int kk = 0; kk < 4; ++kk) a = __builtin_amdgcn_mfma_f32_16x16x32_bf16(sf[e2 * 4 + kk], qf[kk], a, 0, 0, 0);
+                o[et] = a;
+                ss += a[0] * a[0] + a[1] * a[1] + a[2] * a[2] + a[3] * a[3];
+            }
         }
         ss += __shfl_xor(ss, 16); ss += __shfl_xor(ss, 32);
         const float r = rsqrtf(ss * (1.0f / 128.0f) + EPS);
-        const int t = b * SEQ + c * 64 + wid * 16 + n;
 #pragma unroll
         for (int et = 0; et < 8; ++et) {
             const int e0 = et * 16 + 4 * q;
-            const float4 g = unpack4(*(const uint2*)(p.proj + (size_t)t * EVEN_LD + C_GA + h * 128 + e0));
-            const float4 na = *(const float4*)(p.norm_a + j * 128 + e0);
+            const float4 g = unpack4(gg[et]);
             uint2 w;
-            w.x = pack_bf16(o[et][0] * r * na.x * siluf_(g.x), o[et][1] * r * na.y * siluf_(g.y));
-            w.y = pack_bf16(o[et][2] * r * na.z * siluf_(g.z), o[et][3] * r * na.w * siluf_(g.w));
+            w.x = pack_bf16(o[et][0] * r * na[et].x * siluf_(g.x), o[et][1] * r * na[et].y * siluf_(g.y));
+            w.y = pack_bf16(o[et][2] * r * na[et].z * siluf_(g.z), o[et][3] * r * na[et].w * siluf_(g.w));
             *(uint2*)(p.qb + (size_t)t * D + h * 128 + e0) = w;
         }
     }
 }
 
+__device__ __forceinline__ void rope_chunk_r(float (&x)[8], int chunk_in_head, const float4 c0, const float4 c1, const float4 s0, const float4 s1) {
+    float o[8];
+#pragma unroll
+    for (int i = 0; i < 8; ++i) o[i] = __shfl_xor(x[i], 1);
+    if (chunk_in_head < 2) {
+        const float c[8] = {c0.x, c0.y, c0.z, c0.w, c1.x, c1.y, c1.z, c1.w}, sn[8] = {s0.x, s0.y, s0.z, s0.w, s1.x, s1.y, s1.z, s1.w};
+        const float sg = chunk_in_head == 0 ? -1.f : 1.f;
+#pragma unroll
+        for (int i = 0; i < 8; ++i) x[i] = x[i] * c[i] + sg * o[i] * sn[i];
+    }
+}
 __device__ __forceinline__ void rope_chunk(float (&x)[8], int chunk_in_head, const float* rp, int lane) {
     float o[8];
 #pragma unroll
@@ -1044,25 +1333,29 @@
 __device__ __forceinline__ void ph_swa_pre(const Params& p, int j) {
     const int tidx = tid_opaque();
     const int lane = tidx & 63;
-    const int wave = blockIdx.x * 4 + (tidx >> 6), nw = gridDim.x * 4;
+    const int wave = blockIdx.x * 4 + (tidx >> 6), nw = GRID_X * 4;
     for (int t = wave; t < T; t += nw) {
         int smp, seq, s; tok_info(t, smp, seq, s);
         const int pi = smp ? SEQ + s : s;
         const float* rp = p.rope + (size_t)pi * 16;
         const bf16_t* row = p.proj + (size_t)t * EVEN_LD;
+        const float4 rc0 = *(const float4*)rp, rc1 = *(const float4*)(rp + 4), rs0 = *(const float4*)(rp + 8), rs1 = *(const float4*)(rp + 12);
+        const uint4 qraw = *(const uint4*)(row + C_QB + lane * 8);
+        const uint4 kvraw = *(const uint4*)(row + (((lane >> 4) & 1) ? C_VB : C_KB) + (lane & 15) * 8);
+        __builtin_amdgcn_sched_barrier(0);
         {
-            float x[8]; unpack8(*(const uint4*)(row + C_QB + lane * 8), x);
-            rope_chunk(x, lane & 7, rp, lane);
+            float x[8]; unpack8(qraw, x);
+            rope_chunk_r(x, lane & 7, rc0, rc1, rs0, rs1);
             uint4 o; o.x = pack_bf16(x[0], x[1]); o.y = pack_bf16(x[2], x[3]); o.z = pack_bf16(x[4], x[5]); o.w = pack_bf16(x[6], x[7]);
             *(uint4*)(p.qr + (size_t)t * 512 + lane * 8) = o;
         }
         {
             const int l32 = lane & 31, isv = (lane >> 4) & 1, l16 = lane & 15;
-            float x[8]; unpack8(*(const uint4*)(row + (isv ? C_VB : C_KB) + l16 * 8), x);
+            float x[8]; unpack8(kvraw, x);
             float xr[8];
 #pragma unroll
             for (int i = 0; i < 8; ++i) xr[i] = x[i];
-            rope_chunk(xr, l16 & 7, rp, lane);
+            rope_chunk_r(xr, l16 & 7, rc0, rc1, rs0, rs1);
             if (lane < 32) {
                 const int kh = l16 >> 3, d0 = (l16 & 7) * 8;
                 if (!isv) {
@@ -1081,87 +1374,24 @@
             }
         }
     }
-    const size_t gtid = (size_t)blockIdx.x * 256 + tidx, gsz = (size_t)gridDim.x * 256;
-    for (size_t i = gtid; i < (size_t)NS * 120 * 128; i += gsz) {
-        const int nn = (int)(i / (120 * 128)); const int rem = (int)(i % (120 * 128));
-        const size_t src = ((size_t)j * NS + nn) * 128 * 128 + 8 * 128 + rem;
-        const size_t dst = ((size_t)j * NS + nn) * 128 * 128 + rem;
-        p.wk_s[dst] = p.cache_k[src];
-        p.wv_s[dst] = p.cache_v[src];
-    }
-}
-
-__device__ __forceinline__ void ph_swa_attn(const Params& p, int j) {
-    const int tidx = tid_opaque();
-    const int lane = tidx & 63;
-    const int wave = blockIdx.x * 4 + (tidx >> 6), nw = gridDim.x * 4;
-    for (int item = wave; item < T * 8; item += nw) {
-        const int t = item >> 3, hq = item & 7, kh = hq >> 2;
-        int smp, seq, s; tok_info(t, smp, seq, s);
-        const int t0 = t - s;
-        float q[64];
-        {
-            const bf16_t* qp = p.qr + (size_t)t * 512 + hq * 64;
-#pragma unroll
-            for (int c = 0; c < 8; ++c) {
-                const bf16x8 v = *(const bf16x8*)(qp + c * 8);
-#pragma unroll
-                for (int i = 0; i < 8; ++i) q[c * 8 + i] = bf2f((bf16_t)v[i]);
-            }
-        }
-        const float sink = p.sinks[j * 8 + hq];
-        float sc[3]; bool valid[3];
-        float mx = -1e30f;
-#pragma unroll
-        for (int rr = 0; rr < 3; ++rr) {
-            const int r = lane + 64 * rr;
-            const int kp = s - 128 + r;
-            bool ok = (r <= 128);
-            const float* kptr = nullptr;
-            if (ok) {
-                if (kp >= 0) kptr = p.kr + (size_t)(t0 + kp) * 128 + kh * 64;
-                else if (smp) kptr = p.cache_k + ((((size_t)j * NS + seq) * 128 + (128 + kp)) * 2 + kh) * 64;
-                else ok = false;
-            }
-            float d = 0.f;
-            if (ok) {
-#pragma unroll
-                for (int c = 0; c < 16; ++c) {
-                    const float4 kv = *(const float4*)(kptr + c * 4);
-                    d += q[c * 4] * kv.x + q[c * 4 + 1] * kv.y + q[c * 4 + 2] * kv.z + q[c * 4 + 3] * kv.w;
-                }
-                d *= 0.125f;
-                mx = fmaxf(mx, d);
-            }
-            sc[rr] = d; valid[rr] = ok;
-        }
-        for (int o = 32; o > 0; o >>= 1) mx = fmaxf(mx, __shfl_xor(mx, o));
-        const float m = fmaxf(mx, sink);
-        float pr[3]; float sum = 0.f;
-#pragma unroll
-        for (int rr = 0; rr < 3; ++rr) { pr[rr] = valid[rr] ? __expf(sc[rr] - m) : 0.f; sum += pr[rr]; }
-        for (int o = 32; o > 0; o >>= 1) sum += __shfl_xor(sum, o);
-        const float denom = sum + __expf(sink - m);
-        float acc = 0.f;
-        for (int r = 0; r <= 128; ++r) {
-            const float pj = __shfl(r < 64 ? pr[0] : (r < 128 ? pr[1] : pr[2]), r & 63);
-            const int kp = s - 128 + r;
-            float vv = 0.f;
-            if (kp >= 0) vv = bf2f(p.proj[(size_t)(t0 + kp) * EVEN_LD + C_VB + kh * 64 + lane]);
-            else if (smp) vv = p.cache_v[((((size_t)j * NS + seq) * 128 + (128 + kp)) * 2 + kh) * 64 + lane];
-            acc += pj * vv;
-        }
-        const float o = acc / denom;
-        const float g = bf2f(p.proj[(size_t)t * EVEN_LD + C_GB + hq * 64 + lane]);
-        p.qb[(size_t)t * D + 512 + hq * 64 + lane] = f2bf(o * siluf_(g));
-    }
-}
-
-
+    const size_t gtid = (size_t)blockIdx.x * 256 + tidx, gsz = (size_t)GRID_X * 256;
+    {
+        constexpr size_t NPC = (size_t)NS * 120 * 128 / 4;
+#define SWA_SH_LOAD(u_, k_, v_, d_) size_t d_; float4 k_, v_; { size_t i_ = gtid + (u_) * gsz; i_ = i_ < NPC ? i_ : NPC - 1; \
+            const int nn_ = (int)(i_ / (120 * 32)); const int rem_ = (int)(i_ % (120 * 32)) * 4; \
+            const size_t src_ = ((size_t)j * NS + nn_) * 128 * 128 + 8 * 128 + rem_; d_ = ((size_t)j * NS + nn_) * 128 * 128 + rem_; \
+            k_ = *(const float4*)(p.cache_k + src_); v_ = *(const float4*)(p.cache_v + src_); }
+        SWA_SH_LOAD(0, k0, v0, d0) SWA_SH_LOAD(1, k1, v1, d1) SWA_SH_LOAD(2, k2, v2, d2) SWA_SH_LOAD(3, k3, v3, d3)
+#undef SWA_SH_LOAD
+        __builtin_amdgcn_sched_barrier(0);
+        *(float4*)(p.wk_s + d0) = k0; *(float4*)(p.wv_s + d0) = v0; *(float4*)(p.wk_s + d1) = k1; *(float4*)(p.wv_s + d1) = v1;
+        *(float4*)(p.wk_s + d2) = k2; *(float4*)(p.wv_s + d2) = v2; *(float4*)(p.wk_s + d3) = k3; *(float4*)(p.wv_s + d3) = v3;
+    }
+}
 __device__ __forceinline__ void ph_swa_prep2(const Params& p, int j, char* smem) {
     const int tidx = tid_opaque();
     bf16_t* tile = (bf16_t*)smem;
-    for (int item = blockIdx.x; item < NB * (SEQ / 64); item += gridDim.x) {
+    for (int item = blockIdx.x; item < NB * (SEQ / 64); item += GRID_X) {
         const int b = item / (SEQ / 64), pt = item % (SEQ / 64);
         const int t0 = b * SEQ + pt * 64;
         __syncthreads();
@@ -1183,7 +1413,7 @@
             *(uint2*)(p.vT + ((((size_t)(b * 2 + kvh) * 256 + pt * 4 + Tl) * 4 + dt) * 64 + ln) * 4) = w;
         }
     }
-    for (int item = blockIdx.x; item < NS; item += gridDim.x) {
+    for (int item = blockIdx.x; item < NS; item += GRID_X) {
         const int nn = item;
         __syncthreads();
         for (int e = tidx; e < 128 * 32; e += 256) {
@@ -1328,7 +1558,7 @@
 __device__ __forceinline__ void ph_hg_rec(const Params& p, int j, int first_stream) {
     const int tidx = tid_opaque();
     const int lane = tidx & 63;
-    const int wave = (tidx >> 6) * gridDim.x + blockIdx.x, nw = gridDim.x * 4;
+    const int wave = (tidx >> 6) * GRID_X + blockIdx.x, nw = GRID_X * 4;
     const int e = lane & 3, dg = lane >> 2;
     const int nitems = (NB + NS) * 8 * 32;
     for (int item = wave + first_stream * 8 * 32; item < nitems; item += nw) {
@@ -1395,7 +1625,7 @@
         const bf16_t* row_ = p.proj + (size_t)((st_ >> 3) * SEQ + c_ * 32 + half * 16) * ODD_LD + (st_ & 7) * 128 + d; \
         _Pragma("unroll") for (int ii = 0; ii < 16; ++ii) { rq[ii] = row_[(size_t)ii * ODD_LD]; rz[ii] = row_[(size_t)ii * ODD_LD + 1024]; rv[ii] = row_[(size_t)ii * ODD_LD + 2048]; } }
     if ((int)blockIdx.x < 32 * 128) HG_LOAD_RAW(blockIdx.x);
-    for (int item = blockIdx.x; item < 32 * 128; item += gridDim.x) {
+    for (int item = blockIdx.x; item < 32 * 128; item += GRID_X) {
         const int st = item >> 7, c = item & 127, b = st >> 3, h = st & 7;
         const int ch = h * 128 + d;
         float lb = 0.f;
@@ -1434,7 +1664,7 @@
             sQ[i * 132 + d] = qv[ii];
             sK[i * 132 + d] = kv[ii];
         }
-        if (item + (int)gridDim.x < 32 * 128) HG_LOAD_RAW(item + gridDim.x);
+        if (item + (int)GRID_X < 32 * 128) HG_LOAD_RAW(item + GRID_X);
         sTot[half * 128 + d] = gacc;
 #pragma unroll
         for (int ii = 0; ii < 16; ++ii) {
@@ -1528,7 +1758,7 @@
     const int tidx = tid_opaque();
     const int lane = tidx & 63, wid = tidx >> 6, n = lane & 15, q = lane >> 4;
     const unsigned lbase = __builtin_amdgcn_readfirstlane(lds_base_addr() + wid * 1024);
-    for (int item = item0; item < 64; item += gridDim.x) {
+    for (int item = item0; item < 64; item += GRID_X) {
         const int st = item >> 1, et = (item & 1) * 4 + wid;
         const int b = st >> 3, h = st & 7;
         f32x4 acc[8];
@@ -1703,23 +1933,31 @@
 __device__ __forceinline__ void ph_hg_post(const Params& p, int j) {
     const int tidx = tid_opaque();
     const int lane = tidx & 63, grp = lane >> 4, l16 = lane & 15;
-    const int wave = blockIdx.x * 4 + (tidx >> 6), nw = gridDim.x * 4;
+    const int wave = blockIdx.x * 4 + (tidx >> 6), nw = GRID_X * 4;
     const float4 nc0 = *(const float4*)(p.norm_c + j * 128 + l16 * 8), nc1 = *(const float4*)(p.norm_c + j * 128 + l16 * 8 + 4);
-    for (int it = wave; it < T * 2; it += nw) {
-        const int item = it * 4 + grp, t = item >> 3, h = item & 7;
-        const float* op = p.hgo + (size_t)t * D + h * 128 + l16 * 8;
-        const float4 a0 = *(const float4*)op, a1 = *(const float4*)(op + 4);
-        const uint4 gv = *(const uint4*)(p.proj + (size_t)t * ODD_LD + 3072 + h * 128 + l16 * 8);
-        float ss = a0.x * a0.x + a0.y * a0.y + a0.z * a0.z + a0.w * a0.w + a1.x * a1.x + a1.y * a1.y + a1.z * a1.z + a1.w * a1.w;
-        ss += __shfl_xor(ss, 1); ss += __shfl_xor(ss, 2); ss += __shfl_xor(ss, 4); ss += __shfl_xor(ss, 8);
-        const float r = rsqrtf(ss * (1.0f / 128.0f) + EPS);
-        const float4 g0 = unpack4(make_uint2(gv.x, gv.y)), g1 = unpack4(make_uint2(gv.z, gv.w));
-        uint4 o;
-        o.x = pack_bf16(a0.x * r * nc0.x * siluf_(g0.x), a0.y * r * nc0.y * siluf_(g0.y));
-        o.y = pack_bf16(a0.z * r * nc0.z * siluf_(g0.z), a0.w * r * nc0.w * siluf_(g0.w));
-        o.z = pack_bf16(a1.x * r * nc1.x * siluf_(g1.x), a1.y * r * nc1.y * siluf_(g1.y));
-        o.w = pack_bf16(a1.z * r * nc1.z * siluf_(g1.z), a1.w * r * nc1.w * siluf_(g1.w));
-        *(uint4*)(p.qb + (size_t)t * D + h * 128 + l16 * 8) = o;
+    for (int it2 = wave; it2 < T; it2 += nw) {
+        const int itA = 2 * it2, itB = itA + 1;
+        const int itemA = itA * 4 + grp, tA = itemA >> 3, hA = itemA & 7;
+        const int itemB = itB * 4 + grp, tB = itemB >> 3, hB = itemB & 7;
+        const float* opA = p.hgo + (size_t)tA * D + hA * 128 + l16 * 8;
+        const float* opB = p.hgo + (size_t)tB * D + hB * 128 + l16 * 8;
+        const float4 xa0 = *(const float4*)opA, xa1 = *(const float4*)(opA + 4);
+        const float4 ya0 = *(const float4*)opB, ya1 = *(const float4*)(opB + 4);
+        const uint4 xg = *(const uint4*)(p.proj + (size_t)tA * ODD_LD + 3072 + hA * 128 + l16 * 8);
+        const uint4 yg = *(const uint4*)(p.proj + (size_t)tB * ODD_LD + 3072 + hB * 128 + l16 * 8);
+        __builtin_amdgcn_sched_barrier(0);
+#define HGP_FIN(A0, A1, GV, TT, HH) { float ss = A0.x * A0.x + A0.y * A0.y + A0.z * A0.z + A0.w * A0.w + A1.x * A1.x + A1.y * A1.y + A1.z * A1.z + A1.w * A1.w; \
+        ss += __shfl_xor(ss, 1); ss += __shfl_xor(ss, 2); ss += __shfl_xor(ss, 4); ss += __shfl_xor(ss, 8); \
+        const float r = rsqrtf(ss * (1.0f / 128.0f) + EPS); \
+        const float4 g0 = unpack4(make_uint2(GV.x, GV.y)), g1 = unpack4(make_uint2(GV.z, GV.w)); \
+        uint4 o; \
+        o.x = pack_bf16(A0.x * r * nc0.x * siluf_(g0.x), A0.y * r * nc0.y * siluf_(g0.y)); \
+        o.y = pack_bf16(A0.z * r * nc0.z * siluf_(g0.z), A0.w * r * nc0.w * siluf_(g0.w)); \
+        o.z = pack_bf16(A1.x * r * nc1.x * siluf_(g1.x), A1.y * r * nc1.y * siluf_(g1.y)); \
+        o.w = pack_bf16(A1.z * r * nc1.z * siluf_(g1.z), A1.w * r * nc1.w * siluf_(g1.w)); \
+        *(uint4*)(p.qb + (size_t)TT * D + HH * 128 + l16 * 8) = o; }
+        HGP_FIN(xa0, xa1, xg, tA, hA) HGP_FIN(ya0, ya1, yg, tB, hB)
+#undef HGP_FIN
     }
 }
 
@@ -1755,7 +1993,7 @@
             st[4] = key; st[5] = r;
         }
         st[2] = xb_add(&bar[XB_XCNT(b.x)], 1u);
-        const unsigned G = gridDim.x;
+        const unsigned G = GRID_X;
         unsigned sum, cnt, mine, sp = 0u;
         for (;;) {
             sum = 0u; cnt = 0u; mine = 0u;
@@ -1814,7 +2052,7 @@
     __syncthreads();
     const int ia = (int)__builtin_amdgcn_readfirstlane(st[0]) - 1, nA = (int)__builtin_amdgcn_readfirstlane(st[1]), bad = (int)__builtin_amdgcn_readfirstlane(st[2]);
     __syncthreads();
-    const int G = gridDim.x;
+    const int G = GRID_X;
     const bool paired = (bad == 0) && (nA * 2 == G) && (nA >= 64) && (ia >= 0) && (r < 2u);
     if (paired) {
         b.dn_item = (r == 0u && ia < 32) ? ia : -1; b.dn_bid = (r != 0u) ? ia : nA + (ia - 32);
@@ -1824,6 +2062,8 @@
         b.dn_item = ((int)blockIdx.x < 32) ? (int)blockIdx.x : -1; b.dn_bid = (int)blockIdx.x - 32;
         b.hg_item = ((int)blockIdx.x < 64) ? (int)blockIdx.x : -1; b.hg_bid = (int)blockIdx.x - 64; b.hg_nbk = G - 64;
     }
+    b.dn_item = __builtin_amdgcn_readfirstlane(b.dn_item); b.dn_bid = __builtin_amdgcn_readfirstlane(b.dn_bid);
+    b.hg_item = __builtin_amdgcn_readfirstlane(b.hg_item); b.hg_bid = __builtin_amdgcn_readfirstlane(b.hg_bid); b.hg_nbk = __builtin_amdgcn_readfirstlane(b.hg_nbk);
 }
 
 template <int LAYER>
@@ -1831,7 +2071,7 @@
     constexpr int layer = LAYER;
     constexpr int j = LAYER >> 1;
         if constexpr ((LAYER & 1) == 0) {
-            ph_gemm_in<0>(p, p.xb, p.wt_in_even + (size_t)j * EVEN_LD * D, EVEN_LD, D, layer, smem);
+            ph_gemm_in192<0>(p, p.xb, p.wt_in_even + (size_t)j * EVEN_LD * D, EVEN_LD, D, layer, smem);
             ph_conv_p(p, layer);
             xcd_barrier(xb);
             ph_dn_prep(p, j, smem);
@@ -1840,7 +2080,7 @@
             ph_swa_prep2(p, j, smem);
             xcd_barrier(xb);
             if (xb.dn_item >= 0) ph_dn_scan(p, j, smem, xb.dn_item);
-            else { const int bid = __builtin_amdgcn_readfirstlane(xb.dn_bid), nbk = __builtin_amdgcn_readfirstlane((int)gridDim.x - 32); ph_dn_rec2(p, j, smem, bid, nbk); ph_swa_attn2(p, j, bid, nbk);
+            else { const int bid = __builtin_amdgcn_readfirstlane(xb.dn_bid), nbk = __builtin_amdgcn_readfirstlane((int)GRID_X - 32); ph_dn_rec2(p, j, smem, bid, nbk); ph_swa_attn2(p, j, bid, nbk);
                    TileCtx ts; ts.x = -1; ts.lb = bid; ts.nlb = nbk;
                    ph_gemm<3>(p, ts, p.pb, p.wt_proj + (size_t)layer * D * PLE, D, PLE, layer, smem);
                    if (LAYER == 0) ph_weights(p, 1, smem, bid, nbk); }
@@ -1848,9 +2088,9 @@
             ph_dn_out(p, j);
             ph_dn_post(p, j);
             xcd_barrier(xb);
-            ph_gemm<2>(p, tc, p.qb, p.wt_out_even + (size_t)j * D * D, D, D, layer, smem);
+            ph_gemm_n1024<2>(p, tc, p.qb, p.wt_out_even + (size_t)j * D * D, D, layer, smem);
         } else {
-            ph_gemm_in<1>(p, p.xb, p.wt_in_odd + (size_t)j * ODD_LD * D, ODD_LD, D, layer, smem);
+            ph_gemm_in192<1>(p, p.xb, p.wt_in_odd + (size_t)j * ODD_LD * D, ODD_LD, D, layer, smem);
             ph_conv_p(p, layer);
             xcd_barrier(xb);
             ph_hg_prep(p, j, smem);
@@ -1866,25 +2106,25 @@
             xcd_barrier(xb);
             ph_hg_post(p, j);
             xcd_barrier(xb);
-            ph_gemm<2>(p, tc, p.qb, p.wt_out_odd + (size_t)j * D * D, D, D, layer, smem);
+            ph_gemm_n1024<2>(p, tc, p.qb, p.wt_out_odd + (size_t)j * D * D, D, layer, smem);
         }
         xcd_barrier(xb);
         ph_layernorm(p, layer, smem);
         xcd_barrier(xb);
-        ph_gemm<4>(p, tc, p.qb, p.wt_gate + (size_t)layer * D * D, D, D, layer, smem);
+        ph_gemm_n1024<4>(p, tc, p.qb, p.wt_gate + (size_t)layer * D * D, D, layer, smem);
         if (layer < 3) xcd_barrier(xb);
 }
 
 __global__ void __launch_bounds__(256, 2) mega(Params p) {
     char* smem = g_smem;
     XcdBarrier xb = xcd_setup(p.bar, smem);
-    ph_weights(p, 0, smem, blockIdx.x, gridDim.x);
+    ph_weights(p, 0, smem, blockIdx.x, GRID_X);
     ph_prep_act(p);
     xcd_barrier(xb);
     xcd_roles(xb, smem);
     TileCtx tc;
     if (xb.even) { tc.x = (int)xb.x; tc.lb = (int)xb.rank; tc.nlb = (int)xb.nloc; }
-    else { tc.x = blockIdx.x & 7; tc.lb = blockIdx.x >> 3; tc.nlb = gridDim.x >> 3; }
+    else { tc.x = blockIdx.x & 7; tc.lb = blockIdx.x >> 3; tc.nlb = GRID_X >> 3; }
     run_layer<0>(p, xb, tc, smem);
     run_layer<1>(p, xb, tc, smem);
     run_layer<2>(p, xb, tc, smem);
```

Result: faster. 2.552 ms (-13.6%).
